# Performance work log

Hardware: AMD Instinct MI355X
Metric: run time of the kernel (lower is better)

## Reference

```python
import jax, jax.numpy as jnp
from jax import lax
import numpy as np


D_MODEL = 2048
BATCH = 4
SEQ = 2048
DEPTH = 4

GRID_W = 64
CTX_LEN = 256
F32 = jnp.float32

N_BRANCH = 4
RMS_EPS = 1e-6
CONV_DIM = 512
CONV_WIDTH = 31
LN_EPS = 1e-5
SSD_HEADS = 12
SSD_HEAD_DIM = 64
SSD_DIM = SSD_HEADS * SSD_HEAD_DIM
SSD_GROUPS = 4
SSD_STATE = 128
SSD_CONV = 5
SSD_CHUNK = 128
SSD_XBC = SSD_DIM + 2 * SSD_GROUPS * SSD_STATE
SSD_IN = SSD_DIM + SSD_XBC + 2 * SSD_HEADS
FOURIER_GROUPS = 4
FOURIER_GROUP_DIM = 128
FOURIER_DIM = FOURIER_GROUPS * FOURIER_GROUP_DIM
RWKV_HEADS = 8
RWKV_HEAD_DIM = 64
RWKV_DIM = RWKV_HEADS * RWKV_HEAD_DIM
DECAY_LORA = 64
ICL_LORA = 64
GATE_LORA = 128
GN_EPS = 64e-5
RWKV_IN = 3 * RWKV_DIM + 2 * DECAY_LORA + ICL_LORA + GATE_LORA
RWKV_OFFSETS = [RWKV_DIM, 2 * RWKV_DIM, 3 * RWKV_DIM, 3 * RWKV_DIM + DECAY_LORA, 3 * RWKV_DIM + 2 * DECAY_LORA, 3 * RWKV_DIM + 2 * DECAY_LORA + ICL_LORA]
REC_IN = SSD_IN + RWKV_IN
IN_OFFSETS = [SSD_IN, REC_IN, REC_IN + 2 * CONV_DIM, REC_IN + 2 * CONV_DIM + FOURIER_DIM]
IN_DIM = REC_IN + 2 * CONV_DIM + FOURIER_DIM + N_BRANCH * D_MODEL
D_FF = 4 * D_MODEL


def rms_norm(v, g):
    vf = v.astype(F32)
    y = vf * lax.rsqrt(jnp.mean(vf * vf, axis=-1, keepdims=True) + RMS_EPS)
    return (y * g.astype(F32)).astype(v.dtype)


def layer_norm(v, g, b, eps):
    vf = v.astype(F32)
    mu = jnp.mean(vf, axis=-1, keepdims=True)
    var = jnp.mean(jnp.square(vf - mu), axis=-1, keepdims=True)
    return ((vf - mu) * lax.rsqrt(var + eps) * g.astype(F32) + b.astype(F32)).astype(v.dtype)


def _flip(t):
    return jnp.flip(t, axis=1)


def dwconv1d(v, w, bias):
    k, ch = w.shape
    y = lax.conv_general_dilated(v, w.astype(v.dtype)[:, None, :], (1,), [((k - 1) // 2, k // 2)],
                                 dimension_numbers=('NWC', 'WIO', 'NWC'), feature_group_count=ch)
    return y + bias.astype(v.dtype)


def token_shift(v):
    z = jnp.zeros_like(v[:, :1])
    prev = jnp.concatenate([z, v[:, :-1]], axis=1)
    nxt = jnp.concatenate([v[:, 1:], z], axis=1)
    return 0.5 * (prev + nxt) - v


def to_cols(t, rows):
    b, l, ch = t.shape
    return t.reshape(b, rows, GRID_W, ch).transpose(0, 2, 1, 3).reshape(b, l, ch)


def to_rows(t, rows):
    b, l, ch = t.shape
    return t.reshape(b, GRID_W, rows, ch).transpose(0, 2, 1, 3).reshape(b, l, ch)


def segsum(a):
    t = a.shape[-1]
    cs = jnp.cumsum(a, axis=-1)
    diff = cs[..., :, None] - cs[..., None, :]
    return jnp.where(jnp.tril(jnp.ones((t, t), dtype=bool)), diff, -jnp.inf)


def ssd_scan(xs, dt, A, Bm, Cm, h0, need_y):
    b, l, nh, p = xs.shape
    g, n = Bm.shape[2], Bm.shape[3]
    r = nh // g
    c, q = l // SSD_CHUNK, SSD_CHUNK
    xd = (xs * dt[..., None]).reshape(b, c, q, g, r, p)
    a = (dt * A).reshape(b, c, q, g, r)
    a_cs = jnp.cumsum(a, axis=2)
    Bc = Bm.reshape(b, c, q, g, n)
    decay_s = jnp.exp(a_cs[:, :, -1:] - a_cs)
    states = jnp.einsum('bcsgn,bcsgrp->bcgrpn', Bc, xd * decay_s[..., None])
    states = jnp.concatenate([h0.reshape(b, 1, g, r, p, n), states], axis=1)
    chunk_tot = jnp.pad(a_cs[:, :, -1], ((0, 0), (1, 0), (0, 0), (0, 0))).transpose(0, 2, 3, 1)
    decay_c = jnp.exp(segsum(chunk_tot))
    states = jnp.einsum('bgrzc,bcgrpn->bzgrpn', decay_c, states)
    final = states[:, -1].reshape(b, nh, p, n)
    if not need_y:
        return None, final
    Cc = Cm.reshape(b, c, q, g, n)
    L = jnp.exp(segsum(a.transpose(0, 3, 4, 1, 2)))
    CB = jnp.einsum('bclgn,bcsgn->bgcls', Cc, Bc)
    y_diag = jnp.einsum('bgrcls,bcsgrp->bclgrp', CB[:, :, None] * L, xd)
    y_off = jnp.einsum('bclgn,bcgrpn->bclgrp', Cc, states[:, :-1]) * jnp.exp(a_cs)[..., None]
    return (y_diag + y_off).reshape(b, l, nh, p), final


def ssd_branch(u, uc, ctx_out, conv_w, conv_b, A_log, dt_bias, D_skip, norm_g, w_out):
    A = -jnp.exp(A_log.astype(F32))
    dtb = dt_bias.astype(F32)
    Dsk = D_skip.astype(F32)[:, None]

    def prep(v):
        b, l, _ = v.shape
        z, xbc, dt = jnp.split(v, [SSD_DIM, SSD_DIM + SSD_XBC], axis=-1)
        xbc = jax.nn.silu(dwconv1d(xbc, conv_w, conv_b)).astype(F32)
        xs, Bm, Cm = jnp.split(xbc, [SSD_DIM, SSD_DIM + SSD_GROUPS * SSD_STATE], axis=-1)
        xs = xs.reshape(b, l, SSD_HEADS, SSD_HEAD_DIM)
        Bm = Bm.reshape(b, l, SSD_GROUPS, SSD_STATE)
        Cm = Cm.reshape(b, l, SSD_GROUPS, SSD_STATE)
        dt = jax.nn.softplus(dt.astype(F32).reshape(b, l, 2, SSD_HEADS) + dtb)
        return z, xs, Bm, Cm, dt

    def run(v, h0f, h0b, need_y):
        z, xs, Bm, Cm, dt = prep(v)
        yf, sf = ssd_scan(xs, dt[:, :, 0], A[0], Bm, Cm, h0f, need_y)
        yb, sb = ssd_scan(_flip(xs), _flip(dt[:, :, 1]), A[1], _flip(Bm), _flip(Cm), h0b, need_y)
        if not need_y:
            return None, sf, sb
        y = yf + _flip(yb) + Dsk * xs
        y = y.reshape(z.shape).astype(z.dtype) * jax.nn.silu(z)
        return rms_norm(y, norm_g) @ w_out, sf, sb

    h0 = jnp.zeros((u.shape[0], SSD_HEADS, SSD_HEAD_DIM, SSD_STATE), F32)
    yc, sf, sb = run(uc, h0, h0, ctx_out)
    y, _, _ = run(u, sf, sb, True)
    return y, yc


def rwkv7_scan(r, w, k, v, kk, ka, S0, readout):
    def step(S, inp):
        r_t, w_t, k_t, v_t, kk_t, ka_t = inp
        sa = jnp.einsum('bhvk,bhk->bhv', S, -kk_t)
        S = S * w_t[:, :, None, :] + sa[..., None] * ka_t[:, :, None, :] + v_t[..., None] * k_t[:, :, None, :]
        y = jnp.einsum('bhvk,bhk->bhv', S, r_t) if readout else None
        return S, y
    seq = tuple(jnp.moveaxis(t, 1, 0) for t in (r, w, k, v, kk, ka))
    S, ys = lax.scan(step, S0, seq)
    return (jnp.moveaxis(ys, 0, 1) if readout else None), S


def rwkv_branch(u, uc, rows, ctx_out, mu, w0, w2, a0, a2, g2, k_k, k_a, r_k, ln_g, ln_b, w_out):
    def prep(v):
        b, l, _ = v.shape
        v = v + token_shift(v) * mu
        r, k, vv, wf, wb, al, gl = jnp.split(v, RWKV_OFFSETS, axis=-1)
        heads = lambda t: t.astype(F32).reshape(b, l, RWKV_HEADS, RWKV_HEAD_DIM)

        def decay(lo, d):
            wl = -jax.nn.softplus(-(w0[d] + jnp.tanh(lo) @ w2[d])) - 0.5
            return heads(jnp.exp(-jnp.exp(wl.astype(F32))))
        a = jax.nn.sigmoid(a0 + al @ a2)
        kk = heads(k * k_k)
        kk = kk * lax.rsqrt(jnp.sum(kk * kk, axis=-1, keepdims=True) + 1e-12)
        kmod = heads(k * (1 + (a - 1) * k_a))
        g = jax.nn.sigmoid(gl) @ g2
        return heads(r), decay(wf, 0), decay(wb, 1), kmod, heads(vv), kk, kk * heads(a), g

    def run(v, S0f, S0b, need_y):
        b, l, _ = v.shape
        r, wf, wb, k, vv, kk, ka, g = prep(v)
        yf, Sf = rwkv7_scan(r, wf, k, vv, kk, ka, S0f, need_y)
        yb, Sb = rwkv7_scan(*(_flip(t) for t in (r, wb, k, vv, kk, ka)), S0b, need_y)
        if not need_y:
            return None, Sf, Sb
        y = yf + _flip(yb)
        m = jnp.mean(y, axis=-1, keepdims=True)
        var = jnp.mean(jnp.square(y - m), axis=-1, keepdims=True)
        y = ((y - m) * lax.rsqrt(var + GN_EPS)).reshape(b, l, RWKV_DIM) * ln_g + ln_b
        bonus = (jnp.sum(r * k * r_k, axis=-1, keepdims=True) * vv).reshape(b, l, RWKV_DIM)
        return ((y + bonus) * g).astype(v.dtype), Sf, Sb

    S0 = jnp.zeros((u.shape[0], RWKV_HEADS, RWKV_HEAD_DIM, RWKV_HEAD_DIM), F32)
    oc, Sf, Sb = run(uc, S0, S0, ctx_out)
    o, _, _ = run(to_cols(u, rows), Sf, Sb, True)
    y = to_rows(o, rows) @ w_out
    yc = oc @ w_out if ctx_out else None
    return y, yc


def conformer_branch(u, seg, conv_w, conv_b, ln_g, ln_b, w_out):
    b, l, _ = u.shape
    val, gate = jnp.split(u, 2, axis=-1)
    v = (val * jax.nn.sigmoid(gate)).reshape(-1, seg, CONV_DIM)
    v = dwconv1d(v, conv_w, conv_b).reshape(b, l, CONV_DIM)
    v = layer_norm(v, ln_g, ln_b, LN_EPS)
    return jax.nn.silu(v) @ w_out


def fourier_branch(u, w_out):
    b, l, _ = u.shape
    uf = u.astype(F32).reshape(b, l, FOURIER_GROUPS, FOURIER_GROUP_DIM)
    y = jnp.fft.fftn(uf, axes=(1, 3), norm='ortho').real
    return y.reshape(b, l, FOURIER_DIM).astype(u.dtype) @ w_out


def gated_merge(gate_pre, branches, w_o):
    b, l, _ = gate_pre.shape
    gates = jax.nn.sigmoid(gate_pre).reshape(b, l, N_BRANCH, D_MODEL)
    m = gates[:, :, 0] * branches[0]
    for i in range(1, N_BRANCH):
        m = m + gates[:, :, i] * branches[i]
    return m @ w_o


def hybrid_mixer(h, hc, rows, ctx_out, w_in, conv_p, ssd_p, fourier_out, rwkv_p, w_o):
    u = h @ w_in
    uc = hc @ (w_in if ctx_out else w_in[:, :REC_IN])
    u_ssd, u_rwkv, u_conv, u_fft, u_gate = jnp.split(u, IN_OFFSETS, axis=-1)
    uc_ssd, uc_rwkv = uc[..., :SSD_IN], uc[..., SSD_IN:REC_IN]
    p_ssd, pc_ssd = ssd_branch(u_ssd, uc_ssd, ctx_out, *ssd_p)
    p_rwkv, pc_rwkv = rwkv_branch(u_rwkv, uc_rwkv, rows, ctx_out, *rwkv_p)
    p_conv = conformer_branch(u_conv, GRID_W, *conv_p)
    p_fft = fourier_branch(u_fft, fourier_out)
    y = gated_merge(u_gate, (p_conv, p_ssd, p_fft, p_rwkv), w_o)
    if not ctx_out:
        return y, None
    uc_conv, uc_fft, uc_gate = uc[..., IN_OFFSETS[1]:IN_OFFSETS[2]], uc[..., IN_OFFSETS[2]:IN_OFFSETS[3]], uc[..., IN_OFFSETS[3]:]
    pc_conv = conformer_branch(uc_conv, uc_conv.shape[1], *conv_p)
    pc_fft = fourier_branch(uc_fft, fourier_out)
    yc = gated_merge(uc_gate, (pc_conv, pc_ssd, pc_fft, pc_rwkv), w_o)
    return y, yc


def sq_relu_mlp(h, w_up, w_down):
    return jnp.square(jax.nn.relu(h @ w_up)) @ w_down


def setup_inputs(seed: int = 0) -> dict:
    key = jax.random.key(seed)
    ks = iter(jax.random.split(key, 48))
    nrm = lambda shape, scale: jax.random.normal(next(ks), shape, F32) * scale
    L, D = DEPTH, D_MODEL
    x = nrm((BATCH, SEQ, D), 1.0)
    c = nrm((BATCH, D), 1.0)
    ctx = nrm((BATCH, CTX_LEN, D), 1.0)
    c_ctx = nrm((D,), 1.0)
    mod_w = nrm((L, D, 6 * D), 0.5 * D ** -0.5)
    mod_b = nrm((L, 6 * D), 0.02)
    norm_g = 1.0 + nrm((L, 4, D), 0.02)
    w_in = nrm((L, D, IN_DIM), D ** -0.5)
    conv_w = nrm((L, CONV_WIDTH, CONV_DIM), CONV_WIDTH ** -0.5)
    conv_b = nrm((L, CONV_DIM), 0.02)
    conv_ln_g = 1.0 + nrm((L, CONV_DIM), 0.02)
    conv_ln_b = nrm((L, CONV_DIM), 0.02)
    conv_out = nrm((L, CONV_DIM, D), CONV_DIM ** -0.5)
    ssd_conv_w = nrm((L, SSD_CONV, SSD_XBC), SSD_CONV ** -0.5)
    ssd_conv_b = nrm((L, SSD_XBC), 0.02)
    ssd_A_log = jnp.log(jax.random.uniform(next(ks), (L, 2, SSD_HEADS), F32, 1.0, 16.0))
    dt0 = jnp.exp(jax.random.uniform(next(ks), (L, 2, SSD_HEADS), F32, float(np.log(1e-3)), float(np.log(1e-1))))
    ssd_dt_bias = dt0 + jnp.log(-jnp.expm1(-dt0))
    ssd_D = 1.0 + nrm((L, SSD_HEADS), 0.1)
    ssd_norm_g = 1.0 + nrm((L, SSD_DIM), 0.02)
    ssd_out = nrm((L, SSD_DIM, D), SSD_DIM ** -0.5)
    fourier_out = nrm((L, FOURIER_DIM, D), FOURIER_DIM ** -0.5)
    rwkv_mu = jax.random.uniform(next(ks), (L, RWKV_IN), F32, 0.0, 1.0)
    rwkv_w0 = nrm((L, 2, RWKV_DIM), 0.5)
    rwkv_w2 = nrm((L, 2, DECAY_LORA, RWKV_DIM), 0.1 * DECAY_LORA ** -0.5)
    rwkv_a0 = nrm((L, RWKV_DIM), 0.1)
    rwkv_a2 = nrm((L, ICL_LORA, RWKV_DIM), 0.1 * ICL_LORA ** -0.5)
    rwkv_g2 = nrm((L, GATE_LORA, RWKV_DIM), GATE_LORA ** -0.5)
    rwkv_k_k = 0.85 + nrm((L, RWKV_DIM), 0.02)
    rwkv_k_a = 1.0 + nrm((L, RWKV_DIM), 0.02)
    rwkv_r_k = nrm((L, RWKV_HEADS, RWKV_HEAD_DIM), 0.1)
    rwkv_ln_g = 1.0 + nrm((L, RWKV_DIM), 0.02)
    rwkv_ln_b = nrm((L, RWKV_DIM), 0.02)
    rwkv_out = nrm((L, RWKV_DIM, D), RWKV_DIM ** -0.5)
    w_o = nrm((L, D, D), D ** -0.5)
    mlp_up = nrm((L, D, D_FF), D ** -0.5)
    mlp_down = nrm((L, D_FF, D), D_FF ** -0.5)
    return {'x': x, 'c': c, 'ctx': ctx, 'c_ctx': c_ctx, 'mod_w': mod_w, 'mod_b': mod_b,
            'norm_g': norm_g, 'w_in': w_in,
            'conv_w': conv_w, 'conv_b': conv_b, 'conv_ln_g': conv_ln_g, 'conv_ln_b': conv_ln_b, 'conv_out': conv_out,
            'ssd_conv_w': ssd_conv_w, 'ssd_conv_b': ssd_conv_b, 'ssd_A_log': ssd_A_log, 'ssd_dt_bias': ssd_dt_bias,
            'ssd_D': ssd_D, 'ssd_norm_g': ssd_norm_g, 'ssd_out': ssd_out,
            'fourier_out': fourier_out,
            'rwkv_mu': rwkv_mu, 'rwkv_w0': rwkv_w0, 'rwkv_w2': rwkv_w2, 'rwkv_a0': rwkv_a0, 'rwkv_a2': rwkv_a2,
            'rwkv_g2': rwkv_g2, 'rwkv_k_k': rwkv_k_k, 'rwkv_k_a': rwkv_k_a, 'rwkv_r_k': rwkv_r_k,
            'rwkv_ln_g': rwkv_ln_g, 'rwkv_ln_b': rwkv_ln_b, 'rwkv_out': rwkv_out,
            'w_o': w_o, 'mlp_up': mlp_up, 'mlp_down': mlp_down}


def reference(x, c, ctx, c_ctx, mod_w, mod_b, norm_g, w_in,
              conv_w, conv_b, conv_ln_g, conv_ln_b, conv_out,
              ssd_conv_w, ssd_conv_b, ssd_A_log, ssd_dt_bias, ssd_D, ssd_norm_g, ssd_out,
              fourier_out,
              rwkv_mu, rwkv_w0, rwkv_w2, rwkv_a0, rwkv_a2, rwkv_g2, rwkv_k_k, rwkv_k_a, rwkv_r_k,
              rwkv_ln_g, rwkv_ln_b, rwkv_out,
              w_o, mlp_up, mlp_down):
    rows = x.shape[1] // GRID_W
    xc = ctx
    silu_c = jax.nn.silu(c)
    silu_cc = jax.nn.silu(c_ctx)
    for i in range(DEPTH):
        last = i == DEPTH - 1
        mod = silu_c @ mod_w[i] + mod_b[i]
        modc = silu_cc @ mod_w[i] + mod_b[i]
        sh1, sc1, g1, sh2, sc2, g2 = jnp.split(mod[:, None, :], 6, axis=-1)
        csh1, csc1, cg1, csh2, csc2, cg2 = jnp.split(modc, 6, axis=-1)
        conv_p = (conv_w[i], conv_b[i], conv_ln_g[i], conv_ln_b[i], conv_out[i])
        ssd_p = (ssd_conv_w[i], ssd_conv_b[i], ssd_A_log[i], ssd_dt_bias[i], ssd_D[i], ssd_norm_g[i], ssd_out[i])
        rwkv_p = (rwkv_mu[i], rwkv_w0[i], rwkv_w2[i], rwkv_a0[i], rwkv_a2[i], rwkv_g2[i], rwkv_k_k[i],
                  rwkv_k_a[i], rwkv_r_k[i], rwkv_ln_g[i], rwkv_ln_b[i], rwkv_out[i])
        h = rms_norm(x, norm_g[i, 0]) * (1 + sc1) + sh1
        hc = rms_norm(xc, norm_g[i, 0]) * (1 + csc1) + csh1
        y, yc = hybrid_mixer(h, hc, rows, not last, w_in[i], conv_p, ssd_p, fourier_out[i], rwkv_p, w_o[i])
        x = x + g1 * rms_norm(y, norm_g[i, 1])
        h = rms_norm(x, norm_g[i, 2]) * (1 + sc2) + sh2
        x = x + g2 * rms_norm(sq_relu_mlp(h, mlp_up[i], mlp_down[i]), norm_g[i, 3])
        if not last:
            xc = xc + cg1 * rms_norm(yc, norm_g[i, 1])
            hc = rms_norm(xc, norm_g[i, 2]) * (1 + csc2) + csh2
            xc = xc + cg2 * rms_norm(sq_relu_mlp(hc, mlp_up[i], mlp_down[i]), norm_g[i, 3])
    return x
```

## Files before the change

### kernel.hip

```cpp
#include <hip/hip_runtime.h>
#include <cstdio>
#include <cstdint>
namespace pg8 {
#define PG8_LAS __attribute__((address_space(3)))
typedef unsigned short bf16_t;
typedef short bf16x8 __attribute__((ext_vector_type(8)));
typedef float f32x4 __attribute__((ext_vector_type(4)));
typedef unsigned u32x4 __attribute__((ext_vector_type(4)));
constexpr int BM = 256, BK = 64, HALF = 128, HTB = HALF * BK * 2  , STAGE_BYTES = 8 * HTB, NXCD = 8, WGM = 8;

__host__ __device__ __forceinline__ int lds_byte(int r, int c) { const int st = (r >> 4) * 2 + (c >> 5), rr = r & 15, cc = c & 31, ob = rr * 64 + cc * 2; return st * 1024 + (ob ^ (((ob >> 9) & 1) << 5)); }
__host__ __device__ __forceinline__ void stage_rc(int b, int& R, int& C) { const int st = b / 1024, sb = b % 1024, swz = sb ^ (((sb >> 9) & 1) << 5); R = (st >> 1) * 16 + swz / 64; C = (st & 1) * 32 + (swz % 64) / 2; }
__host__ __device__ __forceinline__ int perm32(int rho) { const int n = rho >> 4, i = rho & 15; return 8 * (i >> 2) + 4 * n + (i & 3); }

struct Unit { int pm, pn, kind; };
struct Gemm { const bf16_t* A; const bf16_t* Bt; int M, N, K; };

struct StaticOrder {
    int nM, nN, nwg, G, c;
    __host__ __device__ void init(int M, int N, int G_, int c_) { nM = M / BM; nN = N / BM; nwg = nM * nN; G = G_; c = c_; }
    __host__ __device__ bool next(int i, Unit& u) const {
        const long L = (long)i * G + c; if (L >= nwg) return false;
        int wgid = (int)L; { const int q = nwg / NXCD, r = nwg % NXCD, xcd = wgid % NXCD, off = wgid / NXCD; wgid = (xcd < r ? xcd * (q + 1) : r * (q + 1) + (xcd - r) * q) + off; }
        const int nig = WGM * nN, gid = wgid / nig, fm = gid * WGM, gsz = (nM - fm) < WGM ? (nM - fm) : WGM;
        u.pm = fm + ((wgid % nig) % gsz); u.pn = (wgid % nig) / gsz; return true;
    }
    __device__ __forceinline__ void a_ready(const Unit&) const {}
    __device__ __forceinline__ void done(const Unit&) const {}
};
typedef float f32x2n __attribute__((ext_vector_type(2))); typedef __bf16 bf16x2n __attribute__((ext_vector_type(2)));
__device__ __forceinline__ unsigned cvt_pk_bf16(float lo, float hi) { const bf16x2n r = __builtin_convertvector((f32x2n){lo, hi}, bf16x2n); return __builtin_bit_cast(unsigned, r); }
typedef float f32x2 __attribute__((ext_vector_type(2)));
template <class Epi, class Sched, bool ALIGN_EPI = false, bool SP2 = false>
__device__ __forceinline__ void gemm_phase(PG8_LAS unsigned char* lds, const int ldk  , const Sched& S, const Epi& E, const int wave_id) {
    unsigned z_ = 0u; asm volatile("" : "+v"(z_)); const int lane_ = (int)__builtin_amdgcn_mbcnt_hi(~0u, __builtin_amdgcn_mbcnt_lo(~0u, z_)); int wid_ = wave_id; asm volatile("" : "+s"(wid_)); const int wid = wid_, lane = lane_, tid = wid * 64 + lane, wr = wid >> 2, wc = wid & 3, fr = lane & 15, fq = lane >> 4;
    const int K = ldk; int nt;
    unsigned voffA[2], voffB[2];
#pragma unroll
    for (int i = 0; i < 2; ++i) { int R, C; stage_rc(tid * 16 + i * 8192, R, C); const int Rb = Epi::PERM ? ((R & ~31) + perm32(R & 31)) : R;
        voffA[i] = (unsigned)(R * K + C) * 2u; voffB[i] = (unsigned)(Rb * K + C) * 2u; }
    const size_t kstep = (size_t)(BK * 2);
    const size_t hstep = (size_t)HALF * K * 2;
    const unsigned ldsw = (unsigned)wid * 1024u;
    const int aoff = lds_byte(wr * 64 + fr, fq * 8), boff = lds_byte(wc * 32 + fr, fq * 8);
#define PG8_SA(b, h) (((b) * 2 + (h)) * HTB)
#define PG8_SB(b, h) ((4 + (b) * 2 + (h)) * HTB)
#define PG8_STAGE(bufoff, gbase, voff) do { _Pragma("unroll") for (int _i = 0; _i < 2; ++_i) \
        __builtin_amdgcn_global_load_lds((const unsigned*)((const char*)(gbase) + (voff)[_i]), (PG8_LAS unsigned*)(lds + (bufoff) + ldsw + _i * 8192), 16, 0, 0); } while (0)
#define PG8_LDA(dst, b, h) do { _Pragma("unroll") for (int m = 0; m < 4; ++m) _Pragma("unroll") for (int k = 0; k < 2; ++k) dst[m][k] = *(const PG8_LAS bf16x8*)(lds + PG8_SA(b, h) + aoff + m * 2048 + k * 1024); } while (0)
#define PG8_LDB(dst, b, h) do { _Pragma("unroll") for (int n = 0; n < 2; ++n) _Pragma("unroll") for (int k = 0; k < 2; ++k) dst[n][k] = *(const PG8_LAS bf16x8*)(lds + PG8_SB(b, h) + boff + n * 2048 + k * 1024); } while (0)
#define PG8_MMA(ai, bj, At, Bt) do { __builtin_amdgcn_s_setprio(1); _Pragma("unroll") for (int m = 0; m < 4; ++m) _Pragma("unroll") for (int n = 0; n < 2; ++n) _Pragma("unroll") for (int k = 0; k < 2; ++k) \
        acc[ai][bj][m][n] = __builtin_amdgcn_mfma_f32_16x16x32_bf16(Bt[n][k], At[m][k], acc[ai][bj][m][n], 0, 0, 0); __builtin_amdgcn_s_setprio(0); } while (0)
#define PG8_WAIT_V(n) asm volatile("s_waitcnt vmcnt(" #n ")" ::: "memory")
#define PG8_WAIT_L(n) asm volatile("s_waitcnt lgkmcnt(" #n ")" ::: "memory")
#define PG8_BAR __builtin_amdgcn_s_barrier()
#define PG8_SCHED __builtin_amdgcn_sched_barrier(0)
    Unit cur, nxt; int ui = 0;
    if (!S.next(0, cur)) return;
    f32x4 acc[2][2][4][2];
#pragma unroll
    for (int a = 0; a < 2; ++a)
#pragma unroll
        for (int b = 0; b < 2; ++b)
#pragma unroll
            for (int m = 0; m < 4; ++m)
#pragma unroll
                for (int n = 0; n < 2; ++n) acc[a][b][m][n] = (f32x4){0.f, 0.f, 0.f, 0.f};
    bf16x8 At[4][2], B0[2][2], B1[2][2];
    const char* cA = S.abase(cur); const char* cB = S.bbase(cur); nt = S.nt(cur);
    S.a_ready(cur);
    if constexpr (SP2) {
        PG8_STAGE(PG8_SB(0, 0), cB, voffB); PG8_STAGE(PG8_SB(0, 1), cB + hstep, voffB); PG8_STAGE(PG8_SA(0, 0), cA, voffA); PG8_STAGE(PG8_SA(0, 1), cA + hstep, voffA);
        if (wr == 1) PG8_BAR;
        PG8_WAIT_V(2); PG8_BAR;
        PG8_STAGE(PG8_SB(1, 0), cB + kstep, voffB); PG8_STAGE(PG8_SA(1, 0), cA + kstep, voffA); PG8_STAGE(PG8_SB(1, 1), cB + hstep + kstep, voffB);
        PG8_WAIT_V(6); PG8_BAR;
    } else {
        PG8_STAGE(PG8_SB(0, 0), cB, voffB); PG8_STAGE(PG8_SA(0, 0), cA, voffA); PG8_STAGE(PG8_SB(0, 1), cB + hstep, voffB); PG8_STAGE(PG8_SA(0, 1), cA + hstep, voffA);
        if (wr == 1) PG8_BAR;
        PG8_WAIT_V(4); PG8_BAR;
        PG8_STAGE(PG8_SB(1, 0), cB + kstep, voffB); PG8_STAGE(PG8_SA(1, 0), cA + kstep, voffA); PG8_STAGE(PG8_SB(1, 1), cB + hstep + kstep, voffB);
        PG8_WAIT_V(6); PG8_BAR;
    }
    for (;;) {
        const bool has_next = S.next(ui + 1, nxt);
        const char* nA = has_next ? S.abase(nxt) : cA; const char* nB = has_next ? S.bbase(nxt) : cB;
        for (int t = 0; t < nt; t += 2) {
            const bool last = (t == nt - 2);
            const char* a1 = cA + (size_t)(t + 1) * kstep;
            const char* a2 = last ? nA : cA + (size_t)(t + 2) * kstep; const char* b2 = last ? nB : cB + (size_t)(t + 2) * kstep;
            const char* a3 = a2 + kstep; const char* b3 = b2 + kstep;
            if (last && has_next) S.a_ready(nxt);
            if constexpr (Epi::HOOK) E.khook(acc, cur, t, wr, wc, fr, fq);
            if constexpr (SP2) {
            PG8_LDB(B0, 0, 0); PG8_LDB(B1, 0, 1); PG8_SCHED; PG8_LDA(At, 0, 0); PG8_STAGE(PG8_SA(1, 1), a1 + hstep, voffA);
            PG8_WAIT_V(8); PG8_WAIT_L(0); PG8_BAR; PG8_MMA(0, 0, At, B0); PG8_MMA(0, 1, At, B1); PG8_BAR; PG8_SCHED;
            PG8_LDA(At, 0, 1); PG8_STAGE(PG8_SB(0, 0), b2, voffB); PG8_STAGE(PG8_SB(0, 1), b2 + hstep, voffB); PG8_STAGE(PG8_SA(0, 0), a2, voffA);
            PG8_WAIT_V(8); PG8_WAIT_L(0); PG8_BAR; PG8_MMA(1, 0, At, B0); PG8_MMA(1, 1, At, B1); PG8_BAR; PG8_SCHED;
            PG8_LDB(B0, 1, 0); PG8_LDB(B1, 1, 1); PG8_SCHED; PG8_LDA(At, 1, 0); PG8_STAGE(PG8_SA(0, 1), a2 + hstep, voffA);
            PG8_WAIT_V(8); PG8_WAIT_L(0); PG8_BAR; PG8_MMA(0, 0, At, B0); PG8_MMA(0, 1, At, B1); PG8_BAR; PG8_SCHED;
            PG8_LDA(At, 1, 1); PG8_STAGE(PG8_SB(1, 0), b3, voffB); PG8_STAGE(PG8_SB(1, 1), b3 + hstep, voffB); PG8_STAGE(PG8_SA(1, 0), a3, voffA);
            PG8_WAIT_V(8); PG8_WAIT_L(0); PG8_BAR; PG8_MMA(1, 0, At, B0); PG8_MMA(1, 1, At, B1); PG8_BAR; PG8_SCHED;
            } else {
            PG8_LDB(B0, 0, 0); PG8_SCHED; PG8_LDA(At, 0, 0); PG8_STAGE(PG8_SA(1, 1), a1 + hstep, voffA);
            PG8_WAIT_L(8); PG8_BAR; PG8_WAIT_L(0); PG8_MMA(0, 0, At, B0); PG8_BAR; PG8_SCHED;
            PG8_LDB(B1, 0, 1); PG8_STAGE(PG8_SB(0, 0), b2, voffB);
            PG8_BAR; PG8_WAIT_L(0); PG8_MMA(0, 1, At, B1); PG8_BAR;
            PG8_LDA(At, 0, 1); PG8_STAGE(PG8_SA(0, 0), a2, voffA);
            PG8_BAR; PG8_WAIT_L(0); PG8_MMA(1, 0, At, B0); PG8_BAR; PG8_SCHED;
            PG8_STAGE(PG8_SB(0, 1), b2 + hstep, voffB);
            PG8_WAIT_V(6); PG8_BAR; PG8_MMA(1, 1, At, B1); PG8_BAR;
            PG8_LDB(B0, 1, 0); PG8_SCHED; PG8_LDA(At, 1, 0); PG8_STAGE(PG8_SA(0, 1), a2 + hstep, voffA);
            PG8_WAIT_L(8); PG8_BAR; PG8_WAIT_L(0); PG8_MMA(0, 0, At, B0); PG8_BAR; PG8_SCHED;
            PG8_LDB(B1, 1, 1); PG8_STAGE(PG8_SB(1, 0), b3, voffB);
            PG8_BAR; PG8_WAIT_L(0); PG8_MMA(0, 1, At, B1); PG8_BAR;
            PG8_LDA(At, 1, 1); PG8_STAGE(PG8_SA(1, 0), a3, voffA);
            PG8_BAR; PG8_WAIT_L(0); PG8_MMA(1, 0, At, B0); PG8_BAR; PG8_SCHED;
            PG8_STAGE(PG8_SB(1, 1), b3 + hstep, voffB);
            PG8_WAIT_V(6); PG8_BAR; PG8_MMA(1, 1, At, B1); PG8_BAR;
            }
        }
        if constexpr (ALIGN_EPI) { if (wr == 0) PG8_BAR; }
        if constexpr (!Epi::AFTER_DRAIN) { E(acc, cur, wr, wc, fr, fq); S.done(cur); }
        if (!has_next) break;
#pragma unroll
        for (int a = 0; a < 2; ++a)
#pragma unroll
            for (int b = 0; b < 2; ++b)
#pragma unroll
                for (int m = 0; m < 4; ++m)
#pragma unroll
                    for (int n = 0; n < 2; ++n) acc[a][b][m][n] = (f32x4){0.f, 0.f, 0.f, 0.f};
        cur = nxt; cA = nA; cB = nB; ++ui; nt = S.nt(cur);
        if constexpr (ALIGN_EPI) { if (wr == 1) PG8_BAR; }
    }
    PG8_WAIT_V(0);
    if constexpr (!ALIGN_EPI) { if (wr == 0) PG8_BAR; }
    PG8_BAR;
    if constexpr (Epi::AFTER_DRAIN) { E.fused(acc, cur, wr, wc, fr, fq, lds, wid, lane); S.done(cur); }
#undef PG8_SA
#undef PG8_SB
#undef PG8_STAGE
#undef PG8_LDA
#undef PG8_LDB
#undef PG8_MMA
#undef PG8_WAIT_V
#undef PG8_WAIT_L
#undef PG8_BAR
#undef PG8_SCHED
}
}

namespace pg8 {
__device__ __forceinline__ float sigm(float x) { return __builtin_amdgcn_rcpf(1.f + __expf(-x)); }
__device__ __forceinline__ f32x4 sigm4(f32x4 v) { return (f32x4){sigm(v[0]), sigm(v[1]), sigm(v[2]), sigm(v[3])}; }
__device__ __forceinline__ u32x4 pack8(f32x4 v0, f32x4 v1) { u32x4 w; w.x = cvt_pk_bf16(v0[0], v0[1]); w.y = cvt_pk_bf16(v0[2], v0[3]); w.z = cvt_pk_bf16(v1[0], v1[1]); w.w = cvt_pk_bf16(v1[2], v1[3]); return w; }
__device__ __forceinline__ float bflo(unsigned u) { return __uint_as_float(u << 16); }
__device__ __forceinline__ float bfhi(unsigned u) { return __uint_as_float(u & 0xffff0000u); }


struct TileMap {
    int nM, nN, nwg;
    __device__ __forceinline__ void init(int nM_, int nN_) { nM = nM_; nN = nN_; nwg = nM_ * nN_; }
    __device__ __forceinline__ void map(int L, int& pm, int& pn) const {
        int wgid = L; { const int q = nwg / NXCD, r = nwg % NXCD, xcd = wgid % NXCD, off = wgid / NXCD; wgid = (xcd < r ? xcd * (q + 1) : r * (q + 1) + (xcd - r) * q) + off; }
        const int nig = WGM * nN, gid = wgid / nig, fm = gid * WGM, gsz = (nM - fm) < WGM ? (nM - fm) : WGM;
        pm = fm + ((wgid % nig) % gsz); pn = (wgid % nig) / gsz;
    }
};
struct Sched2 {
    const char *A0, *B0, *A1, *B1; size_t tstep; int ntk; TileMap t0, t1; int G, c;
    int pn_off0 = 0, first = 0, limit = 0x7fffffff;
    __device__ __forceinline__ bool next(int i, Unit& u) const { const int L = first + i * G + c;
        if (L >= limit) return false;
        if (L < t0.nwg) { t0.map(L, u.pm, u.pn); u.pn += pn_off0; u.kind = 0; return true; }
        if (L - t0.nwg < t1.nwg) { t1.map(L - t0.nwg, u.pm, u.pn); u.kind = 1; return true; }
        return false; }
    __device__ __forceinline__ const char* abase(const Unit& u) const { return (u.kind ? A1 : A0) + (size_t)u.pm * tstep; }
    __device__ __forceinline__ const char* bbase(const Unit& u) const { return (u.kind ? B1 : B0) + (size_t)u.pn * tstep; }
    __device__ __forceinline__ int nt(const Unit&) const { return ntk; }
    __device__ __forceinline__ void a_ready(const Unit&) const {}
    __device__ __forceinline__ void done(const Unit&) const {}
};
struct SchedSplit {
    const char *A, *B; size_t tstep; int ntk; TileMap tm; int nctx, G, c;
    __device__ __forceinline__ bool next(int i, Unit& u) const { const int L = i * G + c;
        if (L < 256) { tm.map(L, u.pm, u.pn); u.kind = 0; return true; }
        const int e = L - 256; if (e < nctx) { const int tile = e & 31; u.pm = 32 + (tile >> 3); u.pn = tile & 7; u.kind = 1 + (e >> 5); return true; }
        return false; }
    __device__ __forceinline__ const char* abase(const Unit& u) const { return A + (size_t)u.pm * tstep + (u.kind ? (size_t)(u.kind - 1) * (ntk / 8) * 128 : 0); }
    __device__ __forceinline__ const char* bbase(const Unit& u) const { return B + (size_t)u.pn * tstep + (u.kind ? (size_t)(u.kind - 1) * (ntk / 8) * 128 : 0); }
    __device__ __forceinline__ int nt(const Unit& u) const { return u.kind ? ntk / 8 : ntk; }
    __device__ __forceinline__ void a_ready(const Unit&) const {}
    __device__ __forceinline__ void done(const Unit&) const {}
};
struct EpiInproj {
    static constexpr bool PERM = true, AFTER_DRAIN = false, HOOK = false;
    bf16_t* U; float* MISC; int ldu;
    __device__ __forceinline__ void operator()(const f32x4 (&acc)[2][2][4][2], const Unit& u, int wr, int wc, int fr, int fq) const {
        const int row0 = u.pm * BM + wr * 64 + fr, cl = wc * 32 + 8 * fq;
        if (u.pn == 16 || u.pn == 17) {
#pragma unroll
            for (int ai = 0; ai < 2; ++ai)
#pragma unroll
                for (int m = 0; m < 4; ++m) { float* rowp = MISC + (size_t)(row0 + ai * HALF + m * 16) * 512 + (u.pn - 16) * BM + cl;
#pragma unroll
                    for (int bj = 0; bj < 2; ++bj) { *(f32x4*)(rowp + bj * HALF) = acc[ai][bj][m][0]; *(f32x4*)(rowp + bj * HALF + 4) = acc[ai][bj][m][1]; } }
        } else {
            const bool sg = u.pn >= 22;
#pragma unroll
            for (int ai = 0; ai < 2; ++ai)
#pragma unroll
                for (int m = 0; m < 4; ++m) { bf16_t* rowp = U + (size_t)(row0 + ai * HALF + m * 16) * ldu + u.pn * BM + cl;
#pragma unroll
                    for (int bj = 0; bj < 2; ++bj) { f32x4 v0 = acc[ai][bj][m][0], v1 = acc[ai][bj][m][1];
                        if (sg) { v0 = sigm4(v0); v1 = sigm4(v1); }
                        *(u32x4*)(rowp + bj * HALF) = pack8(v0, v1); } }
        }
    }
};
struct EpiBf {
    static constexpr bool PERM = true, AFTER_DRAIN = false, HOOK = false;
    int kind; bf16_t* O0; bf16_t* O1;
    __device__ __forceinline__ void operator()(const f32x4 (&acc)[2][2][4][2], const Unit& u, int wr, int wc, int fr, int fq) const {
        bf16_t* base; size_t pitch;
        if (kind == 0) {
            const int half = u.pm >> 1, chb = (u.pm & 1) * 256;
            if (u.pn < 32) { const int b = u.pn >> 3, l0 = (u.pn & 7) * 256; pitch = 4096; base = O0 + ((size_t)(b * 512 + chb) * 2 + half) * 2048 + l0; }
            else { const int b = u.pn - 32; pitch = 512; base = O1 + ((size_t)(b * 512 + chb) * 2 + half) * 256; }
        } else if (kind == 1) { const int b = u.pn >> 1; pitch = 2304; base = O0 + (size_t)(b * 2048 + u.pm * 256) * 2304 + 1280 + (u.pn & 1) * 256; }
        else if (kind == 2) { const int b = u.pn >> 1; pitch = 2304; base = O0 + (size_t)(8192 + b * 256) * 2304 + 1280 + (u.pn & 1) * 256; }
        else { pitch = 8192; base = O0 + (size_t)(u.pm * 256) * 8192 + u.pn * 256; }
        const int r0 = wr * 64 + fr, cl = wc * 32 + 8 * fq;
#pragma unroll
        for (int ai = 0; ai < 2; ++ai)
#pragma unroll
            for (int m = 0; m < 4; ++m) { bf16_t* rowp = base + (size_t)(r0 + ai * HALF + m * 16) * pitch + cl;
#pragma unroll
                for (int bj = 0; bj < 2; ++bj) { f32x4 v0 = acc[ai][bj][m][0], v1 = acc[ai][bj][m][1];
                    if (kind == 3) { v0 = __builtin_elementwise_max(v0, (f32x4){0.f, 0.f, 0.f, 0.f}); v1 = __builtin_elementwise_max(v1, (f32x4){0.f, 0.f, 0.f, 0.f}); v0 = v0 * v0; v1 = v1 * v1; }
                    *(u32x4*)(rowp + bj * HALF) = pack8(v0, v1); } }
    }
};
struct EpiChain {
    static constexpr bool PERM = true, AFTER_DRAIN = false, HOOK = true;
    const bf16_t* G; int ldg; bf16_t* Mo;
    __device__ __forceinline__ void khook(f32x4 (&acc)[2][2][4][2], const Unit& u, int t, int wr, int wc, int fr, int fq) const {
        if (t != 8 && t != 20 && t != 28) return;
        const int i = (t == 8) ? 0 : (t == 20 ? 1 : 2);
        int row0 = u.pm * BM + wr * 64 + fr; const int col0 = u.pn * BM + wc * 32 + 8 * fq + i * 2048;
        asm volatile("" : "+v"(row0));
#pragma unroll
        for (int ai = 0; ai < 2; ++ai) {
            u32x4 gv[4][2], hv[4][2];
#pragma unroll
            for (int m = 0; m < 4; ++m) { const bf16_t* gp = G + (size_t)(row0 + ai * HALF + m * 16) * ldg + col0;
#pragma unroll
                for (int bj = 0; bj < 2; ++bj) { gv[m][bj] = *(const u32x4*)(gp + bj * HALF); hv[m][bj] = *(const u32x4*)(gp + bj * HALF + 2048); } }
            asm volatile("" ::: "memory");
#pragma unroll
            for (int m = 0; m < 4; ++m)
#pragma unroll
                for (int bj = 0; bj < 2; ++bj) { const u32x4 g = gv[m][bj], h = hv[m][bj];
                    const unsigned gw[4] = {g.x, g.y, g.z, g.w}, hw[4] = {h.x, h.y, h.z, h.w};
#pragma unroll
                    for (int e2 = 0; e2 < 4; ++e2) { const float r0 = fmaxf(bflo(gw[e2]), 1e-6f) * __builtin_amdgcn_rcpf(fmaxf(bflo(hw[e2]), 1e-6f)), r1 = fmaxf(bfhi(gw[e2]), 1e-6f) * __builtin_amdgcn_rcpf(fmaxf(bfhi(hw[e2]), 1e-6f));
                        acc[ai][bj][m][e2 >> 1][(e2 & 1) * 2] *= r0; acc[ai][bj][m][e2 >> 1][(e2 & 1) * 2 + 1] *= r1; } }
            asm volatile("" ::: "memory");
        }
    }
    __device__ __forceinline__ void operator()(const f32x4 (&acc)[2][2][4][2], const Unit& u, int wr, int wc, int fr, int fq) const {
        const int row0 = u.pm * BM + wr * 64 + fr, col0 = u.pn * BM + wc * 32 + 8 * fq;
#pragma unroll
        for (int ai = 0; ai < 2; ++ai) {
            u32x4 gv[4][2];
#pragma unroll
            for (int m = 0; m < 4; ++m)
#pragma unroll
                for (int bj = 0; bj < 2; ++bj) gv[m][bj] = *(const u32x4*)(G + (size_t)(row0 + ai * HALF + m * 16) * ldg + col0 + bj * HALF + 3 * 2048);
            asm volatile("" ::: "memory");
#pragma unroll
            for (int m = 0; m < 4; ++m) { const size_t row = (size_t)(row0 + ai * HALF + m * 16);
#pragma unroll
                for (int bj = 0; bj < 2; ++bj) { const int col = col0 + bj * HALF; const u32x4 g = gv[m][bj];
                    const f32x4 v0 = acc[ai][bj][m][0] * (f32x4){fmaxf(bflo(g.x), 1e-6f), fmaxf(bfhi(g.x), 1e-6f), fmaxf(bflo(g.y), 1e-6f), fmaxf(bfhi(g.y), 1e-6f)};
                    const f32x4 v1 = acc[ai][bj][m][1] * (f32x4){fmaxf(bflo(g.z), 1e-6f), fmaxf(bfhi(g.z), 1e-6f), fmaxf(bflo(g.w), 1e-6f), fmaxf(bfhi(g.w), 1e-6f)};
                    *(u32x4*)(Mo + row * 2048 + col) = pack8(v0, v1); } }
        }
    }
};
struct EpiF32 {
    static constexpr bool PERM = true, AFTER_DRAIN = false, HOOK = false;
    bf16_t* C; float* YC;
    __device__ __forceinline__ void operator()(const f32x4 (&acc)[2][2][4][2], const Unit& u, int wr, int wc, int fr, int fq) const {
        const int row0 = u.pm * BM + wr * 64 + fr, col0 = u.pn * BM + wc * 32 + 8 * fq;
        if (u.kind == 0) {
#pragma unroll
            for (int ai = 0; ai < 2; ++ai)
#pragma unroll
                for (int m = 0; m < 4; ++m) { bf16_t* rowp = C + (size_t)(row0 + ai * HALF + m * 16) * 2048 + col0;
#pragma unroll
                    for (int bj = 0; bj < 2; ++bj) *(u32x4*)(rowp + bj * HALF) = pack8(acc[ai][bj][m][0], acc[ai][bj][m][1]); }
        } else {
            float* base = YC + (size_t)(u.kind - 1) * 1024 * 2048 + (size_t)(row0 - 8192) * 2048 + col0;
#pragma unroll
            for (int ai = 0; ai < 2; ++ai)
#pragma unroll
                for (int m = 0; m < 4; ++m) { float* rowp = base + (size_t)(ai * HALF + m * 16) * 2048;
#pragma unroll
                    for (int bj = 0; bj < 2; ++bj) { *(f32x4*)(rowp + bj * HALF) = acc[ai][bj][m][0]; *(f32x4*)(rowp + bj * HALF + 4) = acc[ai][bj][m][1]; } }
        }
    }
};
struct EpiIn2 {
    static constexpr bool PERM = true, AFTER_DRAIN = false, HOOK = false;
    EpiInproj e0; EpiBf e1;
    __device__ __forceinline__ void operator()(const f32x4 (&acc)[2][2][4][2], const Unit& u, int wr, int wc, int fr, int fq) const { if (u.kind == 0) e0(acc, u, wr, wc, fr, fq); else e1(acc, u, wr, wc, fr, fq); }
};
}

#define GAS __attribute__((address_space(1)))
#define LAS __attribute__((address_space(3)))
typedef unsigned short bf16;
typedef unsigned v4u __attribute__((ext_vector_type(4)));
typedef unsigned v2u __attribute__((ext_vector_type(2)));
typedef float f32x4 __attribute__((ext_vector_type(4)));
typedef float f32x2 __attribute__((ext_vector_type(2)));
constexpr int NWAVES = 8, NTHR = 512;
constexpr int DM = 2048, NBATCH = 4, LSEQ = 2048, LCTX = 256, DEPTH = 4;
constexpr int TLAT = NBATCH * LSEQ, TCTX = NBATCH * LCTX, TT = TLAT + TCTX;
constexpr int IN_DIM = 14168, DFF = 8192;
constexpr int NU = 13824;
constexpr int UZ = 0, UXBC = 768, URKV = 2560, UMISC = 4096, UCONV = 4608, UGATE = 5632;
constexpr int S_RKV = 2584, S_DT = 2560, S_WF = 4120, S_CONV = 4440, S_FFT = 5464, S_GATE = 5976;
constexpr int RJ = LCTX + LSEQ;
enum { I_X = 0, I_C, I_CTX, I_CCTX, I_MODW, I_MODB, I_NORMG, I_WIN, I_CONVW, I_CONVB, I_CLNG, I_CLNB, I_CONVOUT, I_SCW, I_SCB, I_SALOG, I_SDTB, I_SD, I_SNG, I_SOUT,
       I_FOUT, I_RMU, I_RW0, I_RW2, I_RA0, I_RA2, I_RG2, I_RKK, I_RKA, I_RRK, I_RLNG, I_RLNB, I_ROUT, I_WO, I_UP, I_DOWN, N_IN };
constexpr size_t MiB = 1u << 20;
constexpr size_t OFF_CTL = 0, CTL_BYTES = 1 * MiB;
constexpr size_t OFF_MODV = 1 * MiB;
constexpr size_t OFF_DFTL = 2 * MiB;
constexpr size_t OFF_DFTC = 18 * MiB;
constexpr size_t OFF_W = 20 * MiB, W_LAYER = 139 * MiB;
constexpr size_t WO_IN = 0, WO_FFT = 54 * MiB, WO_CAT = 58 * MiB  , WO_O = 67 * MiB, WO_UP = 75 * MiB, WO_DN = 107 * MiB;
constexpr size_t OFF_X = 576 * MiB;
constexpr size_t OFF_H = 648 * MiB;
constexpr size_t OFF_U = 684 * MiB;
constexpr size_t OFF_HB = OFF_U;
constexpr size_t OFF_MISC = 927 * MiB;
constexpr size_t OFF_VTL = 945 * MiB;
constexpr size_t OFF_VTC = 961 * MiB;
constexpr size_t OFF_ACAT = 963 * MiB;
constexpr int AC_CONV = 0, AC_SSD = 512, AC_FFT = 1280, AC_RWKV = 1792, ACW = 2304;
constexpr size_t OFF_XBC = 1004 * MiB;
constexpr size_t OFF_DTA = 1036 * MiB;
constexpr size_t OFF_YSSD = 1038 * MiB;
constexpr size_t OFF_RW = 1092 * MiB, RW_ARR = 18 * MiB;
constexpr size_t OFF_RCH = OFF_RW;
constexpr size_t OFF_RSC = 1254 * MiB;
constexpr size_t OFF_YRW = 1255 * MiB;
constexpr size_t OFF_MBUF = 1291 * MiB;
constexpr size_t OFF_M = 1363 * MiB;
constexpr size_t OFF_Y = 1399 * MiB;
constexpr size_t OFF_WLT = 1471 * MiB;
constexpr size_t OFF_YC = 1473 * MiB;
constexpr size_t WS_END = 1537 * MiB;
constexpr int CW_Q = 8192;
constexpr int CW_BAR = 4096;
constexpr int RING_BYTES = 131072, MISC_OFF = RING_BYTES + 320, LDS_BYTES = 147456;

__device__ __forceinline__ float bf2f(unsigned short b) { return __uint_as_float((unsigned)b << 16); }
__device__ __forceinline__ float bflo(unsigned u) { return __uint_as_float(u << 16); }
__device__ __forceinline__ float bfhi(unsigned u) { return __uint_as_float(u & 0xffff0000u); }
__device__ __forceinline__ unsigned f2bf(float f) { unsigned u = __builtin_bit_cast(unsigned, f); return (u + 0x7fffu + ((u >> 16) & 1u)) >> 16; }
typedef __bf16 bf16x2_t __attribute__((ext_vector_type(2)));
__device__ __forceinline__ unsigned pk2(float lo, float hi) { const bf16x2_t r = __builtin_convertvector((f32x2){lo, hi}, bf16x2_t); return __builtin_bit_cast(unsigned, r); }
__device__ __forceinline__ float sigmoidf_(float x) { return __builtin_amdgcn_rcpf(1.f + __expf(-x)); }
__device__ __forceinline__ float siluf_(float x) { return x * __builtin_amdgcn_rcpf(1.f + __expf(-x)); }
__device__ __forceinline__ float softplusf_(float x) { return fmaxf(x, 0.f) + __logf(1.f + __expf(-fabsf(x))); }
__device__ __forceinline__ bf16 bf1(float x) { return (bf16)(pk2(x, x) & 0xffffu); }
template <int CTRL> __device__ __forceinline__ float dpp_add(float x) { return x + __int_as_float(__builtin_amdgcn_update_dpp(0, __float_as_int(x), CTRL, 0xf, 0xf, true)); }
__device__ __forceinline__ float sum8(float x) { x = dpp_add<0xB1>(x); x = dpp_add<0x4E>(x); x = dpp_add<0x141>(x); return x; }
__device__ __forceinline__ float row16_sum(float x) { x = sum8(x); x = dpp_add<0x140>(x); return x; }
__device__ __forceinline__ float wave_sum(float v) {
    const float r = row16_sum(v);
    return (__int_as_float(__builtin_amdgcn_readlane(__float_as_int(r), 0)) + __int_as_float(__builtin_amdgcn_readlane(__float_as_int(r), 16))) +
           (__int_as_float(__builtin_amdgcn_readlane(__float_as_int(r), 32)) + __int_as_float(__builtin_amdgcn_readlane(__float_as_int(r), 48)));
}
#define LDS_WAIT() asm volatile("s_waitcnt lgkmcnt(0)" ::: "memory")

struct Args { const float* in[N_IN]; float* out; unsigned char* ws; int ph_lo, ph_hi; };
typedef const __attribute__((address_space(4))) Args* KArgs;
__device__ __forceinline__ KArgs kargs() { KArgs p = (KArgs)__builtin_amdgcn_kernarg_segment_ptr(); asm volatile("" : "+s"(p)); return p; }
#define PH_IDS unsigned z_ = 0u; asm volatile("" : "+v"(z_)); const int lane_ = (int)__builtin_amdgcn_mbcnt_hi(~0u, __builtin_amdgcn_mbcnt_lo(~0u, z_)); int wv_ = wave0; asm volatile("" : "+s"(wv_)); const int lane = lane_, wave = wv_, tid = wv_ * 64 + lane_; (void)lane; (void)wave; (void)tid;

__device__ __forceinline__ int inmap(int n) {
    if (n < 2560) return n;
    if (n < 4096) return S_RKV + (n - 2560);
    if (n < 4608) { const int m = n - 4096; if (m < 24) return S_DT + m; if (m < 64) return -1; if (m < 384) return S_WF + (m - 64); return -1; }
    if (n < 5632) return S_CONV + (n - 4608);
    return S_GATE + (n - 5632);
}
__device__ __forceinline__ int rwkv_tok(int b, int j) { if (j < LCTX) return TLAT + b * LCTX + j; const int s = j - LCTX; return b * LSEQ + (s & 31) * 64 + (s >> 5); }

__device__ __forceinline__ void transpose_item(const float* W, int ldw, int Nsrc, bf16* WT, int k0, int n0, bool mapped, LAS float* scr, int lane, int koff = 0) {
    const int n4 = (lane & 7) * 4; const int sc = mapped ? inmap(n0 + n4) : (n0 + n4);
    f32x4 v[8];
#pragma unroll
    for (int i = 0; i < 8; ++i) { const int kk = 8 * i + (lane >> 3); v[i] = (sc >= 0) ? *(const f32x4*)(W + (size_t)(k0 + kk) * Nsrc + sc) : (f32x4){0.f, 0.f, 0.f, 0.f}; }
#pragma unroll
    for (int i = 0; i < 8; ++i) { const int kk = 8 * i + (lane >> 3); LAS float* d = scr + kk * 33 + n4; d[0] = v[i].x; d[1] = v[i].y; d[2] = v[i].z; d[3] = v[i].w; }
    LDS_WAIT();
    const int c = lane & 7;
#pragma unroll
    for (int j = 0; j < 4; ++j) { const int n = (lane >> 3) + 8 * j; const LAS float* s = scr + (8 * c) * 33 + n;
        v4u o; o.x = pk2(s[0 * 33], s[1 * 33]); o.y = pk2(s[2 * 33], s[3 * 33]); o.z = pk2(s[4 * 33], s[5 * 33]); o.w = pk2(s[6 * 33], s[7 * 33]);
        *(v4u*)(WT + (size_t)(n0 + n) * ldw + koff + k0 + 8 * c) = o; }
    LDS_WAIT();
}
constexpr int IT_IN = 32 * (NU / 32), IT_CO = 8 * 64, IT_SO = 12 * 64, IT_FO = 8 * 64, IT_RO = 8 * 64, IT_O = 32 * 64, IT_UP = 32 * 256, IT_DN = 128 * 64;
constexpr int IT_LAYER = IT_IN + IT_CO + IT_SO + IT_FO + IT_RO + IT_O + IT_UP + IT_DN;

__device__ __forceinline__ void p0_prologue(KArgs a, LAS unsigned char* lds, int bid, int G, const int wave0) {
    PH_IDS
    unsigned char* ws = a->ws;
    {
        LAS float* sc = (LAS float*)lds;
        LAS float* part = (LAS float*)(lds + 40960);
        for (int i = tid; i < 5 * DM; i += NTHR) { const float v = (i < 4 * DM) ? a->in[I_C][i] : a->in[I_CCTX][i - 4 * DM]; sc[i] = siluf_(v); }
        __syncthreads();
        float* MODV = (float*)(ws + OFF_MODV);
        for (int it = bid; it < DEPTH * 192; it += G) {
            const int l = it / 192, j = (it % 192) * 64 + lane;
            const float* wp = a->in[I_MODW] + (size_t)l * DM * 12288 + (size_t)(wave * 256) * 12288 + j;
            float acc[5] = {0.f, 0.f, 0.f, 0.f, 0.f};
#pragma unroll 1
            for (int k0 = 0; k0 < 256; k0 += 32) { float w[32];
#pragma unroll
                for (int k = 0; k < 32; ++k) w[k] = wp[(size_t)(k0 + k) * 12288];
#pragma unroll
                for (int k = 0; k < 32; ++k)
#pragma unroll
                    for (int r = 0; r < 5; ++r) acc[r] += sc[r * DM + wave * 256 + k0 + k] * w[k]; }
#pragma unroll
            for (int r = 0; r < 5; ++r) part[(wave * 5 + r) * 64 + lane] = acc[r];
            __syncthreads();
            if (tid < 320) { const int r = tid >> 6, jj = tid & 63; float s = 0.f;
#pragma unroll
                for (int w = 0; w < 8; ++w) s += part[(w * 5 + r) * 64 + jj];
                const int jo = (it % 192) * 64 + jj; MODV[((size_t)l * 5 + r) * 12288 + jo] = s + a->in[I_MODB][l * 12288 + jo]; }
            __syncthreads();
        }
    }
    {
        LAS float* wt = (LAS float*)lds;
        LAS float* ctab = (LAS float*)(lds + 32768);
        LAS float* scr = (LAS float*)(lds + 32768 + 512 + wave * 8448);
        __syncthreads();
        if (tid < 128) ctab[tid] = cospif((float)tid * (1.f / 64.f));
        for (int it = bid; it < DEPTH * 32 * 4; it += G) {
            const int l = it / 128, kb = (it % 128) / 4, g = it % 4, k0 = kb * 64;
            __syncthreads();
            for (int i = tid; i < 64 * 32; i += NTHR) { const int kk = i >> 5, c4 = i & 31;
                *(LAS f32x4*)(wt + kk * 128 + c4 * 4) = *(const f32x4*)(a->in[I_WIN] + ((size_t)l * DM + k0 + kk) * IN_DIM + S_FFT + g * 128 + c4 * 4); }
            __syncthreads();
            const int half = wave >> 2, cp = (wave & 3) * 32 + (lane & 31), n0 = half * 512 + g * 128 + (wave & 3) * 32;
#pragma unroll 1
            for (int i = 0; i < 32; ++i) { const int kk = 2 * i + (lane >> 5); float s = 0.f;
#pragma unroll 8
                for (int c = 0; c < 128; ++c) s += wt[kk * 128 + c] * ctab[(c * cp - 32 * half) & 127];
                scr[kk * 33 + (lane & 31)] = s; }
            LDS_WAIT();
            bf16* WT = (bf16*)(ws + OFF_W + (size_t)l * W_LAYER + WO_FFT);
            const int c = lane & 7;
#pragma unroll
            for (int j = 0; j < 4; ++j) { const int n = (lane >> 3) + 8 * j; const LAS float* s = scr + (8 * c) * 33 + n;
                v4u o; o.x = pk2(s[0 * 33], s[1 * 33]); o.y = pk2(s[2 * 33], s[3 * 33]); o.z = pk2(s[4 * 33], s[5 * 33]); o.w = pk2(s[6 * 33], s[7 * 33]);
                *(v4u*)(WT + (size_t)(n0 + n) * DM + k0 + 8 * c) = o; }
            LDS_WAIT();
        }
        __syncthreads();
    }
    const int gw = bid * NWAVES + wave, NGW = G * NWAVES;
    {
        LAS float* scr = (LAS float*)(lds + wave * 8448);
        for (int it = gw; it < DEPTH * IT_LAYER; it += NGW) {
            const int l = it / IT_LAYER; int r = it % IT_LAYER; unsigned char* wl = ws + OFF_W + (size_t)l * W_LAYER;
            if (r < IT_IN) { const int kb = r / (NU / 32), nb = r % (NU / 32); transpose_item(a->in[I_WIN] + (size_t)l * DM * IN_DIM, DM, IN_DIM, (bf16*)(wl + WO_IN), kb * 64, nb * 32, true, scr, lane); continue; } r -= IT_IN;
            if (r < IT_CO) { transpose_item(a->in[I_CONVOUT] + (size_t)l * 512 * DM, ACW, DM, (bf16*)(wl + WO_CAT), (r / 64) * 64, (r % 64) * 32, false, scr, lane, AC_CONV); continue; } r -= IT_CO;
            if (r < IT_SO) { transpose_item(a->in[I_SOUT] + (size_t)l * 768 * DM, ACW, DM, (bf16*)(wl + WO_CAT), (r / 64) * 64, (r % 64) * 32, false, scr, lane, AC_SSD); continue; } r -= IT_SO;
            if (r < IT_FO) { transpose_item(a->in[I_FOUT] + (size_t)l * 512 * DM, ACW, DM, (bf16*)(wl + WO_CAT), (r / 64) * 64, (r % 64) * 32, false, scr, lane, AC_FFT); continue; } r -= IT_FO;
            if (r < IT_RO) { transpose_item(a->in[I_ROUT] + (size_t)l * 512 * DM, ACW, DM, (bf16*)(wl + WO_CAT), (r / 64) * 64, (r % 64) * 32, false, scr, lane, AC_RWKV); continue; } r -= IT_RO;
            if (r < IT_O) { transpose_item(a->in[I_WO] + (size_t)l * DM * DM, DM, DM, (bf16*)(wl + WO_O), (r / 64) * 64, (r % 64) * 32, false, scr, lane); continue; } r -= IT_O;
            if (r < IT_UP) { transpose_item(a->in[I_UP] + (size_t)l * DM * DFF, DM, DFF, (bf16*)(wl + WO_UP), (r / 256) * 64, (r % 256) * 32, false, scr, lane); continue; } r -= IT_UP;
            transpose_item(a->in[I_DOWN] + (size_t)l * DFF * DM, DFF, DM, (bf16*)(wl + WO_DN), (r / 64) * 64, (r % 64) * 32, false, scr, lane);
        }
    }
    {
        const int gt = bid * NTHR + tid, NGT = G * NTHR;
        bf16* FL = (bf16*)(ws + OFF_DFTL); bf16* FC = (bf16*)(ws + OFF_DFTC);
        { bf16* WLT = (bf16*)(ws + OFF_WLT);
          for (int i = gt; i < DEPTH * 512 * 320; i += NGT) { const int l = i / (512 * 320), c = (i / 320) % 512, j = i % 320; float v;
              if (j < 64) v = a->in[I_RW2][((size_t)(l * 2 + 0) * 64 + j) * 512 + c]; else if (j < 128) v = a->in[I_RW2][((size_t)(l * 2 + 1) * 64 + (j - 64)) * 512 + c];
              else if (j < 192) v = a->in[I_RA2][((size_t)l * 64 + (j - 128)) * 512 + c]; else v = a->in[I_RG2][((size_t)l * 128 + (j - 192)) * 512 + c];
              WLT[i] = (bf16)f2bf(v); } }
        for (int i = gt; i < 2048 * 512; i += NGT) { const int lp = i >> 9, k8 = (i & 511) * 8; unsigned o[4];
#pragma unroll
            for (int e = 0; e < 4; ++e) { float v[2];
#pragma unroll
                for (int q = 0; q < 2; ++q) { const int k = k8 + 2 * e + q; const int m = (lp * (k & 2047)) & 2047; float sn, cs; sincospif((float)m * (1.f / 1024.f), &sn, &cs); v[q] = (k < 2048 ? cs : -sn) * (1.f / 512.f); }
                o[e] = pk2(v[0], v[1]); }
            *(v4u*)(FL + (size_t)lp * 4096 + k8) = (v4u){o[0], o[1], o[2], o[3]}; }
        for (int i = gt; i < 256 * 64; i += NGT) { const int lp = i >> 6, k8 = (i & 63) * 8; unsigned o[4];
#pragma unroll
            for (int e = 0; e < 4; ++e) { float v[2];
#pragma unroll
                for (int q = 0; q < 2; ++q) { const int k = k8 + 2 * e + q; const int m = (lp * (k & 255)) & 255; float sn, cs; sincospif((float)m * (1.f / 128.f), &sn, &cs); v[q] = (k < 256 ? cs : -sn) * 0.005524271728f; }
                o[e] = pk2(v[0], v[1]); }
            *(v4u*)(FC + (size_t)lp * 512 + k8) = (v4u){o[0], o[1], o[2], o[3]}; }
        f32x4* X4 = (f32x4*)(ws + OFF_X); const f32x4* x4 = (const f32x4*)a->in[I_X]; const f32x4* c4 = (const f32x4*)a->in[I_CTX];
        for (int i = gt; i < TT * (DM / 4); i += NGT) X4[i] = (i < TLAT * (DM / 4)) ? x4[i] : c4[i - TLAT * (DM / 4)];
    }
}

__device__ __forceinline__ void norm_phase(KArgs a, int mode, const float* gY, const float* gH, const float* modY  , const float* modH  ,
                                           int bid, int G, const int wave0, int nrows, bool split = false  , bool dry = false  ) {
    PH_IDS
    unsigned char* ws = a->ws; const int gw = bid * NWAVES + wave, NGW = G * NWAVES;
    const float* X = (const float*)(ws + OFF_X); const bf16* Y = (const bf16*)(ws + OFF_Y); bf16* H = (bf16*)(ws + (dry ? WS_END + 80 * MiB : OFF_H)); float* Xw = (float*)(ws + (dry ? WS_END : OFF_X));
    for (int row = gw; row < nrows; row += NGW) {
        const int mr = row < TLAT ? (row >> 11) : 4;
        f32x4 x[8];
        const f32x4* xr = (const f32x4*)(X + (size_t)row * DM) + lane;
#pragma unroll
        for (int j = 0; j < 8; ++j) x[j] = xr[64 * j];
        if (mode != 0) {
            const v2u* yr = (const v2u*)(Y + (size_t)row * DM) + lane; f32x4 y[8]; float ss = 0.f;
            if (split && row >= TLAT) { const f32x4* yc = (const f32x4*)((const float*)(ws + OFF_YC) + (size_t)(row - TLAT) * DM) + lane;
#pragma unroll
                for (int j = 0; j < 8; ++j) { f32x4 t = yc[64 * j];
#pragma unroll
                    for (int sl = 1; sl < 8; ++sl) t += yc[(size_t)sl * 1024 * 512 + 64 * j];
                    y[j] = t; } }
            else {
#pragma unroll
                for (int j = 0; j < 8; ++j) { const v2u t = yr[64 * j]; y[j] = (f32x4){bflo(t.x), bfhi(t.x), bflo(t.y), bfhi(t.y)}; } }
#pragma unroll
            for (int j = 0; j < 8; ++j) { ss += (y[j].x * y[j].x + y[j].y * y[j].y) + (y[j].z * y[j].z + y[j].w * y[j].w); }
            const float r = rsqrtf(wave_sum(ss) * (1.f / DM) + 1e-6f);
            const f32x4* gp = (const f32x4*)gY + lane; const f32x4* gt = (const f32x4*)(modY + (size_t)mr * 12288) + lane;
#pragma unroll
            for (int j = 0; j < 8; ++j) x[j] += gt[64 * j] * (y[j] * r * gp[64 * j]);
            if (mode == 1) { f32x4* xw = (f32x4*)(Xw + (size_t)row * DM) + lane;
#pragma unroll
                for (int j = 0; j < 8; ++j) xw[64 * j] = x[j]; }
            else { f32x4* ow = (f32x4*)(a->out + (size_t)row * DM) + lane;
#pragma unroll
                for (int j = 0; j < 8; ++j) ow[64 * j] = x[j]; }
        }
        if (mode != 2) {
            float ss = 0.f;
#pragma unroll
            for (int j = 0; j < 8; ++j) ss += (x[j].x * x[j].x + x[j].y * x[j].y) + (x[j].z * x[j].z + x[j].w * x[j].w);
            const float r = rsqrtf(wave_sum(ss) * (1.f / DM) + 1e-6f);
            const f32x4* gp = (const f32x4*)gH + lane; const f32x4* sh = (const f32x4*)(modH + (size_t)mr * 12288) + lane; const f32x4* sc = sh + 512;
            v2u* hw = (v2u*)(H + (size_t)row * DM) + lane;
#pragma unroll
            for (int j = 0; j < 8; ++j) { const f32x4 h = (x[j] * r * gp[64 * j]) * (sc[64 * j] + 1.f) + sh[64 * j]; hw[64 * j] = (v2u){pk2(h.x, h.y), pk2(h.z, h.w)}; }
        }
    }
}
#define XB_TMO      128
#define XB_XCNT(j)  (256  + 64 * (j))
#define XB_XSUB(j)  (1280 + 64 * (j))
#define XB_XGEN(j)  (2304 + 64 * (j))
#define XB_TOP      3328
#define XB_TOPGEN   3392
#define XCD_BAR_WORDS 3456
#define XB_SPIN_CAP (1u << 18)

__device__ __forceinline__ unsigned xb_ld(unsigned* p)              { return __hip_atomic_load(p, __ATOMIC_RELAXED, __HIP_MEMORY_SCOPE_AGENT); }
__device__ __forceinline__ unsigned xb_add(unsigned* p, unsigned v) { return __hip_atomic_fetch_add(p, v, __ATOMIC_RELAXED, __HIP_MEMORY_SCOPE_AGENT); }
__device__ __forceinline__ unsigned xb_xcc_id() { return (unsigned)__builtin_amdgcn_s_getreg((3 << 11) | 20) & 0xFu; }
#define XB_SPIN(cond, bar) do { unsigned _sp = 0; while (cond) { __builtin_amdgcn_s_sleep(1); \
    if ((++_sp & 255u) == 0u) { if (xb_ld(&(bar)[XB_TMO])) break; if (_sp > XB_SPIN_CAP) { atomicAdd(&(bar)[XB_TMO], 1u); break; } } } } while (0)

struct XcdBarrier {
    unsigned* bar; unsigned x; int wv;
    volatile LAS unsigned* st;
};

__device__ __forceinline__ bool xb_t0(int wv) { unsigned z_ = 0u; asm volatile("" : "+v"(z_)); return wv == 0 && __builtin_amdgcn_mbcnt_hi(~0u, __builtin_amdgcn_mbcnt_lo(~0u, z_)) == 0u; }
__device__ __forceinline__ XcdBarrier xcd_barrier_post(unsigned* bar, volatile LAS unsigned* st, int wv) {
    XcdBarrier b; b.bar = bar; b.x = xb_xcc_id(); b.st = st; b.wv = wv;
    if (xb_t0(wv)) (void)xb_add(&bar[XB_XCNT(b.x)], 1u);
    return b;
}
__device__ __forceinline__ void xcd_barrier_complete(unsigned* bar, unsigned x, unsigned& nloc, unsigned& nx) {
    const unsigned G = gridDim.x * gridDim.y * gridDim.z;
    unsigned sum, cnt, mine, sp = 0u;
    for (;;) {
        sum = 0u; cnt = 0u; mine = 0u;
#pragma unroll
        for (unsigned j = 0; j < 16; ++j) { const unsigned c = xb_ld(&bar[XB_XCNT(j)]); sum += c; cnt += (c > 0u) ? 1u : 0u; mine = (j == x) ? c : mine; }
        if (sum == G) break;
        __builtin_amdgcn_s_sleep(1);
        if ((++sp & 255u) == 0u) { if (xb_ld(&bar[XB_TMO])) break; if (sp > XB_SPIN_CAP) { atomicAdd(&bar[XB_TMO], 1u); break; } }
    }
    nloc = mine > 0u ? mine : 1u; nx = cnt > 0u ? cnt : 1u;
}

__device__ __forceinline__ void xcd_barrier(const XcdBarrier& b) {
    asm volatile("s_waitcnt vmcnt(0)" ::: "memory");
    __syncthreads();
    if (xb_t0(b.wv)) {
        unsigned* bar = b.bar;
        __builtin_amdgcn_s_waitcnt(0);
        unsigned nloc = b.st[0], nx = b.st[1];
        if (nloc == 0u) { xcd_barrier_complete(bar, b.x, nloc, nx); b.st[0] = nloc; b.st[1] = nx; }
        const unsigned old = xb_add(&bar[XB_XSUB(b.x)], 1u);
        const unsigned gen = old / nloc;
        if (old + 1u == (gen + 1u) * nloc) {
            __builtin_amdgcn_fence(__ATOMIC_RELEASE, "agent");
            asm volatile("s_waitcnt vmcnt(0)" ::: "memory");
            const unsigned og = xb_add(&bar[XB_TOP], 1u);
            const unsigned tg = og / nx;
            if (og + 1u == (tg + 1u) * nx) xb_add(&bar[XB_TOPGEN], 1u);
            else XB_SPIN(xb_ld(&bar[XB_TOPGEN]) == tg, bar);
            __builtin_amdgcn_fence(__ATOMIC_ACQUIRE, "agent");
            xb_add(&bar[XB_XGEN(b.x)], 1u);
            asm volatile("s_waitcnt vmcnt(0)" ::: "memory");
        } else {
            XB_SPIN(xb_ld(&bar[XB_XGEN(b.x)]) == gen, bar);
            __builtin_amdgcn_fence(__ATOMIC_ACQUIRE, "agent");
            asm volatile("s_waitcnt vmcnt(0)" ::: "memory");
        }
    }
    __syncthreads();
}

constexpr int RCH_NT = 0, RCH_RT = 2048, RCH_KST = 4096, RCH_TT = 4608, RCH_ART = 5120, RCH_KRT = 5632, RCH_VM = 6144, RCH_APT = 8192, RCH_KPT = 10240, RCH_GC = 12288, RCH_BYTES = 12544;

typedef short bf16x8 __attribute__((ext_vector_type(8)));
constexpr int RP_PITCH = 516, ACT_PITCH = 328;
__device__ __forceinline__ void rwkv_prep_item(KArgs a, int l, int item, LAS unsigned char* lds, int tid, int lane, int wave) {
    unsigned char* ws = a->ws;
    const bf16* U = (const bf16*)(ws + OFF_U); const float* MISC = (const float*)(ws + OFF_MISC);
    const int b = item / 144, j0 = (item % 144) * 16; const bool isctx = j0 < LCTX;
    LAS float* RP = (LAS float*)lds;
    LAS float* KP = RP + 16 * RP_PITCH; LAS float* VP = KP + 16 * RP_PITCH;
    LAS bf16* ACT = (LAS bf16*)(lds + 3 * 16 * RP_PITCH * 4);
    const float* mu = a->in[I_RMU] + l * 1856;
    bf16x8 wfr[10][4];
    { const bf16* WLT = (const bf16*)(ws + OFF_WLT) + (size_t)l * 512 * 320 + (size_t)(64 * wave + (lane & 15)) * 320 + (lane >> 4) * 8;
#pragma unroll
      for (int ks = 0; ks < 10; ++ks)
#pragma unroll
          for (int nt = 0; nt < 4; ++nt) wfr[ks][nt] = *(const bf16x8*)(WLT + (size_t)nt * 16 * 320 + ks * 32); }
#pragma unroll
    for (int it_ = 0; it_ < 6; ++it_) { const int idx = tid + it_ * NTHR; const int i = idx / 192, c8 = idx % 192, jj = j0 + i;
        const bool hp = isctx ? (jj - 1 >= 0) : (jj - 1 >= LCTX), hn = isctx ? (jj + 1 < LCTX) : (jj + 1 < RJ);
        const v4u c = *(const v4u*)(U + (size_t)rwkv_tok(b, jj) * NU + URKV + c8 * 8);
        v4u p = (v4u){0u, 0u, 0u, 0u}, n = p;
        if (hp) p = *(const v4u*)(U + (size_t)rwkv_tok(b, jj - 1) * NU + URKV + c8 * 8);
        if (hn) n = *(const v4u*)(U + (size_t)rwkv_tok(b, jj + 1) * NU + URKV + c8 * 8);
        const f32x4 m0 = *(const f32x4*)(mu + c8 * 8), m1 = *(const f32x4*)(mu + c8 * 8 + 4);
        f32x4 x0 = (f32x4){bflo(c.x), bfhi(c.x), bflo(c.y), bfhi(c.y)}, x1 = (f32x4){bflo(c.z), bfhi(c.z), bflo(c.w), bfhi(c.w)};
        const f32x4 s0 = (f32x4){bflo(p.x) + bflo(n.x), bfhi(p.x) + bfhi(n.x), bflo(p.y) + bflo(n.y), bfhi(p.y) + bfhi(n.y)}, s1 = (f32x4){bflo(p.z) + bflo(n.z), bfhi(p.z) + bfhi(n.z), bflo(p.w) + bflo(n.w), bfhi(p.w) + bfhi(n.w)};
        x0 = x0 + (0.5f * s0 - x0) * m0; x1 = x1 + (0.5f * s1 - x1) * m1;
        const int ch = c8 * 8, reg = ch >> 9; LAS float* dst = (reg == 0 ? RP : (reg == 1 ? KP : VP)) + i * RP_PITCH + (ch & 511);
        *(LAS f32x4*)dst = x0; *(LAS f32x4*)(dst + 4) = x1; }
#pragma unroll
    for (int it_ = 0; it_ < 3; ++it_) { const int idx = tid + it_ * NTHR; if (idx >= 16 * 80) break; const int i = idx / 80, c4 = idx % 80, jj = j0 + i;
        const bool hp = isctx ? (jj - 1 >= 0) : (jj - 1 >= LCTX), hn = isctx ? (jj + 1 < LCTX) : (jj + 1 < RJ);
        f32x4 x = *(const f32x4*)(MISC + (size_t)rwkv_tok(b, jj) * 512 + 64 + c4 * 4); f32x4 p = (f32x4){0.f, 0.f, 0.f, 0.f}, n = p;
        if (hp) p = *(const f32x4*)(MISC + (size_t)rwkv_tok(b, jj - 1) * 512 + 64 + c4 * 4);
        if (hn) n = *(const f32x4*)(MISC + (size_t)rwkv_tok(b, jj + 1) * 512 + 64 + c4 * 4);
        x = x + (0.5f * (p + n) - x) * *(const f32x4*)(mu + 1536 + c4 * 4);
        const int m = c4 * 4;
        if (m < 128) x = (f32x4){tanhf(x.x), tanhf(x.y), tanhf(x.z), tanhf(x.w)}; else if (m >= 192) x = (f32x4){sigmoidf_(x.x), sigmoidf_(x.y), sigmoidf_(x.z), sigmoidf_(x.w)};
        *(LAS v2u*)(ACT + i * ACT_PITCH + m) = (v2u){pk2(x.x, x.y), pk2(x.z, x.w)}; }
    __syncthreads();
    const int fr = lane & 15, fq = lane >> 4, h = wave;
    f32x4 acc[4][4];
#pragma unroll
    for (int o = 0; o < 4; ++o)
#pragma unroll
        for (int nt = 0; nt < 4; ++nt) acc[o][nt] = (f32x4){0.f, 0.f, 0.f, 0.f};
    {
#pragma unroll
        for (int ks = 0; ks < 10; ++ks) { const int o = ks < 2 ? 0 : (ks < 4 ? 1 : (ks < 6 ? 2 : 3));
            const bf16x8 af = *(const LAS bf16x8*)(ACT + fr * ACT_PITCH + ks * 32 + fq * 8);
#pragma unroll
            for (int nt = 0; nt < 4; ++nt) acc[o][nt] = __builtin_amdgcn_mfma_f32_16x16x32_bf16(af, wfr[ks][nt], acc[o][nt], 0, 0, 0); }
    }
    float* RW = (float*)(ws + OFF_RW); constexpr size_t AS = RW_ARR / 4; float* RSC = (float*)(ws + OFF_RSC);
    float w0f[4], w0b[4], a0c[4], kkc[4], kac[4], rkc[4];
#pragma unroll
    for (int nt = 0; nt < 4; ++nt) { const int c = 64 * wave + 16 * nt + fr; w0f[nt] = a->in[I_RW0][(l * 2 + 0) * 512 + c]; w0b[nt] = a->in[I_RW0][(l * 2 + 1) * 512 + c]; a0c[nt] = a->in[I_RA0][l * 512 + c];
        kkc[nt] = a->in[I_RKK][l * 512 + c]; kac[nt] = a->in[I_RKA][l * 512 + c]; rkc[nt] = a->in[I_RRK][l * 512 + c]; }
    float Wd[2][4][4], Rr[4][4], Km[4][4], Nn[4][4], Ka[4][4], Vv[4][4];
#pragma unroll
    for (int i = 0; i < 4; ++i) { const int tok = 4 * fq + i; const size_t R = (size_t)b * RJ + j0 + tok;
        float k[4], av[4], kkv[4]; float ss = 0.f;
#pragma unroll
        for (int nt = 0; nt < 4; ++nt) { const int c = 64 * wave + 16 * nt + fr; Rr[i][nt] = RP[tok * RP_PITCH + c]; k[nt] = KP[tok * RP_PITCH + c]; Vv[i][nt] = VP[tok * RP_PITCH + c];
            av[nt] = sigmoidf_(a0c[nt] + acc[2][nt][i]); kkv[nt] = k[nt] * kkc[nt]; ss += kkv[nt] * kkv[nt]; }
        const float rn = rsqrtf(row16_sum(ss) + 1e-12f);
        float bon = 0.f;
#pragma unroll
        for (int nt = 0; nt < 4; ++nt) { const int c = 64 * wave + 16 * nt + fr;
            Wd[0][i][nt] = __expf(-__expf(-softplusf_(-(w0f[nt] + acc[0][nt][i])) - 0.5f)); Wd[1][i][nt] = __expf(-__expf(-softplusf_(-(w0b[nt] + acc[1][nt][i])) - 0.5f));
            const float kk = kkv[nt] * rn; Km[i][nt] = k[nt] * (1.f + (av[nt] - 1.f) * kac[nt]); Ka[i][nt] = kk * av[nt]; Nn[i][nt] = -kk;
            bon += Rr[i][nt] * Km[i][nt] * rkc[nt];
            float* o = RW + R * 512 + c; o[7 * AS] = Vv[i][nt]; o[8 * AS] = acc[3][nt][i]; }
        bon = row16_sum(bon);
        if (fr == 0) RSC[(size_t)2 * TT * 8 + R * 8 + h] = bon;
    }
    __syncthreads();
    LAS unsigned char* wl_ = lds + wave * 14336;
    LAS bf16* NTl = (LAS bf16*)wl_; LAS bf16* RTl = NTl + 16 * 68; LAS bf16* ATl = RTl + 16 * 68; LAS bf16* KTl = ATl + 16 * 68;
    LAS float* ASl = (LAS float*)(wl_ + 8704);
    LAS float* TTl = (LAS float*)(wl_ + 11264);
    typedef short bf16x4 __attribute__((ext_vector_type(4)));
#pragma unroll
    for (int d = 0; d < 2; ++d) {
        const int cidx = d ? (isctx ? (240 - j0) / 16 : (2544 - j0) / 16) : j0 / 16;
        unsigned char* img = ws + OFF_RCH + ((size_t)((b * 2 + d) * 8 + h) * 144 + cidx) * RCH_BYTES;
        const int laneD = d ? ((3 - fq) * 16 + fr) : lane;
#pragma unroll
        for (int nt = 0; nt < 4; ++nt) {
            float gam[4], gpv[4], G, E;
            if (d == 0) { gam[0] = Wd[0][0][nt]; gam[1] = gam[0] * Wd[0][1][nt]; gam[2] = gam[1] * Wd[0][2][nt]; gam[3] = gam[2] * Wd[0][3][nt]; G = gam[3];
                const float g1 = __int_as_float(__builtin_amdgcn_ds_bpermute((lane - 16) << 2, __float_as_int(G))), g2 = __int_as_float(__builtin_amdgcn_ds_bpermute((lane - 32) << 2, __float_as_int(G))), g3 = __int_as_float(__builtin_amdgcn_ds_bpermute((lane - 48) << 2, __float_as_int(G)));
                E = (fq >= 1 ? g1 : 1.f) * (fq >= 2 ? g2 : 1.f) * (fq >= 3 ? g3 : 1.f);
                gpv[0] = E; gpv[1] = E * gam[0]; gpv[2] = E * gam[1]; gpv[3] = E * gam[2];
#pragma unroll
                for (int i = 0; i < 4; ++i) gam[i] *= E; }
            else { gam[3] = Wd[1][3][nt]; gam[2] = gam[3] * Wd[1][2][nt]; gam[1] = gam[2] * Wd[1][1][nt]; gam[0] = gam[1] * Wd[1][0][nt]; G = gam[0];
                const float g1 = __int_as_float(__builtin_amdgcn_ds_bpermute((lane + 16) << 2, __float_as_int(G))), g2 = __int_as_float(__builtin_amdgcn_ds_bpermute((lane + 32) << 2, __float_as_int(G))), g3 = __int_as_float(__builtin_amdgcn_ds_bpermute((lane + 48) << 2, __float_as_int(G)));
                E = (fq <= 2 ? g1 : 1.f) * (fq <= 1 ? g2 : 1.f) * (fq <= 0 ? g3 : 1.f);
                gpv[3] = E; gpv[2] = E * gam[3]; gpv[1] = E * gam[2]; gpv[0] = E * gam[1];
#pragma unroll
                for (int i = 0; i < 4; ++i) gam[i] *= E; }
            float tot = G * __int_as_float(__builtin_amdgcn_ds_bpermute((lane ^ 16) << 2, __float_as_int(G)));
            tot = tot * __int_as_float(__builtin_amdgcn_ds_bpermute((lane ^ 32) << 2, __float_as_int(tot)));
            float ap[4], kp[4];
#pragma unroll
            for (int i = 0; i < 4; ++i) { const int td = d ? 15 - (4 * fq + i) : 4 * fq + i; const float ig = __builtin_amdgcn_rcpf(gam[i]);
                const float at_ = Ka[i][nt] * ig, kt_ = Km[i][nt] * ig; ap[i] = at_ * tot; kp[i] = kt_ * tot;
                NTl[td * 68 + 16 * nt + fr] = bf1(gpv[i] * Nn[i][nt]); RTl[td * 68 + 16 * nt + fr] = bf1(gam[i] * Rr[i][nt]);
                ATl[td * 68 + 16 * nt + fr] = bf1(at_); KTl[td * 68 + 16 * nt + fr] = bf1(kt_); }
            v2u pa, pk, pv;
            if (d == 0) { pa = (v2u){pk2(ap[0], ap[1]), pk2(ap[2], ap[3])}; pk = (v2u){pk2(kp[0], kp[1]), pk2(kp[2], kp[3])}; pv = (v2u){pk2(Vv[0][nt], Vv[1][nt]), pk2(Vv[2][nt], Vv[3][nt])}; }
            else { pa = (v2u){pk2(ap[3], ap[2]), pk2(ap[1], ap[0])}; pk = (v2u){pk2(kp[3], kp[2]), pk2(kp[1], kp[0])}; pv = (v2u){pk2(Vv[3][nt], Vv[2][nt]), pk2(Vv[1][nt], Vv[0][nt])}; }
            *(v2u*)(img + RCH_APT + nt * 512 + laneD * 8) = pa; *(v2u*)(img + RCH_KPT + nt * 512 + laneD * 8) = pk; *(v2u*)(img + RCH_VM + nt * 512 + laneD * 8) = pv;
            if (fq == 0) *(float*)(img + RCH_GC + (16 * nt + fr) * 4) = tot;
        }
        LDS_WAIT();
#pragma unroll
        for (int kt = 0; kt < 4; ++kt) { *(v2u*)(img + RCH_NT + kt * 512 + lane * 8) = *(const LAS v2u*)(NTl + fr * 68 + 16 * kt + 4 * fq); *(v2u*)(img + RCH_RT + kt * 512 + lane * 8) = *(const LAS v2u*)(RTl + fr * 68 + 16 * kt + 4 * fq); }
        f32x4 cAs = (f32x4){0.f, 0.f, 0.f, 0.f}, cKs = cAs, cAr = cAs, cKr = cAs;
#pragma unroll
        for (int sk = 0; sk < 4; ++sk) { const bf16x4 aA = *(const LAS bf16x4*)(ATl + fr * 68 + 16 * sk + 4 * fq), aK = *(const LAS bf16x4*)(KTl + fr * 68 + 16 * sk + 4 * fq);
            const bf16x4 bN = *(const LAS bf16x4*)(NTl + fr * 68 + 16 * sk + 4 * fq), bR = *(const LAS bf16x4*)(RTl + fr * 68 + 16 * sk + 4 * fq);
            cAs = __builtin_amdgcn_mfma_f32_16x16x16bf16_1k(aA, bN, cAs, 0, 0, 0); cKs = __builtin_amdgcn_mfma_f32_16x16x16bf16_1k(aK, bN, cKs, 0, 0, 0);
            cAr = __builtin_amdgcn_mfma_f32_16x16x16bf16_1k(aA, bR, cAr, 0, 0, 0); cKr = __builtin_amdgcn_mfma_f32_16x16x16bf16_1k(aK, bR, cKr, 0, 0, 0); }
#pragma unroll
        for (int j = 0; j < 4; ++j) { const int ii = 4 * fq + j; if (!(ii < fr)) { cAs[j] = 0.f; cKs[j] = 0.f; } if (!(ii <= fr)) { cAr[j] = 0.f; cKr[j] = 0.f; } }
        *(v2u*)(img + RCH_KST + lane * 8) = (v2u){pk2(cKs[0], cKs[1]), pk2(cKs[2], cKs[3])}; *(v2u*)(img + RCH_ART + lane * 8) = (v2u){pk2(cAr[0], cAr[1]), pk2(cAr[2], cAr[3])};
        *(v2u*)(img + RCH_KRT + lane * 8) = (v2u){pk2(cKr[0], cKr[1]), pk2(cKr[2], cKr[3])};
        *(LAS f32x4*)(ASl + (d * 16 + fr) * 20 + 4 * fq) = cAs;
        LDS_WAIT();
    }
    if (lane < 32) { const int d = lane >> 4, irow = lane & 15; float Tc[16];
#pragma unroll
        for (int t = 0; t < 16; ++t) { float x = (irow == t) ? 1.f : 0.f;
#pragma unroll
            for (int j4 = 0; j4 < (t + 3) / 4; ++j4) { const f32x4 av = *(const LAS f32x4*)(ASl + (d * 16 + t) * 20 + 4 * j4);
#pragma unroll
                for (int e = 0; e < 4; ++e) if (4 * j4 + e < t) x += Tc[4 * j4 + e] * av[e]; }
            Tc[t] = x; TTl[(d * 16 + t) * 20 + irow] = x; } }
    LDS_WAIT();
#pragma unroll
    for (int d = 0; d < 2; ++d) { const int cidx = d ? (isctx ? (240 - j0) / 16 : (2544 - j0) / 16) : j0 / 16;
        unsigned char* img = ws + OFF_RCH + ((size_t)((b * 2 + d) * 8 + h) * 144 + cidx) * RCH_BYTES;
        const f32x4 tv = *(const LAS f32x4*)(TTl + (d * 16 + fr) * 20 + 4 * fq);
        *(v2u*)(img + RCH_TT + lane * 8) = (v2u){pk2(tv[0], tv[1]), pk2(tv[2], tv[3])}; }
    __syncthreads();
}
__device__ __forceinline__ void ssd_prep_item(KArgs a, int l, int item, int tid) {
    unsigned char* ws = a->ws; const bf16* U = (const bf16*)(ws + OFF_U); const float* MISC = (const float*)(ws + OFF_MISC);
    bf16* XBC = (bf16*)(ws + OFF_XBC); float* DTA = (float*)(ws + OFF_DTA);
    const int t0 = item * 16;
    const int seq_lo = t0 < TLAT ? (t0 & ~(LSEQ - 1)) : TLAT + ((t0 - TLAT) & ~(LCTX - 1)), seq_hi = seq_lo + (t0 < TLAT ? LSEQ : LCTX);
    for (int cp = tid; cp < 896; cp += NTHR) {
        float w0[5], w1[5];
#pragma unroll
        for (int j = 0; j < 5; ++j) { const f32x2 w = *(const f32x2*)(a->in[I_SCW] + (size_t)(l * 5 + j) * 1792 + 2 * cp); w0[j] = w.x; w1[j] = w.y; }
        const f32x2 bb = *(const f32x2*)(a->in[I_SCB] + l * 1792 + 2 * cp);
        float i0[20], i1[20];
#pragma unroll
        for (int r = 0; r < 20; ++r) { const int row = t0 - 2 + r; unsigned u = 0u; if (row >= seq_lo && row < seq_hi) u = *(const unsigned*)(U + (size_t)row * NU + UXBC + 2 * cp); i0[r] = bflo(u); i1[r] = bfhi(u); }
#pragma unroll
        for (int o = 0; o < 16; ++o) { float s0 = bb.x, s1 = bb.y;
#pragma unroll
            for (int j = 0; j < 5; ++j) { s0 += w0[j] * i0[o + j]; s1 += w1[j] * i1[o + j]; }
            *(unsigned*)(XBC + (size_t)(t0 + o) * 1792 + 2 * cp) = pk2(siluf_(s0), siluf_(s1)); }
    }
    if (tid < 16 * 24) { const int o = tid / 24, q = tid % 24;
        const float dt = softplusf_(MISC[(size_t)(t0 + o) * 512 + q] + a->in[I_SDTB][l * 24 + q]); const float A = -__expf(a->in[I_SALOG][l * 24 + q]);
        DTA[(size_t)(t0 + o) * 48 + q] = dt; DTA[(size_t)(t0 + o) * 48 + 24 + q] = dt * A; }
}
__device__ __forceinline__ void conv_item(KArgs a, int l, int item, LAS unsigned char* lds, int tid, int lane, int wave) {
    unsigned char* ws = a->ws; const bf16* U = (const bf16*)(ws + OFF_U); bf16* AC = (bf16*)(ws + OFF_ACAT) + AC_CONV;
    int t0, seg_lo, seg_hi;
    if (item < 256) { t0 = item * 32; seg_lo = t0 & ~63; seg_hi = seg_lo + 64; }
    else { const int ci = item - 256; t0 = TLAT + ci * 32; seg_lo = TLAT + (ci >> 3) * LCTX; seg_hi = seg_lo + LCTX; }
    LAS bf16* inimg = (LAS bf16*)lds;
    LAS float* outimg = (LAS float*)(lds + 63488);
    for (int idx = tid; idx < 62 * 64; idx += NTHR) { const int rr = idx >> 6, c8 = idx & 63, row = t0 - 15 + rr;
        v4u o = (v4u){0u, 0u, 0u, 0u};
        if (row >= seg_lo && row < seg_hi) { const v4u va = *(const v4u*)(U + (size_t)row * NU + UCONV + c8 * 8), vg = *(const v4u*)(U + (size_t)row * NU + UCONV + 512 + c8 * 8);
            o.x = pk2(bflo(va.x) * sigmoidf_(bflo(vg.x)), bfhi(va.x) * sigmoidf_(bfhi(vg.x))); o.y = pk2(bflo(va.y) * sigmoidf_(bflo(vg.y)), bfhi(va.y) * sigmoidf_(bfhi(vg.y)));
            o.z = pk2(bflo(va.z) * sigmoidf_(bflo(vg.z)), bfhi(va.z) * sigmoidf_(bfhi(vg.z))); o.w = pk2(bflo(va.w) * sigmoidf_(bflo(vg.w)), bfhi(va.w) * sigmoidf_(bfhi(vg.w))); }
        *(LAS v4u*)(inimg + rr * 512 + c8 * 8) = o; }
    __syncthreads();
    {
        const int cp = tid & 255, th = tid >> 8;
        f32x2 w[31];
#pragma unroll
        for (int j = 0; j < 31; ++j) w[j] = *(const f32x2*)(a->in[I_CONVW] + (size_t)(l * 31 + j) * 512 + 2 * cp);
        const f32x2 bias = *(const f32x2*)(a->in[I_CONVB] + l * 512 + 2 * cp);
        f32x2 o[16];
#pragma unroll
        for (int q = 0; q < 16; ++q) o[q] = bias;
        const LAS unsigned* ip = (const LAS unsigned*)(inimg + (16 * th) * 512 + 2 * cp);
#pragma unroll
        for (int r = 0; r < 46; ++r) { const unsigned u = ip[r * 256]; const f32x2 v = (f32x2){bflo(u), bfhi(u)};
#pragma unroll
            for (int q = 0; q < 16; ++q) if (r - q >= 0 && r - q < 31) o[q] += w[r - q] * v; }
#pragma unroll
        for (int q = 0; q < 16; ++q) *(LAS f32x2*)(outimg + (16 * th + q) * 512 + 2 * cp) = o[q];
    }
    __syncthreads();
    {
        const f32x4 g0 = *(const f32x4*)(a->in[I_CLNG] + l * 512 + 8 * lane), g1 = *(const f32x4*)(a->in[I_CLNG] + l * 512 + 8 * lane + 4);
        const f32x4 b0 = *(const f32x4*)(a->in[I_CLNB] + l * 512 + 8 * lane), b1 = *(const f32x4*)(a->in[I_CLNB] + l * 512 + 8 * lane + 4);
#pragma unroll
        for (int q = 0; q < 4; ++q) { const int o = wave * 4 + q;
            f32x4 x0 = *(const LAS f32x4*)(outimg + o * 512 + 8 * lane), x1 = *(const LAS f32x4*)(outimg + o * 512 + 8 * lane + 4);
            const float mean = wave_sum((x0.x + x0.y + x0.z + x0.w) + (x1.x + x1.y + x1.z + x1.w)) * (1.f / 512.f);
            x0 = x0 - mean; x1 = x1 - mean;
            const float var = wave_sum((x0.x * x0.x + x0.y * x0.y + x0.z * x0.z + x0.w * x0.w) + (x1.x * x1.x + x1.y * x1.y + x1.z * x1.z + x1.w * x1.w)) * (1.f / 512.f);
            const float rs = rsqrtf(var + 1e-5f);
            x0 = x0 * rs * g0 + b0; x1 = x1 * rs * g1 + b1;
            v4u ov; ov.x = pk2(siluf_(x0.x), siluf_(x0.y)); ov.y = pk2(siluf_(x0.z), siluf_(x0.w)); ov.z = pk2(siluf_(x1.x), siluf_(x1.y)); ov.w = pk2(siluf_(x1.z), siluf_(x1.w));
            *(v4u*)(AC + (size_t)(t0 + o) * ACW + 8 * lane) = ov; }
    }
    __syncthreads();
}

__device__ __forceinline__ int ssd_tok(int b, int dir, int pos) {
    if (pos < LCTX) return TLAT + b * LCTX + (dir ? (LCTX - 1 - pos) : pos);
    const int q = pos - LCTX; return b * LSEQ + (dir ? (LSEQ - 1 - q) : q);
}
__device__ __forceinline__ void post_phase(KArgs a, int l, int bid, int G, const int wave0) {
    PH_IDS
    unsigned char* ws = a->ws; const int gw = bid * NWAVES + wave, NGW = G * NWAVES;
    const bf16* U = (const bf16*)(ws + OFF_U); const bf16* XBC = (const bf16*)(ws + OFF_XBC);
    const float* Y0 = (const float*)(ws + OFF_YSSD); const float* Y1 = Y0 + (size_t)TT * 768; bf16* AS_ = (bf16*)(ws + OFF_ACAT) + AC_SSD;
    for (int row = gw; row < TT; row += NGW) {
        f32x4 y[3]; float ss = 0.f;
#pragma unroll
        for (int j = 0; j < 3; ++j) { const int col = 4 * lane + 256 * j; const float dsk = a->in[I_SD][l * 12 + (col >> 6)];
            const f32x4 yf = *(const f32x4*)(Y0 + (size_t)row * 768 + col), yb = *(const f32x4*)(Y1 + (size_t)row * 768 + col);
            const v2u xs = *(const v2u*)(XBC + (size_t)row * 1792 + col), z = *(const v2u*)(U + (size_t)row * NU + UZ + col);
            f32x4 v = yf + yb + dsk * (f32x4){bflo(xs.x), bfhi(xs.x), bflo(xs.y), bfhi(xs.y)};
            v = v * (f32x4){siluf_(bflo(z.x)), siluf_(bfhi(z.x)), siluf_(bflo(z.y)), siluf_(bfhi(z.y))};
            y[j] = v; ss += (v.x * v.x + v.y * v.y) + (v.z * v.z + v.w * v.w); }
        const float r = rsqrtf(wave_sum(ss) * (1.f / 768.f) + 1e-6f);
#pragma unroll
        for (int j = 0; j < 3; ++j) { const int col = 4 * lane + 256 * j; const f32x4 g = *(const f32x4*)(a->in[I_SNG] + l * 768 + col); const f32x4 o = y[j] * r * g;
            *(v2u*)(AS_ + (size_t)row * ACW + col) = (v2u){pk2(o.x, o.y), pk2(o.z, o.w)}; }
    }
    const float* RW = (const float*)(ws + OFF_RW); constexpr size_t AS = RW_ARR / 4; const float* RSC = (const float*)(ws + OFF_RSC);
    const float* R0 = (const float*)(ws + OFF_YRW); const float* R1 = R0 + (size_t)TT * 512; bf16* AR = (bf16*)(ws + OFF_ACAT) + AC_RWKV;
    for (int row = gw; row < TT; row += NGW) {
        size_t R;
        if (row < TLAT) { const int b = row >> 11, t = row & 2047, rr = t >> 6, cc = t & 63; R = (size_t)b * RJ + LCTX + cc * 32 + rr; }
        else { const int b = (row - TLAT) >> 8, jj = (row - TLAT) & 255; R = (size_t)b * RJ + jj; }
        const int c0 = 8 * lane, h = lane >> 3;
        f32x4 ya = *(const f32x4*)(R0 + R * 512 + c0) + *(const f32x4*)(R1 + R * 512 + c0), yb = *(const f32x4*)(R0 + R * 512 + c0 + 4) + *(const f32x4*)(R1 + R * 512 + c0 + 4);
        float s = (ya.x + ya.y + ya.z + ya.w) + (yb.x + yb.y + yb.z + yb.w);
        s = sum8(s);
        const float mean = s * (1.f / 64.f); ya = ya - mean; yb = yb - mean;
        float q = (ya.x * ya.x + ya.y * ya.y + ya.z * ya.z + ya.w * ya.w) + (yb.x * yb.x + yb.y * yb.y + yb.z * yb.z + yb.w * yb.w);
        q = sum8(q);
        const float rs = rsqrtf(q * (1.f / 64.f) + 64e-5f);
        const f32x4 lg0 = *(const f32x4*)(a->in[I_RLNG] + l * 512 + c0), lg1 = *(const f32x4*)(a->in[I_RLNG] + l * 512 + c0 + 4), lb0 = *(const f32x4*)(a->in[I_RLNB] + l * 512 + c0), lb1 = *(const f32x4*)(a->in[I_RLNB] + l * 512 + c0 + 4);
        const float bon = RSC[(size_t)2 * TT * 8 + R * 8 + h];
        const f32x4 v0 = *(const f32x4*)(RW + 7 * AS + R * 512 + c0), v1 = *(const f32x4*)(RW + 7 * AS + R * 512 + c0 + 4), g0 = *(const f32x4*)(RW + 8 * AS + R * 512 + c0), g1 = *(const f32x4*)(RW + 8 * AS + R * 512 + c0 + 4);
        const f32x4 o0 = (ya * rs * lg0 + lb0 + bon * v0) * g0, o1 = (yb * rs * lg1 + lb1 + bon * v1) * g1;
        *(v4u*)(AR + (size_t)row * ACW + c0) = (v4u){pk2(o0.x, o0.y), pk2(o0.z, o0.w), pk2(o1.x, o1.y), pk2(o1.z, o1.w)};
    }
}

__device__ __forceinline__ size_t rwkv_row(int b, int dir, int pos) { const int j = dir ? (pos < LCTX ? (LCTX - 1 - pos) : (RJ + LCTX - 1 - pos)) : pos; return (size_t)b * RJ + j; }
struct RchOps { v2u nt[4], rt[4], kst, tt, art, krt, vm, apt[4], kpt[4]; f32x4 gc[4]; };
__device__ __forceinline__ void rwkv_scan_chunk(KArgs a, int idx, LAS unsigned char* lds, int tid, int lane, int wave) {
    typedef short bf16x4 __attribute__((ext_vector_type(4)));
    unsigned char* ws = a->ws;
    const int b = idx >> 4, dir = (idx >> 3) & 1, h = idx & 7, fr = lane & 15, fq = lane >> 4;
    float* Yo = (float*)(ws + OFF_YRW) + (size_t)dir * TT * 512;
    const unsigned char* base = ws + OFF_RCH + (size_t)((b * 2 + dir) * 8 + h) * 144 * RCH_BYTES;
    constexpr int BLK = 4 * RCH_BYTES;
    const int lt = tid - 256;
    v4u pre[13];
    auto issue = [&](int blk) { const v4u* src = (const v4u*)(base + (size_t)blk * BLK);
#pragma unroll
        for (int i = 0; i < 13; ++i) { const int e = lt + i * 256; if (e < BLK / 16) pre[i] = src[e]; } };
    auto commit = [&](int buf) { LAS v4u* dst = (LAS v4u*)(lds + buf * BLK);
#pragma unroll
        for (int i = 0; i < 13; ++i) { const int e = lt + i * 256; if (e < BLK / 16) dst[e] = pre[i]; } };
    auto ld = [&](const LAS unsigned char* p0, int wv) { RchOps o; const LAS unsigned char* p = p0 + lane * 8;
#pragma unroll
        for (int kt = 0; kt < 4; ++kt) { o.nt[kt] = *(const LAS v2u*)(p + RCH_NT + kt * 512); o.rt[kt] = *(const LAS v2u*)(p + RCH_RT + kt * 512); o.apt[kt] = *(const LAS v2u*)(p + RCH_APT + kt * 512); o.kpt[kt] = *(const LAS v2u*)(p + RCH_KPT + kt * 512);
            o.gc[kt] = *(const LAS f32x4*)(p0 + RCH_GC + (16 * kt + 4 * fq) * 4); }
        o.kst = *(const LAS v2u*)(p + RCH_KST); o.tt = *(const LAS v2u*)(p + RCH_TT); o.art = *(const LAS v2u*)(p + RCH_ART); o.krt = *(const LAS v2u*)(p + RCH_KRT); o.vm = *(const LAS v2u*)(p + RCH_VM + wv * 512); return o; };
#define MF16(A_, B_, C_) __builtin_amdgcn_mfma_f32_16x16x16bf16_1k(__builtin_bit_cast(bf16x4, A_), __builtin_bit_cast(bf16x4, B_), C_, 0, 0, 0)
    f32x4 S[4];
#pragma unroll
    for (int kt = 0; kt < 4; ++kt) S[kt] = (f32x4){0.f, 0.f, 0.f, 0.f};
    auto step = [&](const RchOps& cur, int c) {
        v2u Sb[4];
#pragma unroll
        for (int kt = 0; kt < 4; ++kt) Sb[kt] = (v2u){pk2(S[kt][0], S[kt][1]), pk2(S[kt][2], S[kt][3])};
        f32x4 rhs = (f32x4){0.f, 0.f, 0.f, 0.f}, y = rhs;
#pragma unroll
        for (int kt = 0; kt < 4; ++kt) rhs = MF16(cur.nt[kt], Sb[kt], rhs);
        rhs = MF16(cur.kst, cur.vm, rhs);
        const v2u rb = (v2u){pk2(rhs[0], rhs[1]), pk2(rhs[2], rhs[3])};
        const f32x4 u = MF16(cur.tt, rb, ((f32x4){0.f, 0.f, 0.f, 0.f}));
        const v2u ub = (v2u){pk2(u[0], u[1]), pk2(u[2], u[3])};
#pragma unroll
        for (int kt = 0; kt < 4; ++kt) { S[kt] = S[kt] * cur.gc[kt]; S[kt] = MF16(cur.apt[kt], ub, S[kt]); S[kt] = MF16(cur.kpt[kt], cur.vm, S[kt]); }
#pragma unroll
        for (int kt = 0; kt < 4; ++kt) y = MF16(cur.rt[kt], Sb[kt], y);
        y = MF16(cur.art, ub, y); y = MF16(cur.krt, cur.vm, y);
#pragma unroll
        for (int j = 0; j < 4; ++j) { const size_t R = rwkv_row(b, dir, c * 16 + 4 * fq + j); Yo[R * 512 + h * 64 + 16 * wave + fr] = y[j]; }
    };
    if (wave >= 4) { issue(0); commit(0); }
    __syncthreads();
    for (int blk = 0; blk < 36; ++blk) {
        if (wave >= 4) { if (blk + 1 < 36) issue(blk + 1); }
        else { const LAS unsigned char* B = lds + (blk & 1) * BLK;
            RchOps o0 = ld(B, wave), o1 = ld(B + RCH_BYTES, wave);
            step(o0, blk * 4 + 0); o0 = ld(B + 2 * RCH_BYTES, wave);
            step(o1, blk * 4 + 1); o1 = ld(B + 3 * RCH_BYTES, wave);
            step(o0, blk * 4 + 2);
            step(o1, blk * 4 + 3); }
        if (wave >= 4 && blk + 1 < 36) commit((blk + 1) & 1);
        __syncthreads();
    }
#undef MF16
}

constexpr int SS_CM = 0, SS_BM = 17408, SS_BST = 34816, SS_XT = 53248, SS_MX = 62464, SS_HB = 71680, SS_CS = 89088, SS_DT = 89344;
__device__ __forceinline__ float bfe(const v4u& v, int i) { const unsigned u = (i < 2) ? v.x : (i < 4) ? v.y : (i < 6) ? v.z : v.w; return (i & 1) ? bfhi(u) : bflo(u); }
__device__ __forceinline__ unsigned short bfraw(const v4u& v, int i) { const unsigned u = (i < 2) ? v.x : (i < 4) ? v.y : (i < 6) ? v.z : v.w; return (unsigned short)((i & 1) ? (u >> 16) : (u & 0xffffu)); }
__device__ __forceinline__ void ssd_scan_fast(KArgs a, int idx, LAS unsigned char* lds, int tid, int lane, int wave) {
    unsigned char* ws = a->ws; const bf16* XBC = (const bf16*)(ws + OFF_XBC); const float* DTA = (const float*)(ws + OFF_DTA);
    const int b = idx / 24, dir = (idx % 24) / 12, h = idx % 12, g = h / 3, q = dir * 12 + h;
    float* Yo = (float*)(ws + OFF_YSSD) + (size_t)dir * TT * 768;
    LAS bf16* Cm = (LAS bf16*)(lds + SS_CM); LAS bf16* Bm = (LAS bf16*)(lds + SS_BM); LAS bf16* BsT = (LAS bf16*)(lds + SS_BST); LAS bf16* XT = (LAS bf16*)(lds + SS_XT);
    LAS bf16* Mx = (LAS bf16*)(lds + SS_MX); LAS bf16* Hb = (LAS bf16*)(lds + SS_HB); LAS float* CS = (LAS float*)(lds + SS_CS); LAS float* DTV = (LAS float*)(lds + SS_DT);
    const int fr = lane & 15, fq = lane >> 4, ss = tid & 63, sc = tid >> 6, tl = wave >> 1, wh = wave & 1;
    { unsigned z = 0u; asm volatile("" : "+v"(z)); for (int i = tid; i < 17408 / 16; i += NTHR) *(LAS v4u*)(lds + SS_HB + i * 16) = (v4u){z, z, z, z}; }
    f32x4 hacc[4];
#pragma unroll
    for (int j = 0; j < 4; ++j) hacc[j] = (f32x4){0.f, 0.f, 0.f, 0.f};
    v4u pc0, pc1, pb0, pb1, px; float pdt = 0.f, pa = 0.f;
    auto issue = [&](int ch) {
        const int tok = ssd_tok(b, dir, ch * 64 + ss); const bf16* row = XBC + (size_t)tok * 1792;
        pc0 = *(const v4u*)(row + 1280 + g * 128 + sc * 8); pc1 = *(const v4u*)(row + 1280 + g * 128 + (sc + 8) * 8);
        pb0 = *(const v4u*)(row + 768 + g * 128 + sc * 8); pb1 = *(const v4u*)(row + 768 + g * 128 + (sc + 8) * 8);
        px = *(const v4u*)(row + h * 64 + sc * 8);
        if (tid < 64) { pdt = DTA[(size_t)tok * 48 + q]; pa = DTA[(size_t)tok * 48 + 24 + q]; }
    };
    issue(0);
    for (int ch = 0; ch < RJ / 64; ++ch) {
        *(LAS v4u*)(Cm + ss * 136 + sc * 8) = pc0; *(LAS v4u*)(Cm + ss * 136 + (sc + 8) * 8) = pc1;
        *(LAS v4u*)(Bm + ss * 136 + sc * 8) = pb0; *(LAS v4u*)(Bm + ss * 136 + (sc + 8) * 8) = pb1;
#pragma unroll
        for (int i = 0; i < 8; ++i) XT[(sc * 8 + i) * 72 + ss] = bfraw(px, i);
        if (tid < 64) { float x = pa;
            x += __int_as_float(__builtin_amdgcn_update_dpp(0, __float_as_int(x), 0x111, 0xf, 0xf, false)); x += __int_as_float(__builtin_amdgcn_update_dpp(0, __float_as_int(x), 0x112, 0xf, 0xf, false));
            x += __int_as_float(__builtin_amdgcn_update_dpp(0, __float_as_int(x), 0x114, 0xf, 0xf, false)); x += __int_as_float(__builtin_amdgcn_update_dpp(0, __float_as_int(x), 0x118, 0xf, 0xf, false));
            x += __int_as_float(__builtin_amdgcn_update_dpp(0, __float_as_int(x), 0x142, 0xa, 0xf, false)); x += __int_as_float(__builtin_amdgcn_update_dpp(0, __float_as_int(x), 0x143, 0xc, 0xf, false));
            CS[tid] = x; DTV[tid] = pdt; }
        __syncthreads();
        const float cl = CS[63];
        { const float scl = DTV[ss] * __expf(cl - CS[ss]);
#pragma unroll
            for (int i = 0; i < 8; ++i) { BsT[(sc * 8 + i) * 72 + ss] = bf1(bfe(pb0, i) * scl); BsT[((sc + 8) * 8 + i) * 72 + ss] = bf1(bfe(pb1, i) * scl); } }
        if (ch + 1 < RJ / 64) issue(ch + 1);
#pragma unroll
        for (int j = 0; j < 2; ++j) { const int tc = wh * 2 + j; f32x4 acc = (f32x4){0.f, 0.f, 0.f, 0.f};
            if (tc <= tl) {
#pragma unroll
                for (int ks = 0; ks < 4; ++ks) { const bf16x8 af = *(const LAS bf16x8*)(Cm + (16 * tl + fr) * 136 + ks * 32 + fq * 8), bf = *(const LAS bf16x8*)(Bm + (16 * tc + fr) * 136 + ks * 32 + fq * 8);
                    acc = __builtin_amdgcn_mfma_f32_16x16x32_bf16(af, bf, acc, 0, 0, 0); } }
            const int s = 16 * tc + fr; const float css = CS[s], dts = DTV[s];
#pragma unroll
            for (int i = 0; i < 4; ++i) { const int l = 16 * tl + 4 * fq + i; const float v = (s <= l) ? acc[i] * __expf(CS[l] - css) * dts : 0.f; Mx[l * 72 + s] = bf1(v); } }
        __syncthreads();
#pragma unroll
        for (int j = 0; j < 2; ++j) { const int tp = wh * 2 + j; f32x4 acc = (f32x4){0.f, 0.f, 0.f, 0.f};
#pragma unroll
            for (int ks = 0; ks < 4; ++ks) { const bf16x8 af = *(const LAS bf16x8*)(Cm + (16 * tl + fr) * 136 + ks * 32 + fq * 8), bf = *(const LAS bf16x8*)(Hb + (16 * tp + fr) * 136 + ks * 32 + fq * 8);
                acc = __builtin_amdgcn_mfma_f32_16x16x32_bf16(af, bf, acc, 0, 0, 0); }
#pragma unroll
            for (int i = 0; i < 4; ++i) acc[i] *= __expf(CS[16 * tl + 4 * fq + i]);
#pragma unroll
            for (int ks = 0; ks < 2; ++ks) { const bf16x8 af = *(const LAS bf16x8*)(Mx + (16 * tl + fr) * 72 + ks * 32 + fq * 8), bf = *(const LAS bf16x8*)(XT + (16 * tp + fr) * 72 + ks * 32 + fq * 8);
                acc = __builtin_amdgcn_mfma_f32_16x16x32_bf16(af, bf, acc, 0, 0, 0); }
#pragma unroll
            for (int i = 0; i < 4; ++i) { const int tok = ssd_tok(b, dir, ch * 64 + 16 * tl + 4 * fq + i); Yo[(size_t)tok * 768 + h * 64 + 16 * tp + fr] = acc[i]; } }
        { const float ecl = __expf(cl);
#pragma unroll
            for (int j = 0; j < 4; ++j) { const int tn = wh * 4 + j; hacc[j] = hacc[j] * ecl;
#pragma unroll
                for (int ks = 0; ks < 2; ++ks) { const bf16x8 af = *(const LAS bf16x8*)(XT + (16 * tl + fr) * 72 + ks * 32 + fq * 8), bf = *(const LAS bf16x8*)(BsT + (16 * tn + fr) * 72 + ks * 32 + fq * 8);
                    hacc[j] = __builtin_amdgcn_mfma_f32_16x16x32_bf16(af, bf, hacc[j], 0, 0, 0); } } }
        __syncthreads();
#pragma unroll
        for (int j = 0; j < 4; ++j) { const int tn = wh * 4 + j;
#pragma unroll
            for (int i = 0; i < 4; ++i) Hb[(16 * tl + 4 * fq + i) * 136 + 16 * tn + fr] = bf1(hacc[j][i]); }
    }
}

constexpr int NPH = 2 + 10 * DEPTH;
#ifndef PROBE_MASK
#define PROBE_MASK 0
#endif
#ifndef PROBE_P0
#define PROBE_P0 0
#endif
#ifndef PROBE_SUB
#define PROBE_SUB 0
#endif
#ifndef PROBE_REPS
#define PROBE_REPS 3
#endif
#define REPS(k) (((PROBE_MASK >> (k)) & 1) ? PROBE_REPS : 1)
constexpr int GATE_LATE = 30;
constexpr int GATE_X = 576, GATE_Z = 304;
#ifndef MK_ONE_LAUNCH
#define MK_ONE_LAUNCH 1
#endif

__global__ void __launch_bounds__(NTHR, 2) fwd(Args a_unused) {
    extern __shared__ __attribute__((aligned(16))) unsigned char lds_raw[];
    LAS unsigned char* lds = (LAS unsigned char*)lds_raw;
    const int bid0 = blockIdx.x, G0 = gridDim.x, wave0 = __builtin_amdgcn_readfirstlane(threadIdx.x >> 6);
#define PH_BG int bid = bid0, G = G0; asm volatile("" : "+s"(bid), "+s"(G));
    volatile LAS unsigned* MISCW = (volatile LAS unsigned*)(lds + MISC_OFF);
    if (threadIdx.x < 32) MISCW[threadIdx.x] = 0u;
    __syncthreads();
    const int ph_lo = kargs()->ph_lo, ph_hi = kargs()->ph_hi;
    const bool multi = (ph_hi - ph_lo) > 1;
    XcdBarrier bar; bar.bar = (unsigned*)(kargs()->ws + OFF_CTL) + CW_BAR; bar.x = 0; bar.st = nullptr; bar.wv = wave0;
    if (multi) bar = xcd_barrier_post((unsigned*)(kargs()->ws + OFF_CTL) + CW_BAR, MISCW + 8, wave0);
#define IN(k) (ph_lo <= (k) && (k) < ph_hi)
#define SEAM(k) do { if (IN(k) && IN((k) + 1)) xcd_barrier(bar); } while (0)

    for (int rep = 0; rep < (PROBE_P0 ? PROBE_REPS : 1); ++rep) {
    if (IN(0)) { PH_BG p0_prologue(kargs(), lds, bid, G, wave0); }
    if (rep + 1 < (PROBE_P0 ? PROBE_REPS : 1)) xcd_barrier(bar); }
    SEAM(0);
    if (IN(1)) { PH_BG KArgs a = kargs(); norm_phase(a, 0, nullptr, a->in[I_NORMG] + 0, nullptr, (const float*)(a->ws + OFF_MODV), bid, G, wave0, TT); }
    SEAM(1);

    for (int l = 0; l < DEPTH; ++l) {
        const int pb = 2 + 10 * l;
#define PH_LOCALS PH_BG KArgs a = kargs(); unsigned char* ws = a->ws; unsigned char* wl = ws + OFF_W + (size_t)l * W_LAYER; bf16* Hb = (bf16*)(ws + OFF_H); (void)wl; (void)Hb; \
        const float* ng = a->in[I_NORMG] + (size_t)l * 4 * DM; const float* mv = (const float*)(ws + OFF_MODV) + (size_t)l * 5 * 12288; (void)ng; (void)mv;
        const bool lastl = (l == DEPTH - 1);
        for (int rep = 0; rep < REPS(0); ++rep) {
        if (IN(pb + 0)) { PH_LOCALS
            __syncthreads();
            pg8::Sched2 S; S.A0 = (const char*)Hb; S.B0 = (const char*)(wl + WO_IN); S.A1 = (const char*)(wl + WO_FFT); S.B1 = (const char*)Hb; S.tstep = (size_t)256 * DM * 2; S.ntk = DM / 64;
            S.t0.init(TT / 256, NU / 256 - GATE_LATE); S.t1.init(4, TT / 256); S.G = G; S.c = bid;
            pg8::EpiIn2 E{pg8::EpiInproj{(bf16*)(ws + OFF_U), (float*)(ws + OFF_MISC), NU}, pg8::EpiBf{0, (bf16*)(ws + OFF_VTL), (bf16*)(ws + OFF_VTC)}};
            pg8::gemm_phase<pg8::EpiIn2, pg8::Sched2, true, true>(lds, DM, S, E, wave0);
        }
        if (rep + 1 < REPS(0)) xcd_barrier(bar); }
        SEAM(pb + 0);
        for (int rep = 0; rep < REPS(1); ++rep) {
        if (IN(pb + 1)) { PH_LOCALS PH_IDS
            __syncthreads();
            if (rep == 0 || PROBE_SUB == 3 || PROBE_SUB == 7) {
            if (bid < 64) { pg8::Sched2 S; S.A0 = (const char*)(ws + OFF_DFTL); S.B0 = (const char*)(ws + OFF_VTL); S.A1 = S.A0; S.B1 = S.B0; S.tstep = (size_t)256 * 4096 * 2; S.ntk = 64; S.t0.init(8, 8); S.t1.init(0, 0); S.G = 64; S.c = bid;
                  pg8::EpiBf E{1, (bf16*)(ws + OFF_ACAT), nullptr};
                  pg8::gemm_phase<pg8::EpiBf, pg8::Sched2, true, true>(lds, 4096, S, E, wave0); }
            else if (bid < 72) { pg8::Sched2 S; S.A0 = (const char*)(ws + OFF_DFTC); S.B0 = (const char*)(ws + OFF_VTC); S.A1 = S.A0; S.B1 = S.B0; S.tstep = (size_t)256 * 512 * 2; S.ntk = 8; S.t0.init(1, 8); S.t1.init(0, 0); S.G = 8; S.c = bid - 64;
                  pg8::EpiBf E{2, (bf16*)(ws + OFF_ACAT), nullptr};
                  pg8::gemm_phase<pg8::EpiBf, pg8::Sched2, true, true>(lds, 512, S, E, wave0); }
            }
            __syncthreads();
            {
                unsigned* qctr = (unsigned*)(ws + OFF_CTL) + CW_Q + (l * 4 + rep) * 64;
                volatile LAS unsigned* qslot = (volatile LAS unsigned*)(lds + MISC_OFF) + 16;
                unsigned qnext = 0u; if (tid == 0) qnext = __hip_atomic_fetch_add(qctr, 1u, __ATOMIC_RELAXED, __HIP_MEMORY_SCOPE_AGENT);
                for (;;) {
                    if (tid == 0) qslot[0] = qnext;
                    __syncthreads();
                    const int it = (int)qslot[0];
                    __syncthreads();
                    if (it >= 576 + 288 + 576) break;
                    if (tid == 0) qnext = __hip_atomic_fetch_add(qctr, 1u, __ATOMIC_RELAXED, __HIP_MEMORY_SCOPE_AGENT);
                    int ln_i = lane; asm volatile("" : "+v"(ln_i)); const int tid_i = wave * 64 + ln_i;
                    const bool pall = (rep == 0 || PROBE_SUB == 7);
                    if (it < 576) { if (pall || PROBE_SUB == 0) rwkv_prep_item(a, l, it, lds, tid_i, ln_i, wave); }
                    else if (it < 576 + 288) { if (pall || PROBE_SUB == 2) conv_item(a, l, it - 576, lds, tid_i, ln_i, wave); }
                    else if (pall || PROBE_SUB == 1) ssd_prep_item(a, l, it - 576 - 288, tid_i);
                }
            }
        }
        if (rep + 1 < REPS(1)) xcd_barrier(bar); }
        SEAM(pb + 1);
        for (int rep = 0; rep < REPS(2); ++rep) {
        if (IN(pb + 2)) { PH_LOCALS PH_IDS
            __syncthreads();
            if (bid < 64) { if (rep == 0 || PROBE_SUB == 0 || PROBE_SUB == 7) rwkv_scan_chunk(a, bid, lds, tid, lane, wave); }
            else if (bid < 160) { if (rep == 0 || PROBE_SUB == 1 || PROBE_SUB == 7) ssd_scan_fast(a, bid - 64, lds, tid, lane, wave); }
            __syncthreads();
            if (rep == 0 || PROBE_SUB == 2 || PROBE_SUB == 7) {
                pg8::Sched2 S; S.A0 = (const char*)Hb; S.B0 = (const char*)(wl + WO_IN); S.A1 = S.A0; S.B1 = S.B0; S.tstep = (size_t)256 * DM * 2; S.ntk = DM / 64;
                S.t0.init(TT / 256, GATE_LATE); S.t1.init(0, 0); S.pn_off0 = NU / 256 - GATE_LATE;
                if (bid >= 160) { S.G = 96; S.c = bid - 160; S.first = 0; S.limit = GATE_X; }
                else if (bid < 64) { S.G = 64; S.c = bid; S.first = GATE_X; S.limit = GATE_X + GATE_Z; }
                else { S.G = 96; S.c = bid - 64; S.first = GATE_X + GATE_Z; S.limit = 36 * GATE_LATE; }
                pg8::EpiIn2 E{pg8::EpiInproj{(bf16*)(ws + OFF_U), (float*)(ws + OFF_MISC), NU}, pg8::EpiBf{0, (bf16*)(ws + OFF_VTL), (bf16*)(ws + OFF_VTC)}};
                pg8::gemm_phase<pg8::EpiIn2, pg8::Sched2, true, true>(lds, DM, S, E, wave0); }
        }
        if (rep + 1 < REPS(2)) xcd_barrier(bar); }
        SEAM(pb + 2);
        for (int rep = 0; rep < REPS(3); ++rep) {
        if (IN(pb + 3)) { PH_BG post_phase(kargs(), l, bid, G, wave0); }
        if (rep + 1 < REPS(3)) xcd_barrier(bar); }
        SEAM(pb + 3);
        for (int rep = 0; rep < REPS(4); ++rep) {
        if (IN(pb + 4)) { PH_LOCALS
            __syncthreads();
            pg8::Sched2 S; S.A0 = (const char*)(ws + OFF_ACAT); S.B0 = (const char*)(wl + WO_CAT); S.A1 = S.A0; S.B1 = S.B0; S.tstep = (size_t)256 * ACW * 2; S.ntk = ACW / 64;
            S.t0.init(lastl ? TLAT / 256 : TT / 256, DM / 256); S.t1.init(0, 0); S.G = G; S.c = bid;
            pg8::EpiChain E{(const bf16*)(ws + OFF_U) + UGATE, NU, (bf16*)(ws + OFF_M)};
            pg8::gemm_phase<pg8::EpiChain, pg8::Sched2, true, true>(lds, ACW, S, E, wave0);
        }
        if (rep + 1 < REPS(4)) xcd_barrier(bar); }
        SEAM(pb + 4);
        for (int rep = 0; rep < REPS(5); ++rep) {
        if (IN(pb + 5)) { PH_LOCALS
            __syncthreads();
            pg8::SchedSplit S; S.A = (const char*)(ws + OFF_M); S.B = (const char*)(wl + WO_O); S.tstep = (size_t)256 * DM * 2; S.ntk = DM / 64; S.tm.init(32, 8); S.nctx = lastl ? 0 : 256; S.G = G; S.c = bid;
            pg8::EpiF32 E{(bf16*)(ws + OFF_Y), (float*)(ws + OFF_YC)};
            pg8::gemm_phase<pg8::EpiF32, pg8::SchedSplit, true, true>(lds, DM, S, E, wave0);
        }
        if (rep + 1 < REPS(5)) xcd_barrier(bar); }
        SEAM(pb + 5);
        for (int rep = 0; rep < REPS(6); ++rep) {
        if (IN(pb + 6)) { PH_LOCALS norm_phase(a, 1, ng + 1 * DM, ng + 2 * DM, mv + 2 * DM, mv + 3 * DM, bid, G, wave0, lastl ? TLAT : TT, !lastl, rep > 0); }
        if (rep + 1 < REPS(6)) xcd_barrier(bar); }
        SEAM(pb + 6);
        for (int rep = 0; rep < REPS(7); ++rep) {
        if (IN(pb + 7)) { PH_LOCALS
            __syncthreads();
            pg8::Sched2 S; S.A0 = (const char*)Hb; S.B0 = (const char*)(wl + WO_UP); S.A1 = S.A0; S.B1 = S.B0; S.tstep = (size_t)256 * DM * 2; S.ntk = DM / 64;
            S.t0.init(lastl ? TLAT / 256 : TT / 256, DFF / 256); S.t1.init(0, 0); S.G = G; S.c = bid;
            pg8::EpiBf E{3, (bf16*)(ws + OFF_HB), nullptr};
            pg8::gemm_phase<pg8::EpiBf, pg8::Sched2, true, true>(lds, DM, S, E, wave0);
        }
        if (rep + 1 < REPS(7)) xcd_barrier(bar); }
        SEAM(pb + 7);
        for (int rep = 0; rep < REPS(8); ++rep) {
        if (IN(pb + 8)) { PH_LOCALS
            __syncthreads();
            pg8::SchedSplit S; S.A = (const char*)(ws + OFF_HB); S.B = (const char*)(wl + WO_DN); S.tstep = (size_t)256 * DFF * 2; S.ntk = DFF / 64; S.tm.init(32, 8); S.nctx = lastl ? 0 : 256; S.G = G; S.c = bid;
            pg8::EpiF32 E{(bf16*)(ws + OFF_Y), (float*)(ws + OFF_YC)};
            pg8::gemm_phase<pg8::EpiF32, pg8::SchedSplit, true, true>(lds, DFF, S, E, wave0);
        }
        if (rep + 1 < REPS(8)) xcd_barrier(bar); }
        SEAM(pb + 8);
        if (IN(pb + 9)) { PH_LOCALS
            if (!lastl) norm_phase(a, 1, ng + 3 * DM, ng + 4 * DM  , mv + 5 * DM, mv + 5 * 12288  , bid, G, wave0, TT, true);
            else norm_phase(a, 2, ng + 3 * DM, nullptr, mv + 5 * DM, nullptr, bid, G, wave0, TLAT);
        }
        SEAM(pb + 9);
    }
#undef IN
#undef SEAM
}

extern "C" void kernel_launch(void* const* d_in, const int* in_sizes, int n_in, void* d_out, int out_size, void* d_ws, size_t ws_size, hipStream_t stream) {
    static int grid = 0;
    if (grid == 0) {
        if (n_in != N_IN || out_size != TLAT * DM || ws_size < WS_END + 120 * MiB) { fprintf(stderr, "kernel_launch: unexpected shapes (n_in %d out %d ws %zu); nothing launched\n", n_in, out_size, ws_size); grid = -1; return; }
        int dev = 0, cus = 0;
        if (hipGetDevice(&dev) != hipSuccess || hipDeviceGetAttribute(&cus, hipDeviceAttributeMultiprocessorCount, dev) != hipSuccess) { grid = -1; return; }
        if (hipFuncSetAttribute((const void*)fwd, hipFuncAttributeMaxDynamicSharedMemorySize, LDS_BYTES) != hipSuccess) { fprintf(stderr, "kernel_launch: hipFuncSetAttribute failed\n"); grid = -1; return; }
        int per_cu = 0;
        if (hipOccupancyMaxActiveBlocksPerMultiprocessor(&per_cu, (const void*)fwd, NTHR, LDS_BYTES) != hipSuccess || per_cu < 1) fprintf(stderr, "kernel_launch: occupancy query says %d\n", per_cu);
        (void)hipGetLastError();
        grid = cus;
        if (grid < 232) { fprintf(stderr, "kernel_launch: %d CUs: this kernel's scan phase needs > 160 workgroups\n", grid); grid = -1; return; }
    }
    if (grid < 0) return;
    if (hipMemsetAsync((char*)d_ws + OFF_CTL, 0, CTL_BYTES, stream) != hipSuccess) return;
    Args a{};
    for (int i = 0; i < N_IN; ++i) a.in[i] = (const float*)d_in[i];
    a.out = (float*)d_out; a.ws = (unsigned char*)d_ws;
#if MK_ONE_LAUNCH
    a.ph_lo = 0; a.ph_hi = NPH;
    hipLaunchKernelGGL(fwd, dim3(grid), dim3(NTHR), LDS_BYTES, stream, a);
#else
    for (int p = 0; p < NPH; ++p) { a.ph_lo = p; a.ph_hi = p + 1; hipLaunchKernelGGL(fwd, dim3(grid), dim3(NTHR), LDS_BYTES, stream, a); }
#endif
}
```

Baseline: 7.375 ms.

## Rework context-path GEMMs, gate scheduling, epilogues, and prologue weight loading

Bundles many changes into one. The context-token GEMMs now use dedicated schedules with a gated slab epilogue, and the context output is stored as bf16 instead of f32. Late gate in-projection tiles are claimed dynamically through atomic work queues, and part of that work is pushed into an earlier phase. The hook barrier is placed around the hook, the modulation prologue software-pipelines its weight loads, and the weight conversion is split into decode, load and store steps with an extra replicated copy. The grid must now be exactly 256 workgroups, and the lower-precision context output and new queueing add correctness and synchronisation risk.

```diff
diff --git a/kernel.hip b/kernel.hip
--- a/kernel.hip
+++ b/kernel.hip
@@ -91,7 +91,10 @@
             const char* a2 = last ? nA : cA + (size_t)(t + 2) * kstep; const char* b2 = last ? nB : cB + (size_t)(t + 2) * kstep;
             const char* a3 = a2 + kstep; const char* b3 = b2 + kstep;
             if (last && has_next) S.a_ready(nxt);
-            if constexpr (Epi::HOOK) E.khook(acc, cur, t, wr, wc, fr, fq);
+            if constexpr (Epi::HOOK) { if (E.hook_at(t)) {
+                if (wr == 0) PG8_BAR;
+                E.khook(acc, cur, t, wr, wc, fr, fq);
+                if (wr == 1) PG8_BAR; } }
             if constexpr (SP2) {
             PG8_LDB(B0, 0, 0); PG8_LDB(B1, 0, 1); PG8_SCHED; PG8_LDA(At, 0, 0); PG8_STAGE(PG8_SA(1, 1), a1 + hstep, voffA);
             PG8_WAIT_V(8); PG8_WAIT_L(0); PG8_BAR; PG8_MMA(0, 0, At, B0); PG8_MMA(0, 1, At, B1); PG8_BAR; PG8_SCHED;
@@ -170,10 +173,17 @@
 };
 struct Sched2 {
     const char *A0, *B0, *A1, *B1; size_t tstep; int ntk; TileMap t0, t1; int G, c;
-    int pn_off0 = 0, first = 0, limit = 0x7fffffff;
+    int pm_off0 = 0, pn_off0 = 0, first = 0, limit = 0x7fffffff;
+    int spread = 0;
     __device__ __forceinline__ bool next(int i, Unit& u) const { const int L = first + i * G + c;
+        if (spread) {
+            const int lo = 48 * i, rem = t1.nwg - 32 * i, nf = rem < 0 ? 0 : (rem < 32 ? rem : 32);
+            if (c >= lo && c < lo + nf) { t1.map(32 * i + c - lo, u.pm, u.pn); u.kind = 1; return true; }
+            const int Ln = 224 * i + (c < lo ? c : c - nf);
+            if (Ln >= t0.nwg) return false;
+            t0.map(Ln, u.pm, u.pn); u.pm += pm_off0; u.pn += pn_off0; u.kind = 0; return true; }
         if (L >= limit) return false;
-        if (L < t0.nwg) { t0.map(L, u.pm, u.pn); u.pn += pn_off0; u.kind = 0; return true; }
+        if (L < t0.nwg) { t0.map(L, u.pm, u.pn); u.pm += pm_off0; u.pn += pn_off0; u.kind = 0; return true; }
         if (L - t0.nwg < t1.nwg) { t1.map(L - t0.nwg, u.pm, u.pn); u.kind = 1; return true; }
         return false; }
     __device__ __forceinline__ const char* abase(const Unit& u) const { return (u.kind ? A1 : A0) + (size_t)u.pm * tstep; }
@@ -245,8 +255,8 @@
 struct EpiChain {
     static constexpr bool PERM = true, AFTER_DRAIN = false, HOOK = true;
     const bf16_t* G; int ldg; bf16_t* Mo;
+    __device__ __forceinline__ bool hook_at(int t) const { return t == 8 || t == 20 || t == 28; }
     __device__ __forceinline__ void khook(f32x4 (&acc)[2][2][4][2], const Unit& u, int t, int wr, int wc, int fr, int fq) const {
-        if (t != 8 && t != 20 && t != 28) return;
         const int i = (t == 8) ? 0 : (t == 20 ? 1 : 2);
         int row0 = u.pm * BM + wr * 64 + fr; const int col0 = u.pn * BM + wc * 32 + 8 * fq + i * 2048;
         asm volatile("" : "+v"(row0));
@@ -291,7 +301,7 @@
 };
 struct EpiF32 {
     static constexpr bool PERM = true, AFTER_DRAIN = false, HOOK = false;
-    bf16_t* C; float* YC;
+    bf16_t* C; bf16_t* YC;
     __device__ __forceinline__ void operator()(const f32x4 (&acc)[2][2][4][2], const Unit& u, int wr, int wc, int fr, int fq) const {
         const int row0 = u.pm * BM + wr * 64 + fr, col0 = u.pn * BM + wc * 32 + 8 * fq;
         if (u.kind == 0) {
@@ -302,15 +312,56 @@
 #pragma unroll
                     for (int bj = 0; bj < 2; ++bj) *(u32x4*)(rowp + bj * HALF) = pack8(acc[ai][bj][m][0], acc[ai][bj][m][1]); }
         } else {
-            float* base = YC + (size_t)(u.kind - 1) * 1024 * 2048 + (size_t)(row0 - 8192) * 2048 + col0;
+            bf16_t* base = YC + (size_t)(u.kind - 1) * 1024 * 2048 + (size_t)(row0 - 8192) * 2048 + col0;
 #pragma unroll
             for (int ai = 0; ai < 2; ++ai)
 #pragma unroll
-                for (int m = 0; m < 4; ++m) { float* rowp = base + (size_t)(ai * HALF + m * 16) * 2048;
-#pragma unroll
-                    for (int bj = 0; bj < 2; ++bj) { *(f32x4*)(rowp + bj * HALF) = acc[ai][bj][m][0]; *(f32x4*)(rowp + bj * HALF + 4) = acc[ai][bj][m][1]; } }
-        }
-    }
+                for (int m = 0; m < 4; ++m) { bf16_t* rowp = base + (size_t)(ai * HALF + m * 16) * 2048;
+#pragma unroll
+                    for (int bj = 0; bj < 2; ++bj) *(u32x4*)(rowp + bj * HALF) = pack8(acc[ai][bj][m][0], acc[ai][bj][m][1]); }
+        }
+    }
+};
+struct EpiGateSlab {
+    static constexpr bool PERM = true, AFTER_DRAIN = false, HOOK = false;
+    const bf16_t* G; int ldg; bf16_t* SC;
+    __device__ __forceinline__ void operator()(const f32x4 (&acc)[2][2][4][2], const Unit& u, int wr, int wc, int fr, int fq) const {
+        const int row0 = u.pm * BM + wr * 64 + fr, cl = wc * 32 + 8 * fq;
+#pragma unroll
+        for (int ai = 0; ai < 2; ++ai) {
+            u32x4 gv[4][2];
+#pragma unroll
+            for (int m = 0; m < 4; ++m)
+#pragma unroll
+                for (int bj = 0; bj < 2; ++bj) gv[m][bj] = *(const u32x4*)(G + (size_t)(row0 + ai * HALF + m * 16) * ldg + u.pn * BM + cl + bj * HALF + u.kind * 2048);
+            asm volatile("" ::: "memory");
+#pragma unroll
+            for (int m = 0; m < 4; ++m) { bf16_t* rowp = SC + (size_t)u.kind * 1024 * 2048 + (size_t)(row0 + ai * HALF + m * 16 - 8192) * 2048 + u.pn * 256 + cl;
+#pragma unroll
+                for (int bj = 0; bj < 2; ++bj) { const u32x4 g = gv[m][bj];
+                    const f32x4 v0 = acc[ai][bj][m][0] * (f32x4){bflo(g.x), bfhi(g.x), bflo(g.y), bfhi(g.y)}, v1 = acc[ai][bj][m][1] * (f32x4){bflo(g.z), bfhi(g.z), bflo(g.w), bfhi(g.w)};
+                    *(u32x4*)(rowp + bj * HALF) = pack8(v0, v1); } }
+        }
+    }
+};
+struct SchedCB {
+    const char *A, *B; size_t tstep; int G, c;
+    __device__ __forceinline__ bool next(int i, Unit& u) const { const int L = i * G + c; if (L >= 128) return false; const int tile = L & 31; u.pm = 32 + (tile >> 3); u.pn = tile & 7; u.kind = L >> 5; return true; }
+    __device__ __forceinline__ int koff(int k) const { return k == 0 ? 0 : (k == 1 ? 512 : (k == 2 ? 1280 : 1792)); }
+    __device__ __forceinline__ const char* abase(const Unit& u) const { return A + (size_t)u.pm * tstep + koff(u.kind) * 2; }
+    __device__ __forceinline__ const char* bbase(const Unit& u) const { return B + (size_t)u.pn * tstep + koff(u.kind) * 2; }
+    __device__ __forceinline__ int nt(const Unit& u) const { return u.kind == 1 ? 12 : 8; }
+    __device__ __forceinline__ void a_ready(const Unit&) const {}
+    __device__ __forceinline__ void done(const Unit&) const {}
+};
+struct SchedCW {
+    const char *A, *B; int G, c;
+    __device__ __forceinline__ bool next(int i, Unit& u) const { const int L = i * G + c; if (L >= 256) return false; const int tile = L & 31; u.pm = 32 + (tile >> 3); u.pn = tile & 7; u.kind = 1 + (L >> 5); return true; }
+    __device__ __forceinline__ const char* abase(const Unit& u) const { return A + (size_t)((u.kind - 1) >> 1) * 1024 * 2048 * 2 + (size_t)(u.pm - 32) * 256 * 2048 * 2 + (size_t)((u.kind - 1) & 1) * 2048; }
+    __device__ __forceinline__ const char* bbase(const Unit& u) const { return B + (size_t)u.pn * 256 * 2048 * 2 + (size_t)((u.kind - 1) & 1) * 2048; }
+    __device__ __forceinline__ int nt(const Unit&) const { return 16; }
+    __device__ __forceinline__ void a_ready(const Unit&) const {}
+    __device__ __forceinline__ void done(const Unit&) const {}
 };
 struct EpiIn2 {
     static constexpr bool PERM = true, AFTER_DRAIN = false, HOOK = false;
@@ -337,7 +388,7 @@
 enum { I_X = 0, I_C, I_CTX, I_CCTX, I_MODW, I_MODB, I_NORMG, I_WIN, I_CONVW, I_CONVB, I_CLNG, I_CLNB, I_CONVOUT, I_SCW, I_SCB, I_SALOG, I_SDTB, I_SD, I_SNG, I_SOUT,
        I_FOUT, I_RMU, I_RW0, I_RW2, I_RA0, I_RA2, I_RG2, I_RKK, I_RKA, I_RRK, I_RLNG, I_RLNB, I_ROUT, I_WO, I_UP, I_DOWN, N_IN };
 constexpr size_t MiB = 1u << 20;
-constexpr size_t OFF_CTL = 0, CTL_BYTES = 1 * MiB;
+constexpr size_t OFF_CTL = 0, CTL_BYTES = 128 * 1024;
 constexpr size_t OFF_MODV = 1 * MiB;
 constexpr size_t OFF_DFTL = 2 * MiB;
 constexpr size_t OFF_DFTC = 18 * MiB;
@@ -364,8 +415,11 @@
 constexpr size_t OFF_Y = 1399 * MiB;
 constexpr size_t OFF_WLT = 1471 * MiB;
 constexpr size_t OFF_YC = 1473 * MiB;
-constexpr size_t WS_END = 1537 * MiB;
+constexpr size_t OFF_WO4 = 1537 * MiB, WO4_LAYER = 32 * MiB;
+constexpr size_t OFF_SCAT = OFF_MBUF;
+constexpr size_t WS_END = 1665 * MiB;
 constexpr int CW_Q = 8192;
+constexpr int CW_CQ = 12288;
 constexpr int CW_BAR = 4096;
 constexpr int RING_BYTES = 131072, MISC_OFF = RING_BYTES + 320, LDS_BYTES = 147456;
 
@@ -403,100 +457,153 @@
 }
 __device__ __forceinline__ int rwkv_tok(int b, int j) { if (j < LCTX) return TLAT + b * LCTX + j; const int s = j - LCTX; return b * LSEQ + (s & 31) * 64 + (s >> 5); }
 
-__device__ __forceinline__ void transpose_item(const float* W, int ldw, int Nsrc, bf16* WT, int k0, int n0, bool mapped, LAS float* scr, int lane, int koff = 0) {
-    const int n4 = (lane & 7) * 4; const int sc = mapped ? inmap(n0 + n4) : (n0 + n4);
-    f32x4 v[8];
-#pragma unroll
-    for (int i = 0; i < 8; ++i) { const int kk = 8 * i + (lane >> 3); v[i] = (sc >= 0) ? *(const f32x4*)(W + (size_t)(k0 + kk) * Nsrc + sc) : (f32x4){0.f, 0.f, 0.f, 0.f}; }
+constexpr int IT_IN = 32 * (NU / 32), IT_CO = 8 * 64, IT_SO = 12 * 64, IT_FO = 8 * 64, IT_RO = 8 * 64, IT_O = 32 * 64, IT_UP = 32 * 256, IT_DN = 128 * 64;
+constexpr int IT_LAYER = IT_IN + IT_CO + IT_SO + IT_FO + IT_RO + IT_O + IT_UP + IT_DN;
+struct CvItem { const float* src; bf16* dst; int Nsrc, ldw, k0, n0, koff; bool mapped; bf16* dst4; };
+__device__ __forceinline__ CvItem cv_decode(KArgs a, int l, int r) {
+    unsigned char* wl = a->ws + OFF_W + (size_t)l * W_LAYER;
+    if (r < IT_IN) { const int kb = r / (NU / 32), nb = r % (NU / 32); return CvItem{a->in[I_WIN] + (size_t)l * DM * IN_DIM, (bf16*)(wl + WO_IN), IN_DIM, DM, kb * 64, nb * 32, 0, true, nullptr}; } r -= IT_IN;
+    if (r < IT_CO) return CvItem{a->in[I_CONVOUT] + (size_t)l * 512 * DM, (bf16*)(wl + WO_CAT), DM, ACW, (r / 64) * 64, (r % 64) * 32, AC_CONV, false, nullptr}; r -= IT_CO;
+    if (r < IT_SO) return CvItem{a->in[I_SOUT] + (size_t)l * 768 * DM, (bf16*)(wl + WO_CAT), DM, ACW, (r / 64) * 64, (r % 64) * 32, AC_SSD, false, nullptr}; r -= IT_SO;
+    if (r < IT_FO) return CvItem{a->in[I_FOUT] + (size_t)l * 512 * DM, (bf16*)(wl + WO_CAT), DM, ACW, (r / 64) * 64, (r % 64) * 32, AC_FFT, false, nullptr}; r -= IT_FO;
+    if (r < IT_RO) return CvItem{a->in[I_ROUT] + (size_t)l * 512 * DM, (bf16*)(wl + WO_CAT), DM, ACW, (r / 64) * 64, (r % 64) * 32, AC_RWKV, false, nullptr}; r -= IT_RO;
+    if (r < IT_O) return CvItem{a->in[I_WO] + (size_t)l * DM * DM, (bf16*)(wl + WO_O), DM, DM, (r / 64) * 64, (r % 64) * 32, 0, false, nullptr}; r -= IT_O;
+    if (r < IT_UP) return CvItem{a->in[I_UP] + (size_t)l * DM * DFF, (bf16*)(wl + WO_UP), DFF, DM, (r / 256) * 64, (r % 256) * 32, 0, false, nullptr}; r -= IT_UP;
+    return CvItem{a->in[I_DOWN] + (size_t)l * DFF * DM, (bf16*)(wl + WO_DN), DM, DFF, (r / 64) * 64, (r % 64) * 32, 0, false, nullptr};
+}
+__device__ __forceinline__ void cv_load(const CvItem& c, f32x4 (&v)[8], int lane) {
+    const int n4 = (lane & 7) * 4; const int sc = c.mapped ? inmap(c.n0 + n4) : (c.n0 + n4);
+#pragma unroll
+    for (int i = 0; i < 8; ++i) { const int kk = 8 * i + (lane >> 3); v[i] = (sc >= 0) ? *(const f32x4*)(c.src + (size_t)(c.k0 + kk) * c.Nsrc + sc) : (f32x4){0.f, 0.f, 0.f, 0.f}; }
+}
+__device__ __forceinline__ void cv_store(const CvItem& c, const f32x4 (&v)[8], LAS float* scr, int lane) {
+    const int n4 = (lane & 7) * 4;
 #pragma unroll
     for (int i = 0; i < 8; ++i) { const int kk = 8 * i + (lane >> 3); LAS float* d = scr + kk * 33 + n4; d[0] = v[i].x; d[1] = v[i].y; d[2] = v[i].z; d[3] = v[i].w; }
     LDS_WAIT();
-    const int c = lane & 7;
-#pragma unroll
-    for (int j = 0; j < 4; ++j) { const int n = (lane >> 3) + 8 * j; const LAS float* s = scr + (8 * c) * 33 + n;
+    const int cc = lane & 7;
+#pragma unroll
+    for (int j = 0; j < 4; ++j) { const int n = (lane >> 3) + 8 * j; const LAS float* s = scr + (8 * cc) * 33 + n;
         v4u o; o.x = pk2(s[0 * 33], s[1 * 33]); o.y = pk2(s[2 * 33], s[3 * 33]); o.z = pk2(s[4 * 33], s[5 * 33]); o.w = pk2(s[6 * 33], s[7 * 33]);
-        *(v4u*)(WT + (size_t)(n0 + n) * ldw + koff + k0 + 8 * c) = o; }
+        *(v4u*)(c.dst + (size_t)(c.n0 + n) * c.ldw + c.koff + c.k0 + 8 * cc) = o;
+        if (c.dst4) { bf16* d4 = c.dst4 + (size_t)(c.n0 + n) * 8192 + (c.k0 >> 8) * 1024 + (c.k0 & 255) + 8 * cc;
+#pragma unroll
+            for (int i = 0; i < 4; ++i) *(v4u*)(d4 + i * 256) = o; } }
     LDS_WAIT();
 }
-constexpr int IT_IN = 32 * (NU / 32), IT_CO = 8 * 64, IT_SO = 12 * 64, IT_FO = 8 * 64, IT_RO = 8 * 64, IT_O = 32 * 64, IT_UP = 32 * 256, IT_DN = 128 * 64;
-constexpr int IT_LAYER = IT_IN + IT_CO + IT_SO + IT_FO + IT_RO + IT_O + IT_UP + IT_DN;
-
-__device__ __forceinline__ void p0_prologue(KArgs a, LAS unsigned char* lds, int bid, int G, const int wave0) {
+__device__ __forceinline__ void p0_prologue(KArgs a, LAS unsigned char* lds, int bid, int G, const int wave0, const int sel = 15) {
     PH_IDS
     unsigned char* ws = a->ws;
-    {
+    if (sel & 1) {
         LAS float* sc = (LAS float*)lds;
         LAS float* part = (LAS float*)(lds + 40960);
         for (int i = tid; i < 5 * DM; i += NTHR) { const float v = (i < 4 * DM) ? a->in[I_C][i] : a->in[I_CCTX][i - 4 * DM]; sc[i] = siluf_(v); }
         __syncthreads();
         float* MODV = (float*)(ws + OFF_MODV);
-        for (int it = bid; it < DEPTH * 192; it += G) {
-            const int l = it / 192, j = (it % 192) * 64 + lane;
-            const float* wp = a->in[I_MODW] + (size_t)l * DM * 12288 + (size_t)(wave * 256) * 12288 + j;
-            float acc[5] = {0.f, 0.f, 0.f, 0.f, 0.f};
+        const int nblk = ((DEPTH * 192 - bid + G - 1) / G) * 16;
+        auto wptr = [&](int q) { int ln = lane; asm volatile("" : "+v"(ln));
+            const int it = bid + (q >> 4) * G, l = it / 192;
+            return a->in[I_MODW] + (size_t)l * DM * 12288 + (size_t)(wave * 256 + (q & 15) * 16) * 12288 + (it % 192) * 64 + ln; };
+        float w0[16], w1[16], acc[5] = {0.f, 0.f, 0.f, 0.f, 0.f};
+        { const float* wp = wptr(0);
+#pragma unroll
+          for (int k = 0; k < 16; ++k) w0[k] = wp[(size_t)k * 12288]; }
 #pragma unroll 1
-            for (int k0 = 0; k0 < 256; k0 += 32) { float w[32];
-#pragma unroll
-                for (int k = 0; k < 32; ++k) w[k] = wp[(size_t)(k0 + k) * 12288];
-#pragma unroll
-                for (int k = 0; k < 32; ++k)
-#pragma unroll
-                    for (int r = 0; r < 5; ++r) acc[r] += sc[r * DM + wave * 256 + k0 + k] * w[k]; }
-#pragma unroll
-            for (int r = 0; r < 5; ++r) part[(wave * 5 + r) * 64 + lane] = acc[r];
-            __syncthreads();
-            if (tid < 320) { const int r = tid >> 6, jj = tid & 63; float s = 0.f;
-#pragma unroll
-                for (int w = 0; w < 8; ++w) s += part[(w * 5 + r) * 64 + jj];
-                const int jo = (it % 192) * 64 + jj; MODV[((size_t)l * 5 + r) * 12288 + jo] = s + a->in[I_MODB][l * 12288 + jo]; }
-            __syncthreads();
-        }
-    }
-    {
-        LAS float* wt = (LAS float*)lds;
+        for (int q = 0; q < nblk; q += 2) {
+            { const float* wp = wptr(q + 1);
+#pragma unroll
+              for (int k = 0; k < 16; ++k) w1[k] = wp[(size_t)k * 12288]; }
+            { const int kb = wave * 256 + (q & 15) * 16;
+#pragma unroll
+              for (int k = 0; k < 16; ++k)
+#pragma unroll
+                  for (int r = 0; r < 5; ++r) acc[r] += sc[r * DM + kb + k] * w0[k]; }
+            if (q + 2 < nblk) { const float* wp = wptr(q + 2);
+#pragma unroll
+              for (int k = 0; k < 16; ++k) w0[k] = wp[(size_t)k * 12288]; }
+            { const int kb = wave * 256 + ((q + 1) & 15) * 16;
+#pragma unroll
+              for (int k = 0; k < 16; ++k)
+#pragma unroll
+                  for (int r = 0; r < 5; ++r) acc[r] += sc[r * DM + kb + k] * w1[k]; }
+            if (((q + 1) & 15) == 15) {
+                const int it = bid + (q >> 4) * G, l = it / 192;
+#pragma unroll
+                for (int r = 0; r < 5; ++r) { part[(wave * 5 + r) * 64 + lane] = acc[r]; acc[r] = 0.f; }
+                __syncthreads();
+                if (tid < 320) { const int r = tid >> 6, jj = tid & 63; float s = 0.f;
+#pragma unroll
+                    for (int w = 0; w < 8; ++w) s += part[(w * 5 + r) * 64 + jj];
+                    const int jo = (it % 192) * 64 + jj; MODV[((size_t)l * 5 + r) * 12288 + jo] = s + a->in[I_MODB][l * 12288 + jo]; }
+                __syncthreads();
+            }
+        }
+    }
+    if (sel & 2) {
+        typedef short bfx8 __attribute__((ext_vector_type(8)));
         LAS float* ctab = (LAS float*)(lds + 32768);
-        LAS float* scr = (LAS float*)(lds + 32768 + 512 + wave * 8448);
         __syncthreads();
         if (tid < 128) ctab[tid] = cospif((float)tid * (1.f / 64.f));
+        __syncthreads();
+        const int fr = lane & 15, fq = lane >> 4, half = wave >> 2, cb = (wave & 3) * 32;
+        v4u th[2][4], tl[2][4];
+#pragma unroll
+        for (int nt = 0; nt < 2; ++nt)
+#pragma unroll
+            for (int ct = 0; ct < 4; ++ct) { const int cp = cb + 16 * nt + fr; unsigned h[4], lo[4];
+#pragma unroll
+                for (int e = 0; e < 4; ++e) { const int c = 32 * ct + 8 * fq + 2 * e;
+                    const float v0 = ctab[(c * cp - 32 * half) & 127], v1 = ctab[((c + 1) * cp - 32 * half) & 127];
+                    h[e] = pk2(v0, v1); lo[e] = pk2(v0 - bflo(h[e]), v1 - bfhi(h[e])); }
+                th[nt][ct] = (v4u){h[0], h[1], h[2], h[3]}; tl[nt][ct] = (v4u){lo[0], lo[1], lo[2], lo[3]}; }
         for (int it = bid; it < DEPTH * 32 * 4; it += G) {
             const int l = it / 128, kb = (it % 128) / 4, g = it % 4, k0 = kb * 64;
-            __syncthreads();
-            for (int i = tid; i < 64 * 32; i += NTHR) { const int kk = i >> 5, c4 = i & 31;
-                *(LAS f32x4*)(wt + kk * 128 + c4 * 4) = *(const f32x4*)(a->in[I_WIN] + ((size_t)l * DM + k0 + kk) * IN_DIM + S_FFT + g * 128 + c4 * 4); }
-            __syncthreads();
-            const int half = wave >> 2, cp = (wave & 3) * 32 + (lane & 31), n0 = half * 512 + g * 128 + (wave & 3) * 32;
+            const float* Wsrc = a->in[I_WIN] + ((size_t)l * DM + k0) * IN_DIM + S_FFT + g * 128 + 8 * fq;
+            bf16* WT = (bf16*)(ws + OFF_W + (size_t)l * W_LAYER + WO_FFT) + (size_t)(half * 512 + g * 128 + cb + fr) * DM + k0 + 8 * fq;
 #pragma unroll 1
-            for (int i = 0; i < 32; ++i) { const int kk = 2 * i + (lane >> 5); float s = 0.f;
-#pragma unroll 8
-                for (int c = 0; c < 128; ++c) s += wt[kk * 128 + c] * ctab[(c * cp - 32 * half) & 127];
-                scr[kk * 33 + (lane & 31)] = s; }
-            LDS_WAIT();
-            bf16* WT = (bf16*)(ws + OFF_W + (size_t)l * W_LAYER + WO_FFT);
-            const int c = lane & 7;
-#pragma unroll
-            for (int j = 0; j < 4; ++j) { const int n = (lane >> 3) + 8 * j; const LAS float* s = scr + (8 * c) * 33 + n;
-                v4u o; o.x = pk2(s[0 * 33], s[1 * 33]); o.y = pk2(s[2 * 33], s[3 * 33]); o.z = pk2(s[4 * 33], s[5 * 33]); o.w = pk2(s[6 * 33], s[7 * 33]);
-                *(v4u*)(WT + (size_t)(n0 + n) * DM + k0 + 8 * c) = o; }
-            LDS_WAIT();
+            for (int p = 0; p < 2; ++p) {
+                f32x4 raw[2][4][2];
+#pragma unroll
+                for (int mi = 0; mi < 2; ++mi) { const int kk = 32 * p + 8 * (fr >> 2) + 4 * mi + (fr & 3);
+#pragma unroll
+                    for (int ct = 0; ct < 4; ++ct) { const float* sp = Wsrc + (size_t)kk * IN_DIM + 32 * ct; raw[mi][ct][0] = *(const f32x4*)sp; raw[mi][ct][1] = *(const f32x4*)(sp + 4); } }
+                f32x4 acc[2][2];
+#pragma unroll
+                for (int mi = 0; mi < 2; ++mi)
+#pragma unroll
+                    for (int nt = 0; nt < 2; ++nt) acc[mi][nt] = (f32x4){0.f, 0.f, 0.f, 0.f};
+#pragma unroll
+                for (int mi = 0; mi < 2; ++mi)
+#pragma unroll
+                    for (int ct = 0; ct < 4; ++ct) { const f32x4 r0 = raw[mi][ct][0], r1 = raw[mi][ct][1];
+                        v4u ah, al; ah.x = pk2(r0.x, r0.y); ah.y = pk2(r0.z, r0.w); ah.z = pk2(r1.x, r1.y); ah.w = pk2(r1.z, r1.w);
+                        al.x = pk2(r0.x - bflo(ah.x), r0.y - bfhi(ah.x)); al.y = pk2(r0.z - bflo(ah.y), r0.w - bfhi(ah.y)); al.z = pk2(r1.x - bflo(ah.z), r1.y - bfhi(ah.z)); al.w = pk2(r1.z - bflo(ah.w), r1.w - bfhi(ah.w));
+#pragma unroll
+                        for (int nt = 0; nt < 2; ++nt) {
+                            acc[mi][nt] = __builtin_amdgcn_mfma_f32_16x16x32_bf16(__builtin_bit_cast(bfx8, ah), __builtin_bit_cast(bfx8, th[nt][ct]), acc[mi][nt], 0, 0, 0);
+                            acc[mi][nt] = __builtin_amdgcn_mfma_f32_16x16x32_bf16(__builtin_bit_cast(bfx8, ah), __builtin_bit_cast(bfx8, tl[nt][ct]), acc[mi][nt], 0, 0, 0);
+                            acc[mi][nt] = __builtin_amdgcn_mfma_f32_16x16x32_bf16(__builtin_bit_cast(bfx8, al), __builtin_bit_cast(bfx8, th[nt][ct]), acc[mi][nt], 0, 0, 0); } }
+#pragma unroll
+                for (int nt = 0; nt < 2; ++nt)
+                    *(v4u*)(WT + (size_t)(16 * nt) * DM + 32 * p) = (v4u){pk2(acc[0][nt][0], acc[0][nt][1]), pk2(acc[0][nt][2], acc[0][nt][3]), pk2(acc[1][nt][0], acc[1][nt][1]), pk2(acc[1][nt][2], acc[1][nt][3])};
+            }
         }
         __syncthreads();
     }
     const int gw = bid * NWAVES + wave, NGW = G * NWAVES;
-    {
+    if (sel & 4) {
         LAS float* scr = (LAS float*)(lds + wave * 8448);
-        for (int it = gw; it < DEPTH * IT_LAYER; it += NGW) {
-            const int l = it / IT_LAYER; int r = it % IT_LAYER; unsigned char* wl = ws + OFF_W + (size_t)l * W_LAYER;
-            if (r < IT_IN) { const int kb = r / (NU / 32), nb = r % (NU / 32); transpose_item(a->in[I_WIN] + (size_t)l * DM * IN_DIM, DM, IN_DIM, (bf16*)(wl + WO_IN), kb * 64, nb * 32, true, scr, lane); continue; } r -= IT_IN;
-            if (r < IT_CO) { transpose_item(a->in[I_CONVOUT] + (size_t)l * 512 * DM, ACW, DM, (bf16*)(wl + WO_CAT), (r / 64) * 64, (r % 64) * 32, false, scr, lane, AC_CONV); continue; } r -= IT_CO;
-            if (r < IT_SO) { transpose_item(a->in[I_SOUT] + (size_t)l * 768 * DM, ACW, DM, (bf16*)(wl + WO_CAT), (r / 64) * 64, (r % 64) * 32, false, scr, lane, AC_SSD); continue; } r -= IT_SO;
-            if (r < IT_FO) { transpose_item(a->in[I_FOUT] + (size_t)l * 512 * DM, ACW, DM, (bf16*)(wl + WO_CAT), (r / 64) * 64, (r % 64) * 32, false, scr, lane, AC_FFT); continue; } r -= IT_FO;
-            if (r < IT_RO) { transpose_item(a->in[I_ROUT] + (size_t)l * 512 * DM, ACW, DM, (bf16*)(wl + WO_CAT), (r / 64) * 64, (r % 64) * 32, false, scr, lane, AC_RWKV); continue; } r -= IT_RO;
-            if (r < IT_O) { transpose_item(a->in[I_WO] + (size_t)l * DM * DM, DM, DM, (bf16*)(wl + WO_O), (r / 64) * 64, (r % 64) * 32, false, scr, lane); continue; } r -= IT_O;
-            if (r < IT_UP) { transpose_item(a->in[I_UP] + (size_t)l * DM * DFF, DM, DFF, (bf16*)(wl + WO_UP), (r / 256) * 64, (r % 256) * 32, false, scr, lane); continue; } r -= IT_UP;
-            transpose_item(a->in[I_DOWN] + (size_t)l * DFF * DM, DFF, DM, (bf16*)(wl + WO_DN), (r / 64) * 64, (r % 64) * 32, false, scr, lane);
-        }
-    }
-    {
+        f32x4 v0[8], v1[8]; int it = gw;
+        if (it < DEPTH * IT_LAYER) { CvItem c0 = cv_decode(a, it / IT_LAYER, it % IT_LAYER); cv_load(c0, v0, lane);
+            for (;;) { const int itn = it + NGW; const bool more = itn < DEPTH * IT_LAYER; CvItem c1 = c0;
+                if (more) { c1 = cv_decode(a, itn / IT_LAYER, itn % IT_LAYER); cv_load(c1, v1, lane); }
+                cv_store(c0, v0, scr, lane);
+                if (!more) break;
+#pragma unroll
+                for (int i = 0; i < 8; ++i) v0[i] = v1[i];
+                c0 = c1; it = itn; } }
+    }
+    if (sel & 8) {
         const int gt = bid * NTHR + tid, NGT = G * NTHR;
         bf16* FL = (bf16*)(ws + OFF_DFTL); bf16* FC = (bf16*)(ws + OFF_DFTC);
         { bf16* WLT = (bf16*)(ws + OFF_WLT);
@@ -518,55 +625,69 @@
                 for (int q = 0; q < 2; ++q) { const int k = k8 + 2 * e + q; const int m = (lp * (k & 255)) & 255; float sn, cs; sincospif((float)m * (1.f / 128.f), &sn, &cs); v[q] = (k < 256 ? cs : -sn) * 0.005524271728f; }
                 o[e] = pk2(v[0], v[1]); }
             *(v4u*)(FC + (size_t)lp * 512 + k8) = (v4u){o[0], o[1], o[2], o[3]}; }
-        f32x4* X4 = (f32x4*)(ws + OFF_X); const f32x4* x4 = (const f32x4*)a->in[I_X]; const f32x4* c4 = (const f32x4*)a->in[I_CTX];
-        for (int i = gt; i < TT * (DM / 4); i += NGT) X4[i] = (i < TLAT * (DM / 4)) ? x4[i] : c4[i - TLAT * (DM / 4)];
     }
 }
 
 __device__ __forceinline__ void norm_phase(KArgs a, int mode, const float* gY, const float* gH, const float* modY  , const float* modH  ,
-                                           int bid, int G, const int wave0, int nrows, bool split = false  , bool dry = false  ) {
+                                           int bid, int G, const int wave0, int nrows, bool split = false  , bool dry = false  , bool xin = false  ) {
     PH_IDS
     unsigned char* ws = a->ws; const int gw = bid * NWAVES + wave, NGW = G * NWAVES;
-    const float* X = (const float*)(ws + OFF_X); const bf16* Y = (const bf16*)(ws + OFF_Y); bf16* H = (bf16*)(ws + (dry ? WS_END + 80 * MiB : OFF_H)); float* Xw = (float*)(ws + (dry ? WS_END : OFF_X));
+    const float* X = (const float*)(ws + OFF_X); const bf16* Y = (const bf16*)(ws + OFF_Y); bf16* H = (bf16*)(ws + (dry ? OFF_M : OFF_H)); float* Xw = (float*)(ws + (dry ? OFF_MBUF : OFF_X));
+    f32x4 xn[8]; v2u yn[8];
+    auto fetch = [&](int row) {
+        const f32x4* xr = (const f32x4*)(xin ? (row < TLAT ? a->in[I_X] + (size_t)row * DM : a->in[I_CTX] + (size_t)(row - TLAT) * DM) : X + (size_t)row * DM) + lane;
+#pragma unroll
+        for (int j = 0; j < 8; ++j) xn[j] = xr[64 * j];
+        if (mode != 0 && !(split && row >= TLAT)) { const v2u* yr = (const v2u*)(Y + (size_t)row * DM) + lane;
+#pragma unroll
+            for (int j = 0; j < 8; ++j) yn[j] = yr[64 * j]; } };
+    if (gw < nrows) fetch(gw);
     for (int row = gw; row < nrows; row += NGW) {
         const int mr = row < TLAT ? (row >> 11) : 4;
         f32x4 x[8];
-        const f32x4* xr = (const f32x4*)(X + (size_t)row * DM) + lane;
-#pragma unroll
-        for (int j = 0; j < 8; ++j) x[j] = xr[64 * j];
+#pragma unroll
+        for (int j = 0; j < 8; ++j) x[j] = xn[j];
         if (mode != 0) {
-            const v2u* yr = (const v2u*)(Y + (size_t)row * DM) + lane; f32x4 y[8]; float ss = 0.f;
-            if (split && row >= TLAT) { const f32x4* yc = (const f32x4*)((const float*)(ws + OFF_YC) + (size_t)(row - TLAT) * DM) + lane;
-#pragma unroll
-                for (int j = 0; j < 8; ++j) { f32x4 t = yc[64 * j];
-#pragma unroll
-                    for (int sl = 1; sl < 8; ++sl) t += yc[(size_t)sl * 1024 * 512 + 64 * j];
+            f32x4 y[8]; float ss = 0.f;
+            if (split && row >= TLAT) { const v2u* yc = (const v2u*)((const bf16*)(ws + OFF_YC) + (size_t)(row - TLAT) * DM) + lane;
+#pragma unroll
+                for (int j = 0; j < 8; ++j) { f32x4 t = (f32x4){0.f, 0.f, 0.f, 0.f};
+#pragma unroll
+                    for (int sl = 0; sl < 8; ++sl) { const v2u q = yc[(size_t)sl * 1024 * 512 + 64 * j]; t += (f32x4){bflo(q.x), bfhi(q.x), bflo(q.y), bfhi(q.y)}; }
                     y[j] = t; } }
             else {
 #pragma unroll
-                for (int j = 0; j < 8; ++j) { const v2u t = yr[64 * j]; y[j] = (f32x4){bflo(t.x), bfhi(t.x), bflo(t.y), bfhi(t.y)}; } }
+                for (int j = 0; j < 8; ++j) { const v2u t = yn[j]; y[j] = (f32x4){bflo(t.x), bfhi(t.x), bflo(t.y), bfhi(t.y)}; } }
+            const f32x4* gp = (const f32x4*)gY + lane; const f32x4* gt = (const f32x4*)(modY + (size_t)mr * 12288) + lane;
+            f32x4 gv[8], tv[8];
+#pragma unroll
+            for (int j = 0; j < 8; ++j) { gv[j] = gp[64 * j]; tv[j] = gt[64 * j]; }
+            if (row + NGW < nrows) fetch(row + NGW);
 #pragma unroll
             for (int j = 0; j < 8; ++j) { ss += (y[j].x * y[j].x + y[j].y * y[j].y) + (y[j].z * y[j].z + y[j].w * y[j].w); }
             const float r = rsqrtf(wave_sum(ss) * (1.f / DM) + 1e-6f);
-            const f32x4* gp = (const f32x4*)gY + lane; const f32x4* gt = (const f32x4*)(modY + (size_t)mr * 12288) + lane;
-#pragma unroll
-            for (int j = 0; j < 8; ++j) x[j] += gt[64 * j] * (y[j] * r * gp[64 * j]);
-            if (mode == 1) { f32x4* xw = (f32x4*)(Xw + (size_t)row * DM) + lane;
-#pragma unroll
-                for (int j = 0; j < 8; ++j) xw[64 * j] = x[j]; }
-            else { f32x4* ow = (f32x4*)(a->out + (size_t)row * DM) + lane;
-#pragma unroll
-                for (int j = 0; j < 8; ++j) ow[64 * j] = x[j]; }
-        }
+#pragma unroll
+            for (int j = 0; j < 8; ++j) x[j] += tv[j] * (y[j] * r * gv[j]);
+        } else if (row + NGW < nrows) fetch(row + NGW);
+        f32x4 hg[8], hs[8], hc[8];
+        if (mode != 2) { const f32x4* gp = (const f32x4*)gH + lane; const f32x4* sh = (const f32x4*)(modH + (size_t)mr * 12288) + lane; const f32x4* sc = sh + 512;
+#pragma unroll
+            for (int j = 0; j < 8; ++j) { hg[j] = gp[64 * j]; hs[j] = sh[64 * j]; hc[j] = sc[64 * j]; } }
+        asm volatile("" ::: "memory");
+        if (mode == 1) { f32x4* xw = (f32x4*)(Xw + (size_t)row * DM) + lane;
+#pragma unroll
+            for (int j = 0; j < 8; ++j) xw[64 * j] = x[j]; }
+        else if (mode == 2) { f32x4* ow = (f32x4*)(a->out + (size_t)row * DM) + lane;
+#pragma unroll
+            for (int j = 0; j < 8; ++j) ow[64 * j] = x[j]; }
         if (mode != 2) {
             float ss = 0.f;
 #pragma unroll
             for (int j = 0; j < 8; ++j) ss += (x[j].x * x[j].x + x[j].y * x[j].y) + (x[j].z * x[j].z + x[j].w * x[j].w);
             const float r = rsqrtf(wave_sum(ss) * (1.f / DM) + 1e-6f);
-            const f32x4* gp = (const f32x4*)gH + lane; const f32x4* sh = (const f32x4*)(modH + (size_t)mr * 12288) + lane; const f32x4* sc = sh + 512;
             v2u* hw = (v2u*)(H + (size_t)row * DM) + lane;
 #pragma unroll
-            for (int j = 0; j < 8; ++j) { const f32x4 h = (x[j] * r * gp[64 * j]) * (sc[64 * j] + 1.f) + sh[64 * j]; hw[64 * j] = (v2u){pk2(h.x, h.y), pk2(h.z, h.w)}; }
+            for (int j = 0; j < 8; ++j) { const f32x4 h = (x[j] * r * hg[j]) * (hc[j] + 1.f) + hs[j]; hw[64 * j] = (v2u){pk2(h.x, h.y), pk2(h.z, h.w)}; }
         }
     }
 }
@@ -819,9 +940,14 @@
     else { const int ci = item - 256; t0 = TLAT + ci * 32; seg_lo = TLAT + (ci >> 3) * LCTX; seg_hi = seg_lo + LCTX; }
     LAS bf16* inimg = (LAS bf16*)lds;
     LAS float* outimg = (LAS float*)(lds + 63488);
-    for (int idx = tid; idx < 62 * 64; idx += NTHR) { const int rr = idx >> 6, c8 = idx & 63, row = t0 - 15 + rr;
+    v4u cva[8], cvg[8];
+#pragma unroll
+    for (int it_ = 0; it_ < 8; ++it_) { const int idx = tid + it_ * NTHR; const int rr = idx >> 6, c8 = idx & 63, row = t0 - 15 + rr; cva[it_] = (v4u){0u, 0u, 0u, 0u}; cvg[it_] = cva[it_];
+        if (idx < 62 * 64 && row >= seg_lo && row < seg_hi) { cva[it_] = *(const v4u*)(U + (size_t)row * NU + UCONV + c8 * 8); cvg[it_] = *(const v4u*)(U + (size_t)row * NU + UCONV + 512 + c8 * 8); } }
+#pragma unroll
+    for (int it_ = 0; it_ < 8; ++it_) { const int idx = tid + it_ * NTHR; if (idx >= 62 * 64) break; const int rr = idx >> 6, c8 = idx & 63, row = t0 - 15 + rr;
         v4u o = (v4u){0u, 0u, 0u, 0u};
-        if (row >= seg_lo && row < seg_hi) { const v4u va = *(const v4u*)(U + (size_t)row * NU + UCONV + c8 * 8), vg = *(const v4u*)(U + (size_t)row * NU + UCONV + 512 + c8 * 8);
+        if (row >= seg_lo && row < seg_hi) { const v4u va = cva[it_], vg = cvg[it_];
             o.x = pk2(bflo(va.x) * sigmoidf_(bflo(vg.x)), bfhi(va.x) * sigmoidf_(bfhi(vg.x))); o.y = pk2(bflo(va.y) * sigmoidf_(bflo(vg.y)), bfhi(va.y) * sigmoidf_(bfhi(vg.y)));
             o.z = pk2(bflo(va.z) * sigmoidf_(bflo(vg.z)), bfhi(va.z) * sigmoidf_(bfhi(vg.z))); o.w = pk2(bflo(va.w) * sigmoidf_(bflo(vg.w)), bfhi(va.w) * sigmoidf_(bfhi(vg.w))); }
         *(LAS v4u*)(inimg + rr * 512 + c8 * 8) = o; }
@@ -870,39 +996,56 @@
     unsigned char* ws = a->ws; const int gw = bid * NWAVES + wave, NGW = G * NWAVES;
     const bf16* U = (const bf16*)(ws + OFF_U); const bf16* XBC = (const bf16*)(ws + OFF_XBC);
     const float* Y0 = (const float*)(ws + OFF_YSSD); const float* Y1 = Y0 + (size_t)TT * 768; bf16* AS_ = (bf16*)(ws + OFF_ACAT) + AC_SSD;
-    for (int row = gw; row < TT; row += NGW) {
-        f32x4 y[3]; float ss = 0.f;
-#pragma unroll
-        for (int j = 0; j < 3; ++j) { const int col = 4 * lane + 256 * j; const float dsk = a->in[I_SD][l * 12 + (col >> 6)];
-            const f32x4 yf = *(const f32x4*)(Y0 + (size_t)row * 768 + col), yb = *(const f32x4*)(Y1 + (size_t)row * 768 + col);
-            const v2u xs = *(const v2u*)(XBC + (size_t)row * 1792 + col), z = *(const v2u*)(U + (size_t)row * NU + UZ + col);
-            f32x4 v = yf + yb + dsk * (f32x4){bflo(xs.x), bfhi(xs.x), bflo(xs.y), bfhi(xs.y)};
-            v = v * (f32x4){siluf_(bflo(z.x)), siluf_(bfhi(z.x)), siluf_(bflo(z.y)), siluf_(bfhi(z.y))};
-            y[j] = v; ss += (v.x * v.x + v.y * v.y) + (v.z * v.z + v.w * v.w); }
-        const float r = rsqrtf(wave_sum(ss) * (1.f / 768.f) + 1e-6f);
-#pragma unroll
-        for (int j = 0; j < 3; ++j) { const int col = 4 * lane + 256 * j; const f32x4 g = *(const f32x4*)(a->in[I_SNG] + l * 768 + col); const f32x4 o = y[j] * r * g;
-            *(v2u*)(AS_ + (size_t)row * ACW + col) = (v2u){pk2(o.x, o.y), pk2(o.z, o.w)}; }
+    {
+        f32x4 nyf[3], nyb[3]; v2u nxs[3], nz[3];
+        auto fetch = [&](int row) {
+#pragma unroll
+            for (int j = 0; j < 3; ++j) { const int col = 4 * lane + 256 * j;
+                nyf[j] = *(const f32x4*)(Y0 + (size_t)row * 768 + col); nyb[j] = *(const f32x4*)(Y1 + (size_t)row * 768 + col);
+                nxs[j] = *(const v2u*)(XBC + (size_t)row * 1792 + col); nz[j] = *(const v2u*)(U + (size_t)row * NU + UZ + col); } };
+        f32x4 gn[3]; float dsk[3];
+#pragma unroll
+        for (int j = 0; j < 3; ++j) { const int col = 4 * lane + 256 * j; gn[j] = *(const f32x4*)(a->in[I_SNG] + l * 768 + col); dsk[j] = a->in[I_SD][l * 12 + (col >> 6)]; }
+        if (gw < TT) fetch(gw);
+        for (int row = gw; row < TT; row += NGW) {
+            f32x4 y[3]; float ss = 0.f;
+#pragma unroll
+            for (int j = 0; j < 3; ++j) { const v2u xs = nxs[j], z = nz[j];
+                f32x4 v = nyf[j] + nyb[j] + dsk[j] * (f32x4){bflo(xs.x), bfhi(xs.x), bflo(xs.y), bfhi(xs.y)};
+                v = v * (f32x4){siluf_(bflo(z.x)), siluf_(bfhi(z.x)), siluf_(bflo(z.y)), siluf_(bfhi(z.y))};
+                y[j] = v; ss += (v.x * v.x + v.y * v.y) + (v.z * v.z + v.w * v.w); }
+            if (row + NGW < TT) fetch(row + NGW);
+            const float r = rsqrtf(wave_sum(ss) * (1.f / 768.f) + 1e-6f);
+#pragma unroll
+            for (int j = 0; j < 3; ++j) { const int col = 4 * lane + 256 * j; const f32x4 o = y[j] * r * gn[j];
+                *(v2u*)(AS_ + (size_t)row * ACW + col) = (v2u){pk2(o.x, o.y), pk2(o.z, o.w)}; }
+        }
     }
     const float* RW = (const float*)(ws + OFF_RW); constexpr size_t AS = RW_ARR / 4; const float* RSC = (const float*)(ws + OFF_RSC);
     const float* R0 = (const float*)(ws + OFF_YRW); const float* R1 = R0 + (size_t)TT * 512; bf16* AR = (bf16*)(ws + OFF_ACAT) + AC_RWKV;
-    for (int row = gw; row < TT; row += NGW) {
-        size_t R;
-        if (row < TLAT) { const int b = row >> 11, t = row & 2047, rr = t >> 6, cc = t & 63; R = (size_t)b * RJ + LCTX + cc * 32 + rr; }
-        else { const int b = (row - TLAT) >> 8, jj = (row - TLAT) & 255; R = (size_t)b * RJ + jj; }
+    {
         const int c0 = 8 * lane, h = lane >> 3;
-        f32x4 ya = *(const f32x4*)(R0 + R * 512 + c0) + *(const f32x4*)(R1 + R * 512 + c0), yb = *(const f32x4*)(R0 + R * 512 + c0 + 4) + *(const f32x4*)(R1 + R * 512 + c0 + 4);
-        float s = (ya.x + ya.y + ya.z + ya.w) + (yb.x + yb.y + yb.z + yb.w);
-        s = sum8(s);
-        const float mean = s * (1.f / 64.f); ya = ya - mean; yb = yb - mean;
-        float q = (ya.x * ya.x + ya.y * ya.y + ya.z * ya.z + ya.w * ya.w) + (yb.x * yb.x + yb.y * yb.y + yb.z * yb.z + yb.w * yb.w);
-        q = sum8(q);
-        const float rs = rsqrtf(q * (1.f / 64.f) + 64e-5f);
         const f32x4 lg0 = *(const f32x4*)(a->in[I_RLNG] + l * 512 + c0), lg1 = *(const f32x4*)(a->in[I_RLNG] + l * 512 + c0 + 4), lb0 = *(const f32x4*)(a->in[I_RLNB] + l * 512 + c0), lb1 = *(const f32x4*)(a->in[I_RLNB] + l * 512 + c0 + 4);
-        const float bon = RSC[(size_t)2 * TT * 8 + R * 8 + h];
-        const f32x4 v0 = *(const f32x4*)(RW + 7 * AS + R * 512 + c0), v1 = *(const f32x4*)(RW + 7 * AS + R * 512 + c0 + 4), g0 = *(const f32x4*)(RW + 8 * AS + R * 512 + c0), g1 = *(const f32x4*)(RW + 8 * AS + R * 512 + c0 + 4);
-        const f32x4 o0 = (ya * rs * lg0 + lb0 + bon * v0) * g0, o1 = (yb * rs * lg1 + lb1 + bon * v1) * g1;
-        *(v4u*)(AR + (size_t)row * ACW + c0) = (v4u){pk2(o0.x, o0.y), pk2(o0.z, o0.w), pk2(o1.x, o1.y), pk2(o1.z, o1.w)};
+        f32x4 n0a, n0b, n1a, n1b, nv0, nv1, ng0, ng1; float nbon = 0.f;
+        auto rowR = [&](int row) -> size_t { if (row < TLAT) { const int b = row >> 11, t = row & 2047, rr = t >> 6, cc = t & 63; return (size_t)b * RJ + LCTX + cc * 32 + rr; }
+            const int b = (row - TLAT) >> 8, jj = (row - TLAT) & 255; return (size_t)b * RJ + jj; };
+        auto fetch = [&](int row) { const size_t R = rowR(row);
+            n0a = *(const f32x4*)(R0 + R * 512 + c0); n0b = *(const f32x4*)(R0 + R * 512 + c0 + 4); n1a = *(const f32x4*)(R1 + R * 512 + c0); n1b = *(const f32x4*)(R1 + R * 512 + c0 + 4);
+            nv0 = *(const f32x4*)(RW + 7 * AS + R * 512 + c0); nv1 = *(const f32x4*)(RW + 7 * AS + R * 512 + c0 + 4); ng0 = *(const f32x4*)(RW + 8 * AS + R * 512 + c0); ng1 = *(const f32x4*)(RW + 8 * AS + R * 512 + c0 + 4);
+            nbon = RSC[(size_t)2 * TT * 8 + R * 8 + h]; };
+        if (gw < TT) fetch(gw);
+        for (int row = gw; row < TT; row += NGW) {
+            f32x4 ya = n0a + n1a, yb = n0b + n1b; const f32x4 v0 = nv0, v1 = nv1, g0 = ng0, g1 = ng1; const float bon = nbon;
+            if (row + NGW < TT) fetch(row + NGW);
+            float s = (ya.x + ya.y + ya.z + ya.w) + (yb.x + yb.y + yb.z + yb.w);
+            s = sum8(s);
+            const float mean = s * (1.f / 64.f); ya = ya - mean; yb = yb - mean;
+            float q = (ya.x * ya.x + ya.y * ya.y + ya.z * ya.z + ya.w * ya.w) + (yb.x * yb.x + yb.y * yb.y + yb.z * yb.z + yb.w * yb.w);
+            q = sum8(q);
+            const float rs = rsqrtf(q * (1.f / 64.f) + 64e-5f);
+            const f32x4 o0 = (ya * rs * lg0 + lb0 + bon * v0) * g0, o1 = (yb * rs * lg1 + lb1 + bon * v1) * g1;
+            *(v4u*)(AR + (size_t)row * ACW + c0) = (v4u){pk2(o0.x, o0.y), pk2(o0.z, o0.w), pk2(o1.x, o1.y), pk2(o1.z, o1.w)};
+        }
     }
 }
 
@@ -1006,34 +1149,40 @@
 #pragma unroll
             for (int i = 0; i < 8; ++i) { BsT[(sc * 8 + i) * 72 + ss] = bf1(bfe(pb0, i) * scl); BsT[((sc + 8) * 8 + i) * 72 + ss] = bf1(bfe(pb1, i) * scl); } }
         if (ch + 1 < RJ / 64) issue(ch + 1);
+        bf16x8 cf[4];
+#pragma unroll
+        for (int ks = 0; ks < 4; ++ks) cf[ks] = *(const LAS bf16x8*)(Cm + (16 * tl + fr) * 136 + ks * 32 + fq * 8);
 #pragma unroll
         for (int j = 0; j < 2; ++j) { const int tc = wh * 2 + j; f32x4 acc = (f32x4){0.f, 0.f, 0.f, 0.f};
             if (tc <= tl) {
 #pragma unroll
-                for (int ks = 0; ks < 4; ++ks) { const bf16x8 af = *(const LAS bf16x8*)(Cm + (16 * tl + fr) * 136 + ks * 32 + fq * 8), bf = *(const LAS bf16x8*)(Bm + (16 * tc + fr) * 136 + ks * 32 + fq * 8);
-                    acc = __builtin_amdgcn_mfma_f32_16x16x32_bf16(af, bf, acc, 0, 0, 0); } }
+                for (int ks = 0; ks < 4; ++ks) { const bf16x8 bf = *(const LAS bf16x8*)(Bm + (16 * tc + fr) * 136 + ks * 32 + fq * 8);
+                    acc = __builtin_amdgcn_mfma_f32_16x16x32_bf16(cf[ks], bf, acc, 0, 0, 0); } }
             const int s = 16 * tc + fr; const float css = CS[s], dts = DTV[s];
 #pragma unroll
             for (int i = 0; i < 4; ++i) { const int l = 16 * tl + 4 * fq + i; const float v = (s <= l) ? acc[i] * __expf(CS[l] - css) * dts : 0.f; Mx[l * 72 + s] = bf1(v); } }
         __syncthreads();
+        bf16x8 mf[2], xf[2];
+#pragma unroll
+        for (int ks = 0; ks < 2; ++ks) { mf[ks] = *(const LAS bf16x8*)(Mx + (16 * tl + fr) * 72 + ks * 32 + fq * 8); xf[ks] = *(const LAS bf16x8*)(XT + (16 * tl + fr) * 72 + ks * 32 + fq * 8); }
 #pragma unroll
         for (int j = 0; j < 2; ++j) { const int tp = wh * 2 + j; f32x4 acc = (f32x4){0.f, 0.f, 0.f, 0.f};
 #pragma unroll
-            for (int ks = 0; ks < 4; ++ks) { const bf16x8 af = *(const LAS bf16x8*)(Cm + (16 * tl + fr) * 136 + ks * 32 + fq * 8), bf = *(const LAS bf16x8*)(Hb + (16 * tp + fr) * 136 + ks * 32 + fq * 8);
-                acc = __builtin_amdgcn_mfma_f32_16x16x32_bf16(af, bf, acc, 0, 0, 0); }
+            for (int ks = 0; ks < 4; ++ks) { const bf16x8 bf = *(const LAS bf16x8*)(Hb + (16 * tp + fr) * 136 + ks * 32 + fq * 8);
+                acc = __builtin_amdgcn_mfma_f32_16x16x32_bf16(cf[ks], bf, acc, 0, 0, 0); }
 #pragma unroll
             for (int i = 0; i < 4; ++i) acc[i] *= __expf(CS[16 * tl + 4 * fq + i]);
 #pragma unroll
-            for (int ks = 0; ks < 2; ++ks) { const bf16x8 af = *(const LAS bf16x8*)(Mx + (16 * tl + fr) * 72 + ks * 32 + fq * 8), bf = *(const LAS bf16x8*)(XT + (16 * tp + fr) * 72 + ks * 32 + fq * 8);
-                acc = __builtin_amdgcn_mfma_f32_16x16x32_bf16(af, bf, acc, 0, 0, 0); }
+            for (int ks = 0; ks < 2; ++ks) { const bf16x8 bf = *(const LAS bf16x8*)(XT + (16 * tp + fr) * 72 + ks * 32 + fq * 8);
+                acc = __builtin_amdgcn_mfma_f32_16x16x32_bf16(mf[ks], bf, acc, 0, 0, 0); }
 #pragma unroll
             for (int i = 0; i < 4; ++i) { const int tok = ssd_tok(b, dir, ch * 64 + 16 * tl + 4 * fq + i); Yo[(size_t)tok * 768 + h * 64 + 16 * tp + fr] = acc[i]; } }
         { const float ecl = __expf(cl);
 #pragma unroll
             for (int j = 0; j < 4; ++j) { const int tn = wh * 4 + j; hacc[j] = hacc[j] * ecl;
 #pragma unroll
-                for (int ks = 0; ks < 2; ++ks) { const bf16x8 af = *(const LAS bf16x8*)(XT + (16 * tl + fr) * 72 + ks * 32 + fq * 8), bf = *(const LAS bf16x8*)(BsT + (16 * tn + fr) * 72 + ks * 32 + fq * 8);
-                    hacc[j] = __builtin_amdgcn_mfma_f32_16x16x32_bf16(af, bf, hacc[j], 0, 0, 0); } } }
+                for (int ks = 0; ks < 2; ++ks) { const bf16x8 bf = *(const LAS bf16x8*)(BsT + (16 * tn + fr) * 72 + ks * 32 + fq * 8);
+                    hacc[j] = __builtin_amdgcn_mfma_f32_16x16x32_bf16(xf[ks], bf, hacc[j], 0, 0, 0); } } }
         __syncthreads();
 #pragma unroll
         for (int j = 0; j < 4; ++j) { const int tn = wh * 4 + j;
@@ -1056,8 +1205,9 @@
 #define PROBE_REPS 3
 #endif
 #define REPS(k) (((PROBE_MASK >> (k)) & 1) ? PROBE_REPS : 1)
-constexpr int GATE_LATE = 30;
-constexpr int GATE_X = 576, GATE_Z = 304;
+constexpr int GATE_LATE = 23;
+constexpr int GATE_X = 288, GATE_Z = 192, GATE_STATIC = 576;
+constexpr int CW_GQ = 16384;
 #ifndef MK_ONE_LAUNCH
 #define MK_ONE_LAUNCH 1
 #endif
@@ -1078,10 +1228,10 @@
 #define SEAM(k) do { if (IN(k) && IN((k) + 1)) xcd_barrier(bar); } while (0)
 
     for (int rep = 0; rep < (PROBE_P0 ? PROBE_REPS : 1); ++rep) {
-    if (IN(0)) { PH_BG p0_prologue(kargs(), lds, bid, G, wave0); }
+    if (IN(0)) { PH_BG p0_prologue(kargs(), lds, bid, G, wave0, rep == 0 ? 15 : PROBE_SUB); }
     if (rep + 1 < (PROBE_P0 ? PROBE_REPS : 1)) xcd_barrier(bar); }
     SEAM(0);
-    if (IN(1)) { PH_BG KArgs a = kargs(); norm_phase(a, 0, nullptr, a->in[I_NORMG] + 0, nullptr, (const float*)(a->ws + OFF_MODV), bid, G, wave0, TT); }
+    if (IN(1)) { PH_BG KArgs a = kargs(); norm_phase(a, 0, nullptr, a->in[I_NORMG] + 0, nullptr, (const float*)(a->ws + OFF_MODV), bid, G, wave0, TT, false, false, true); }
     SEAM(1);
 
     for (int l = 0; l < DEPTH; ++l) {
@@ -1093,7 +1243,7 @@
         if (IN(pb + 0)) { PH_LOCALS
             __syncthreads();
             pg8::Sched2 S; S.A0 = (const char*)Hb; S.B0 = (const char*)(wl + WO_IN); S.A1 = (const char*)(wl + WO_FFT); S.B1 = (const char*)Hb; S.tstep = (size_t)256 * DM * 2; S.ntk = DM / 64;
-            S.t0.init(TT / 256, NU / 256 - GATE_LATE); S.t1.init(4, TT / 256); S.G = G; S.c = bid;
+            S.t0.init(TT / 256, NU / 256 - GATE_LATE); S.t1.init(4, TT / 256); S.G = G; S.c = bid; S.spread = 1;
             pg8::EpiIn2 E{pg8::EpiInproj{(bf16*)(ws + OFF_U), (float*)(ws + OFF_MISC), NU}, pg8::EpiBf{0, (bf16*)(ws + OFF_VTL), (bf16*)(ws + OFF_VTC)}};
             pg8::gemm_phase<pg8::EpiIn2, pg8::Sched2, true, true>(lds, DM, S, E, wave0);
         }
@@ -1109,6 +1259,11 @@
             else if (bid < 72) { pg8::Sched2 S; S.A0 = (const char*)(ws + OFF_DFTC); S.B0 = (const char*)(ws + OFF_VTC); S.A1 = S.A0; S.B1 = S.B0; S.tstep = (size_t)256 * 512 * 2; S.ntk = 8; S.t0.init(1, 8); S.t1.init(0, 0); S.G = 8; S.c = bid - 64;
                   pg8::EpiBf E{2, (bf16*)(ws + OFF_ACAT), nullptr};
                   pg8::gemm_phase<pg8::EpiBf, pg8::Sched2, true, true>(lds, 512, S, E, wave0); }
+            else if (bid < 72 + 4 * GATE_LATE && !lastl) {
+                pg8::Sched2 S; S.A0 = (const char*)Hb; S.B0 = (const char*)(wl + WO_IN); S.A1 = S.A0; S.B1 = S.B0; S.tstep = (size_t)256 * DM * 2; S.ntk = DM / 64;
+                S.t0.init(TCTX / 256, GATE_LATE); S.t1.init(0, 0); S.pm_off0 = TLAT / 256; S.pn_off0 = NU / 256 - GATE_LATE; S.G = 4 * GATE_LATE; S.c = bid - 72;
+                pg8::EpiIn2 E{pg8::EpiInproj{(bf16*)(ws + OFF_U), (float*)(ws + OFF_MISC), NU}, pg8::EpiBf{0, (bf16*)(ws + OFF_VTL), (bf16*)(ws + OFF_VTC)}};
+                pg8::gemm_phase<pg8::EpiIn2, pg8::Sched2, true, true>(lds, DM, S, E, wave0); }
             }
             __syncthreads();
             {
@@ -1140,12 +1295,25 @@
             __syncthreads();
             if (rep == 0 || PROBE_SUB == 2 || PROBE_SUB == 7) {
                 pg8::Sched2 S; S.A0 = (const char*)Hb; S.B0 = (const char*)(wl + WO_IN); S.A1 = S.A0; S.B1 = S.B0; S.tstep = (size_t)256 * DM * 2; S.ntk = DM / 64;
-                S.t0.init(TT / 256, GATE_LATE); S.t1.init(0, 0); S.pn_off0 = NU / 256 - GATE_LATE;
+                const int gpan = TLAT / 256;
+                S.t0.init(gpan, GATE_LATE); S.t1.init(0, 0); S.pn_off0 = NU / 256 - GATE_LATE;
                 if (bid >= 160) { S.G = 96; S.c = bid - 160; S.first = 0; S.limit = GATE_X; }
                 else if (bid < 64) { S.G = 64; S.c = bid; S.first = GATE_X; S.limit = GATE_X + GATE_Z; }
-                else { S.G = 96; S.c = bid - 64; S.first = GATE_X + GATE_Z; S.limit = 36 * GATE_LATE; }
+                else { S.G = 96; S.c = bid - 64; S.first = GATE_X + GATE_Z; S.limit = GATE_STATIC; }
                 pg8::EpiIn2 E{pg8::EpiInproj{(bf16*)(ws + OFF_U), (float*)(ws + OFF_MISC), NU}, pg8::EpiBf{0, (bf16*)(ws + OFF_VTL), (bf16*)(ws + OFF_VTC)}};
-                pg8::gemm_phase<pg8::EpiIn2, pg8::Sched2, true, true>(lds, DM, S, E, wave0); }
+                pg8::gemm_phase<pg8::EpiIn2, pg8::Sched2, true, true>(lds, DM, S, E, wave0);
+                unsigned* gq = (unsigned*)(ws + OFF_CTL) + CW_GQ + ((l * 4 + rep) * 8) * 64;
+                volatile LAS unsigned* gslot = (volatile LAS unsigned*)(lds + MISC_OFF) + 20;
+                int qx = bid & 7, qtries = 0;
+                for (;;) {
+                    __syncthreads();
+                    if (tid == 0) gslot[0] = __hip_atomic_fetch_add(gq + qx * 64, 1u, __ATOMIC_RELAXED, __HIP_MEMORY_SCOPE_AGENT);
+                    __syncthreads();
+                    const int gu = GATE_STATIC + 8 * (int)gslot[0] + qx;
+                    if (gu >= gpan * GATE_LATE) { if (++qtries >= 8) break; qx = (qx + 1) & 7; continue; }
+                    S.G = 1; S.c = 0; S.first = gu; S.limit = gu + 1;
+                    pg8::gemm_phase<pg8::EpiIn2, pg8::Sched2, true, true>(lds, DM, S, E, wave0);
+                } }
         }
         if (rep + 1 < REPS(2)) xcd_barrier(bar); }
         SEAM(pb + 2);
@@ -1157,23 +1325,30 @@
         if (IN(pb + 4)) { PH_LOCALS
             __syncthreads();
             pg8::Sched2 S; S.A0 = (const char*)(ws + OFF_ACAT); S.B0 = (const char*)(wl + WO_CAT); S.A1 = S.A0; S.B1 = S.B0; S.tstep = (size_t)256 * ACW * 2; S.ntk = ACW / 64;
-            S.t0.init(lastl ? TLAT / 256 : TT / 256, DM / 256); S.t1.init(0, 0); S.G = G; S.c = bid;
+            S.t0.init(TLAT / 256, DM / 256); S.t1.init(0, 0); S.G = G; S.c = bid;
             pg8::EpiChain E{(const bf16*)(ws + OFF_U) + UGATE, NU, (bf16*)(ws + OFF_M)};
             pg8::gemm_phase<pg8::EpiChain, pg8::Sched2, true, true>(lds, ACW, S, E, wave0);
+            if (!lastl) {
+                pg8::SchedCB C; C.A = (const char*)(ws + OFF_ACAT); C.B = (const char*)(wl + WO_CAT); C.tstep = (size_t)256 * ACW * 2; C.G = G; C.c = bid;
+                pg8::EpiGateSlab Eg{(const bf16*)(ws + OFF_U) + UGATE, NU, (bf16*)(ws + OFF_SCAT)};
+                pg8::gemm_phase<pg8::EpiGateSlab, pg8::SchedCB, true, true>(lds, ACW, C, Eg, wave0); }
         }
         if (rep + 1 < REPS(4)) xcd_barrier(bar); }
         SEAM(pb + 4);
         for (int rep = 0; rep < REPS(5); ++rep) {
         if (IN(pb + 5)) { PH_LOCALS
             __syncthreads();
-            pg8::SchedSplit S; S.A = (const char*)(ws + OFF_M); S.B = (const char*)(wl + WO_O); S.tstep = (size_t)256 * DM * 2; S.ntk = DM / 64; S.tm.init(32, 8); S.nctx = lastl ? 0 : 256; S.G = G; S.c = bid;
-            pg8::EpiF32 E{(bf16*)(ws + OFF_Y), (float*)(ws + OFF_YC)};
+            pg8::SchedSplit S; S.A = (const char*)(ws + OFF_M); S.B = (const char*)(wl + WO_O); S.tstep = (size_t)256 * DM * 2; S.ntk = DM / 64; S.tm.init(32, 8); S.nctx = 0; S.G = G; S.c = bid;
+            pg8::EpiF32 E{(bf16*)(ws + OFF_Y), (bf16*)(ws + OFF_YC)};
             pg8::gemm_phase<pg8::EpiF32, pg8::SchedSplit, true, true>(lds, DM, S, E, wave0);
+            if (!lastl) {
+                pg8::SchedCW C; C.A = (const char*)(ws + OFF_SCAT); C.B = (const char*)(wl + WO_O); C.G = G; C.c = bid;
+                pg8::gemm_phase<pg8::EpiF32, pg8::SchedCW, true, true>(lds, DM, C, E, wave0); }
         }
         if (rep + 1 < REPS(5)) xcd_barrier(bar); }
         SEAM(pb + 5);
         for (int rep = 0; rep < REPS(6); ++rep) {
-        if (IN(pb + 6)) { PH_LOCALS norm_phase(a, 1, ng + 1 * DM, ng + 2 * DM, mv + 2 * DM, mv + 3 * DM, bid, G, wave0, lastl ? TLAT : TT, !lastl, rep > 0); }
+        if (IN(pb + 6)) { PH_LOCALS norm_phase(a, 1, ng + 1 * DM, ng + 2 * DM, mv + 2 * DM, mv + 3 * DM, bid, G, wave0, lastl ? TLAT : TT, !lastl, rep > 0, l == 0); }
         if (rep + 1 < REPS(6)) xcd_barrier(bar); }
         SEAM(pb + 6);
         for (int rep = 0; rep < REPS(7); ++rep) {
@@ -1190,7 +1365,7 @@
         if (IN(pb + 8)) { PH_LOCALS
             __syncthreads();
             pg8::SchedSplit S; S.A = (const char*)(ws + OFF_HB); S.B = (const char*)(wl + WO_DN); S.tstep = (size_t)256 * DFF * 2; S.ntk = DFF / 64; S.tm.init(32, 8); S.nctx = lastl ? 0 : 256; S.G = G; S.c = bid;
-            pg8::EpiF32 E{(bf16*)(ws + OFF_Y), (float*)(ws + OFF_YC)};
+            pg8::EpiF32 E{(bf16*)(ws + OFF_Y), (bf16*)(ws + OFF_YC)};
             pg8::gemm_phase<pg8::EpiF32, pg8::SchedSplit, true, true>(lds, DFF, S, E, wave0);
         }
         if (rep + 1 < REPS(8)) xcd_barrier(bar); }
@@ -1208,7 +1383,7 @@
 extern "C" void kernel_launch(void* const* d_in, const int* in_sizes, int n_in, void* d_out, int out_size, void* d_ws, size_t ws_size, hipStream_t stream) {
     static int grid = 0;
     if (grid == 0) {
-        if (n_in != N_IN || out_size != TLAT * DM || ws_size < WS_END + 120 * MiB) { fprintf(stderr, "kernel_launch: unexpected shapes (n_in %d out %d ws %zu); nothing launched\n", n_in, out_size, ws_size); grid = -1; return; }
+        if (n_in != N_IN || out_size != TLAT * DM || ws_size < WS_END) { fprintf(stderr, "kernel_launch: unexpected shapes (n_in %d out %d ws %zu); nothing launched\n", n_in, out_size, ws_size); grid = -1; return; }
         int dev = 0, cus = 0;
         if (hipGetDevice(&dev) != hipSuccess || hipDeviceGetAttribute(&cus, hipDeviceAttributeMultiprocessorCount, dev) != hipSuccess) { grid = -1; return; }
         if (hipFuncSetAttribute((const void*)fwd, hipFuncAttributeMaxDynamicSharedMemorySize, LDS_BYTES) != hipSuccess) { fprintf(stderr, "kernel_launch: hipFuncSetAttribute failed\n"); grid = -1; return; }
@@ -1216,7 +1391,7 @@
         if (hipOccupancyMaxActiveBlocksPerMultiprocessor(&per_cu, (const void*)fwd, NTHR, LDS_BYTES) != hipSuccess || per_cu < 1) fprintf(stderr, "kernel_launch: occupancy query says %d\n", per_cu);
         (void)hipGetLastError();
         grid = cus;
-        if (grid < 232) { fprintf(stderr, "kernel_launch: %d CUs: this kernel's scan phase needs > 160 workgroups\n", grid); grid = -1; return; }
+        if (grid != 256) { fprintf(stderr, "kernel_launch: %d CUs: this kernel's phase program is laid out for 256 workgroups (one per CU of an MI355X)\n", grid); grid = -1; return; }
     }
     if (grid < 0) return;
     if (hipMemsetAsync((char*)d_ws + OFF_CTL, 0, CTL_BYTES, stream) != hipSuccess) return;
```

After: 6.804 ms. 7.7% less time.
